# Kernel optimization log

Measured on AMD Instinct MI355X. Metric: run time of the kernel, lower is better.

The kernel has to match this reference:

```python
"""Hybrid bidirectional backbone for a diffusion / flow-matching generator over latent tokens (2 layers).

Inputs:  x (BATCH, SEQ, D_MODEL) noisy latent tokens on a flattened grid (row = t // GRID_W, col = t % GRID_W);
         c (BATCH, D_MODEL) conditioning vector; ctx (BATCH, CTX_LEN, D_MODEL) context tokens;
         c_ctx (D_MODEL,) learned modulation vector for context tokens; plus all layer weights.
Output:  (BATCH, SEQ, D_MODEL) latent stream after the final RMSNorm.
Layer 0: one combined projection feeding multi-head latent attention (8 heads) and a bidirectional mLSTM (4 heads);
Layer 1: one combined projection feeding bidirectional gated linear attention (4 heads) and 2-D neighbourhood attention (8 heads).
Each layer: adaLN-modulated RMSNorm -> mixer heads -> concat -> * SiLU(gate path) -> output projection -> gated residual.
Context tokens are an un-noised prefix: same weights, modulated by c_ctx, read only context; latent tokens read context + latent.
"""
import jax, jax.numpy as jnp
from jax import lax
import numpy as np

D_MODEL = 1024
BATCH = 8
SEQ = 4096
DEPTH = 2

GRID_W = 64
CTX_LEN = 256
EPS = 1e-6
ATTN_QBLOCK = 128
ROPE_BASE = 10000.0

MLA_HEADS = 8
MLA_Q_RANK = 384
MLA_KV_RANK = 256
MLA_NOPE = 64
MLA_ROPE = 32
MLA_V = 64
ROPE_PAIRS = MLA_ROPE // 4
MLSTM_HEADS = 4
MLSTM_DH = 128
MLSTM_CONV = 3
MLSTM_CHUNK = 64
GLA_HEADS = 4
GLA_DK = 64
GLA_DV = 128
GLA_GATE_RANK = 16
GLA_TAU = 16.0
GLA_CHUNK = 64
NA_HEADS = 8
NA_DH = 64
NA_KH = 8
NA_KW = 16

BRANCH_A = MLA_HEADS * MLA_V
BRANCH_B = MLSTM_HEADS * MLSTM_DH
BRANCH_C = GLA_HEADS * GLA_DV
BRANCH_D = NA_HEADS * NA_DH
EVEN_SPLITS = (MLA_Q_RANK, MLA_KV_RANK, MLA_ROPE, BRANCH_B, BRANCH_B, BRANCH_B, BRANCH_B, 4 * MLSTM_HEADS, BRANCH_A + BRANCH_B)
ODD_SPLITS = (GLA_HEADS * GLA_DK, GLA_HEADS * GLA_DK, BRANCH_C, 2 * GLA_GATE_RANK, BRANCH_D, BRANCH_D, BRANCH_D, BRANCH_C + BRANCH_D)
EVEN_IN = sum(EVEN_SPLITS)
ODD_IN = sum(ODD_SPLITS)


def split_cols(a, sizes):
    return jnp.split(a, np.cumsum(sizes)[:-1].tolist(), axis=-1)


def rmsnorm(x, g):
    xf = x.astype(jnp.float32)
    xf = xf * lax.rsqrt(jnp.mean(xf * xf, axis=-1, keepdims=True) + EPS)
    return xf.astype(x.dtype) * g


def head_rmsnorm(x, g, n_heads):
    B, T, W = x.shape
    return rmsnorm(x.reshape(B, T, n_heads, W // n_heads), g.reshape(n_heads, -1)).reshape(B, T, W)


def to_heads(a, n_heads):
    B, T, W = a.shape
    return a.reshape(B, T, n_heads, W // n_heads).transpose(0, 2, 1, 3)


def merge_heads(a):
    B, H, T, d = a.shape
    return a.transpose(0, 2, 1, 3).reshape(B, T, H * d)


def centred_dwconv(x, w, b):
    K = w.shape[0]
    T = x.shape[1]
    pad = K // 2
    xp = jnp.pad(x, ((0, 0), (pad, K - 1 - pad), (0, 0)))
    y = xp[:, 0:T] * w[0]
    for j in range(1, K):
        y = y + xp[:, j:j + T] * w[j]
    return y + b


def rope2d_tables(S):
    t = jnp.arange(S)
    inv = 1.0 / (ROPE_BASE ** (jnp.arange(ROPE_PAIRS, dtype=jnp.float32) / ROPE_PAIRS))
    ang = jnp.concatenate([(t // GRID_W)[:, None] * inv, (t % GRID_W)[:, None] * inv], axis=-1)
    return jnp.cos(ang), jnp.sin(ang)


def apply_rope2d(x, cos, sin):
    cos = cos.astype(x.dtype)
    sin = sin.astype(x.dtype)
    parts = []
    for a in range(2):
        y = x[..., a * 2 * ROPE_PAIRS:(a + 1) * 2 * ROPE_PAIRS]
        y1, y2 = y[..., :ROPE_PAIRS], y[..., ROPE_PAIRS:]
        ca = cos[:, a * ROPE_PAIRS:(a + 1) * ROPE_PAIRS]
        sa = sin[:, a * ROPE_PAIRS:(a + 1) * ROPE_PAIRS]
        parts += [y1 * ca - y2 * sa, y2 * ca + y1 * sa]
    return jnp.concatenate(parts, axis=-1)


def to_chunks(a, L):
    B, H, T = a.shape[:3]
    return jnp.moveaxis(a.reshape(B, H, T // L, L, *a.shape[3:]), 2, 0)


def from_chunks(a):
    nc, B, H, L = a.shape[:4]
    return jnp.moveaxis(a, 0, 2).reshape(B, H, nc * L, *a.shape[4:])


def block_attention(q, k, v, scale):
    B, H, S, dq = q.shape
    nb = S // ATTN_QBLOCK
    qb = jnp.moveaxis(q.reshape(B, H, nb, ATTN_QBLOCK, dq), 2, 0)

    def one_block(qi):
        s = jnp.einsum('bhqd,bhkd->bhqk', qi, k).astype(jnp.float32) * scale
        p = jax.nn.softmax(s, axis=-1).astype(v.dtype)
        return jnp.einsum('bhqk,bhkd->bhqd', p, v)

    o = lax.map(one_block, qb)
    return jnp.moveaxis(o, 0, 2).reshape(B, H, S, v.shape[-1])


def mlstm_chunked(q, k, v, ig, lf, state):
    '''Chunkwise mLSTM. q,k [B,H,T,dk] (q pre-scaled), v [B,H,T,dv], ig input-gate preactivation [B,H,T],
    lf log forget gate [B,H,T]; state (C [B,H,dk,dv], n [B,H,dk], m [B,H]) with C, n stored scaled by exp(-m).'''
    L = MLSTM_CHUNK
    causal = jnp.tril(jnp.ones((L, L), dtype=bool))

    def step(carry, xs):
        C, n, m = carry
        qc, kc, vc, ic, fc = xs
        b = jnp.cumsum(fc, axis=-1)
        logw = jnp.where(causal, b[..., :, None] - b[..., None, :] + ic[..., None, :], -jnp.inf)
        inter = b + m[..., None]
        m_t = jnp.maximum(inter, jnp.max(logw, axis=-1))
        w_intra = jnp.exp(logw - m_t[..., None])
        w_inter = jnp.exp(inter - m_t)
        qk = jnp.einsum('bhtd,bhsd->bhts', qc, kc) * w_intra
        num = jnp.einsum('bhts,bhsv->bhtv', qk, vc) + w_inter[..., None] * jnp.einsum('bhtd,bhdv->bhtv', qc, C)
        den = jnp.sum(qk, axis=-1) + w_inter * jnp.einsum('bhtd,bhd->bht', qc, n)
        h = num / jnp.maximum(jnp.abs(den), jnp.exp(-m_t))[..., None]
        b_last = b[..., -1]
        logk = b_last[..., None] - b + ic
        m_new = jnp.maximum(b_last + m, jnp.max(logk, axis=-1))
        carry_decay = jnp.exp(b_last + m - m_new)
        kw = jnp.exp(logk - m_new[..., None])[..., None] * kc
        C = carry_decay[..., None, None] * C + jnp.einsum('bhsd,bhsv->bhdv', kw, vc)
        n = carry_decay[..., None] * n + jnp.sum(kw, axis=2)
        return (C, n, m_new), h

    xs = tuple(to_chunks(a.astype(jnp.float32), L) for a in (q, k, v, ig, lf))
    state, h = lax.scan(step, state, xs)
    return from_chunks(h), state


def gla_chunked(q, k, v, lg, S0):
    '''Chunkwise gated linear attention: S_t = diag(alpha_t) S_{t-1} + k_t^T v_t, o_t = q_t S_t.
    q,k [B,H,T,dk], v [B,H,T,dv], lg = log alpha [B,H,T,dk]; S0 [B,H,dk,dv].'''
    L = GLA_CHUNK
    causal = jnp.tril(jnp.ones((L, L), dtype=bool))

    def step(S, xs):
        qc, kc, vc, gc = xs
        bcum = jnp.cumsum(gc, axis=2)
        rel = bcum[:, :, :, None, :] - bcum[:, :, None, :, :]
        decay = jnp.exp(jnp.where(causal[:, :, None], rel, -jnp.inf))
        att = jnp.einsum('bhtd,bhsd,bhtsd->bhts', qc, kc, decay)
        o = jnp.einsum('bhts,bhsv->bhtv', att, vc) + jnp.einsum('bhtd,bhdv->bhtv', qc * jnp.exp(bcum), S)
        b_last = bcum[:, :, -1:]
        S_new = jnp.exp(b_last[:, :, 0])[..., None] * S + jnp.einsum('bhsd,bhsv->bhdv', kc * jnp.exp(b_last - bcum), vc)
        return S_new, o

    xs = tuple(to_chunks(a.astype(jnp.float32), L) for a in (q, k, v, lg))
    S, o = lax.scan(step, S0, xs)
    return from_chunks(o), S


def bidirectional_scan(chunk_fn, init_state, shared_c, gates_c, shared_l, gates_l):
    '''Per direction: scan the context from init_state, then scan the latent tokens starting from that
    direction's final context state. shared_*: direction-independent [B,H,T,...]; gates_*: [2,B,H,T,...].
    Returns the sums of the two directions for context and latent outputs.'''
    outs_c, outs_l = [], []
    for d in range(2):
        if d == 0:
            f = lambda a: a
        else:
            f = lambda a: jnp.flip(a, axis=2)
        hc, st = chunk_fn(*[f(a) for a in shared_c], *[f(g[d]) for g in gates_c], init_state)
        hl, _ = chunk_fn(*[f(a) for a in shared_l], *[f(g[d]) for g in gates_l], st)
        outs_c.append(f(hc))
        outs_l.append(f(hl))
    return outs_c[0] + outs_c[1], outs_l[0] + outs_l[1]


def neighbourhood_attention(q, k, v, k_ctx, v_ctx, rpb, rows):
    '''2-D neighbourhood attention on the latent grid plus all context keys in one softmax.
    q,k,v [B,H,S,d]; k_ctx, v_ctx [B,H,N,d]; rpb [H, 2*NA_KH-1, 2*NA_KW-1].'''
    B, H, S, d = q.shape
    kh = min(NA_KH, rows)
    qg = q.reshape(B, H, rows, GRID_W, d)
    kg = k.reshape(B, H, rows, GRID_W, d)
    vg = v.reshape(B, H, rows, GRID_W, d)
    r_idx = jnp.arange(rows)
    c_idx = jnp.arange(GRID_W)
    win_rows = jnp.clip(r_idx - kh // 2, 0, rows - kh)[:, None] + jnp.arange(kh)
    win_cols = jnp.clip(c_idx - NA_KW // 2, 0, GRID_W - NA_KW)[:, None] + jnp.arange(NA_KW)
    dcol = win_cols - c_idx[:, None] + (NA_KW - 1)
    scale = d ** -0.5
    n_loc = kh * NA_KW

    def one_row(r):
        rws = win_rows[r]
        drow = rws - r + (NA_KH - 1)
        bias = rpb[:, drow[None, :, None], dcol[:, None, :]].astype(jnp.float32)
        qr = qg[:, :, r]
        kw = kg[:, :, rws][:, :, :, win_cols]
        vw = vg[:, :, rws][:, :, :, win_cols]
        s_loc = jnp.einsum('bhcd,bhicjd->bhcij', qr, kw).astype(jnp.float32) * scale + bias
        s_ctx = jnp.einsum('bhcd,bhnd->bhcn', qr, k_ctx).astype(jnp.float32) * scale
        logits = jnp.concatenate([s_loc.reshape(B, H, GRID_W, n_loc), s_ctx], axis=-1)
        p = jax.nn.softmax(logits, axis=-1).astype(v.dtype)
        p_loc = p[..., :n_loc].reshape(B, H, GRID_W, kh, NA_KW)
        return jnp.einsum('bhcij,bhicjd->bhcd', p_loc, vw) + jnp.einsum('bhcn,bhnd->bhcd', p[..., n_loc:], v_ctx)

    o = lax.map(one_row, r_idx)
    return jnp.moveaxis(o, 0, 2).reshape(B, H, S, d)


def mla_mlstm_mixer(u_lat, u_ctx, cos, sin, w_in, q_norm, w_uq, kv_norm, w_ukv, conv_w, conv_b, b_i, b_f, h_norm, w_out, need_ctx):
    def project(u, rotate):
        B, T, _ = u.shape
        cq, ckv, k_rope, mq, mk, mv, mo, gates, z = split_cols(u @ w_in, EVEN_SPLITS)
        q = to_heads(rmsnorm(cq, q_norm) @ w_uq, MLA_HEADS)
        kv = to_heads(rmsnorm(ckv, kv_norm) @ w_ukv, MLA_HEADS)
        q_nope, q_rope = q[..., :MLA_NOPE], q[..., MLA_NOPE:]
        k_nope, v = kv[..., :MLA_NOPE], kv[..., MLA_NOPE:]
        k_rope = k_rope[:, None]
        if rotate:
            q_rope = apply_rope2d(q_rope, cos, sin)
            k_rope = apply_rope2d(k_rope, cos, sin)
        q = jnp.concatenate([q_nope, q_rope], axis=-1)
        k = jnp.concatenate([k_nope, jnp.broadcast_to(k_rope, (B, MLA_HEADS, T, MLA_ROPE))], axis=-1)
        qk = jax.nn.silu(centred_dwconv(jnp.concatenate([mq, mk], axis=-1), conv_w, conv_b))
        mq = to_heads(qk[..., :BRANCH_B], MLSTM_HEADS) * MLSTM_DH ** -0.5
        mk = to_heads(qk[..., BRANCH_B:], MLSTM_HEADS)
        mv = to_heads(mv, MLSTM_HEADS)
        g = gates.reshape(B, T, 2, 2, MLSTM_HEADS).astype(jnp.float32)
        ig = (g[:, :, :, 0] + b_i).transpose(2, 0, 3, 1)
        lf = jax.nn.log_sigmoid(g[:, :, :, 1] + b_f).transpose(2, 0, 3, 1)
        return (q, k, v), (mq, mk, mv), (ig, lf), mo, z

    (qa_l, ka_l, va_l), seq_l, gates_l, mo_l, z_l = project(u_lat, True)
    (qa_c, ka_c, va_c), seq_c, gates_c, mo_c, z_c = project(u_ctx, False)
    scale = (MLA_NOPE + MLA_ROPE) ** -0.5
    a_lat = block_attention(qa_l, jnp.concatenate([ka_c, ka_l], axis=2), jnp.concatenate([va_c, va_l], axis=2), scale)
    B = u_lat.shape[0]
    init = (jnp.zeros((B, MLSTM_HEADS, MLSTM_DH, MLSTM_DH), jnp.float32),
            jnp.zeros((B, MLSTM_HEADS, MLSTM_DH), jnp.float32),
            jnp.zeros((B, MLSTM_HEADS), jnp.float32))
    h_c, h_l = bidirectional_scan(mlstm_chunked, init, seq_c, gates_c, seq_l, gates_l)

    def combine(a, h, mo, z, dtype):
        hm = head_rmsnorm(jax.nn.sigmoid(mo.astype(jnp.float32)) * merge_heads(h), h_norm, MLSTM_HEADS).astype(dtype)
        return (jnp.concatenate([merge_heads(a), hm], axis=-1) * jax.nn.silu(z)) @ w_out

    y_lat = combine(a_lat, h_l, mo_l, z_l, u_lat.dtype)
    y_ctx = None
    if need_ctx:
        y_ctx = combine(block_attention(qa_c, ka_c, va_c, scale), h_c, mo_c, z_c, u_ctx.dtype)
    return y_lat, y_ctx


def gla_na_mixer(u_lat, u_ctx, rows, w_in, w_gate, b_gate, gla_norm, rpb, w_out, need_ctx):
    def project(u):
        B, T, _ = u.shape
        gq, gk, gv, ga, nq, nk, nv, z = split_cols(u @ w_in, ODD_SPLITS)
        ga = ga.reshape(B, T, 2, GLA_GATE_RANK)
        lg = jax.nn.log_sigmoid(jnp.einsum('btdr,drk->dbtk', ga, w_gate).astype(jnp.float32) + b_gate[:, None, None]) / GLA_TAU
        lg = lg.reshape(2, B, T, GLA_HEADS, GLA_DK).transpose(0, 1, 3, 2, 4)
        seq = (to_heads(gq, GLA_HEADS) * GLA_DK ** -0.5, to_heads(gk, GLA_HEADS), to_heads(gv, GLA_HEADS))
        na = (to_heads(nq, NA_HEADS), to_heads(nk, NA_HEADS), to_heads(nv, NA_HEADS))
        return seq, (lg,), na, z

    seq_l, gates_l, (nq_l, nk_l, nv_l), z_l = project(u_lat)
    seq_c, gates_c, (nq_c, nk_c, nv_c), z_c = project(u_ctx)
    B = u_lat.shape[0]
    init = jnp.zeros((B, GLA_HEADS, GLA_DK, GLA_DV), jnp.float32)
    o_c, o_l = bidirectional_scan(gla_chunked, init, seq_c, gates_c, seq_l, gates_l)
    na_l = neighbourhood_attention(nq_l, nk_l, nv_l, nk_c, nv_c, rpb, rows)

    def combine(o, na, z, dtype):
        g = head_rmsnorm(merge_heads(o), gla_norm, GLA_HEADS).astype(dtype)
        return (jnp.concatenate([g, merge_heads(na)], axis=-1) * jax.nn.silu(z)) @ w_out

    y_lat = combine(o_l, na_l, z_l, u_lat.dtype)
    y_ctx = None
    if need_ctx:
        y_ctx = combine(o_c, block_attention(nq_c, nk_c, nv_c, NA_DH ** -0.5), z_c, u_ctx.dtype)
    return y_lat, y_ctx


def setup_inputs(seed: int = 0) -> dict:
    key = jax.random.key(seed)
    keys = iter(jax.random.split(key, 32))

    def rnd(shape, s):
        return jax.random.normal(next(keys), shape, jnp.float32) * s

    def gain(n):
        return 1.0 + rnd((n,), 0.05)

    D = D_MODEL
    return {
        'x': rnd((BATCH, SEQ, D), 1.0),
        'c': rnd((BATCH, D), 1.0),
        'ctx': rnd((BATCH, CTX_LEN, D), 1.0),
        'c_ctx': rnd((D,), 1.0),
        'l0_norm': gain(D),
        'l0_w_mod': rnd((D, 3 * D), 0.5 * D ** -0.5),
        'l0_b_mod': rnd((3 * D,), 0.02),
        'l0_w_in': rnd((D, EVEN_IN), D ** -0.5),
        'l0_mla_q_norm': gain(MLA_Q_RANK),
        'l0_mla_w_uq': rnd((MLA_Q_RANK, MLA_HEADS * (MLA_NOPE + MLA_ROPE)), MLA_Q_RANK ** -0.5),
        'l0_mla_kv_norm': gain(MLA_KV_RANK),
        'l0_mla_w_ukv': rnd((MLA_KV_RANK, MLA_HEADS * (MLA_NOPE + MLA_V)), MLA_KV_RANK ** -0.5),
        'l0_mlstm_conv_w': rnd((MLSTM_CONV, 2 * BRANCH_B), MLSTM_CONV ** -0.5),
        'l0_mlstm_conv_b': rnd((2 * BRANCH_B,), 0.02),
        'l0_mlstm_b_i': rnd((2, MLSTM_HEADS), 0.1),
        'l0_mlstm_b_f': jnp.linspace(3.0, 6.0, MLSTM_HEADS)[None] + rnd((2, MLSTM_HEADS), 0.1),
        'l0_mlstm_norm': gain(BRANCH_B),
        'l0_w_out': rnd((BRANCH_A + BRANCH_B, D), (BRANCH_A + BRANCH_B) ** -0.5),
        'l1_norm': gain(D),
        'l1_w_mod': rnd((D, 3 * D), 0.5 * D ** -0.5),
        'l1_b_mod': rnd((3 * D,), 0.02),
        'l1_w_in': rnd((D, ODD_IN), D ** -0.5),
        'l1_gla_w_gate': rnd((2, GLA_GATE_RANK, GLA_HEADS * GLA_DK), GLA_GATE_RANK ** -0.5),
        'l1_gla_b_gate': rnd((2, GLA_HEADS * GLA_DK), 0.5),
        'l1_gla_norm': gain(BRANCH_C),
        'l1_na_rpb': rnd((NA_HEADS, 2 * NA_KH - 1, 2 * NA_KW - 1), 0.1),
        'l1_w_out': rnd((BRANCH_C + BRANCH_D, D), (BRANCH_C + BRANCH_D) ** -0.5),
        'final_norm': gain(D),
    }


def reference(x, c, ctx, c_ctx,
              l0_norm, l0_w_mod, l0_b_mod, l0_w_in, l0_mla_q_norm, l0_mla_w_uq, l0_mla_kv_norm, l0_mla_w_ukv,
              l0_mlstm_conv_w, l0_mlstm_conv_b, l0_mlstm_b_i, l0_mlstm_b_f, l0_mlstm_norm, l0_w_out,
              l1_norm, l1_w_mod, l1_b_mod, l1_w_in, l1_gla_w_gate, l1_gla_b_gate, l1_gla_norm, l1_na_rpb, l1_w_out,
              final_norm):
    S = x.shape[1]
    rows = S // GRID_W
    cos, sin = rope2d_tables(S)
    norms = (l0_norm, l1_norm)
    mods = ((l0_w_mod, l0_b_mod), (l1_w_mod, l1_b_mod))
    mixer_params = (
        (l0_w_in, l0_mla_q_norm, l0_mla_w_uq, l0_mla_kv_norm, l0_mla_w_ukv, l0_mlstm_conv_w, l0_mlstm_conv_b,
         l0_mlstm_b_i, l0_mlstm_b_f, l0_mlstm_norm, l0_w_out),
        (l1_w_in, l1_gla_w_gate, l1_gla_b_gate, l1_gla_norm, l1_na_rpb, l1_w_out),
    )
    h_lat, h_ctx = x, ctx
    for layer in range(DEPTH):
        need_ctx = layer < DEPTH - 1
        w_mod, b_mod = mods[layer]
        shift_l, scale_l, gate_l = jnp.split(jax.nn.silu(c) @ w_mod + b_mod, 3, axis=-1)
        shift_c, scale_c, gate_c = jnp.split(jax.nn.silu(c_ctx) @ w_mod + b_mod, 3, axis=-1)
        u_lat = rmsnorm(h_lat, norms[layer]) * (1 + scale_l[:, None]) + shift_l[:, None]
        u_ctx = rmsnorm(h_ctx, norms[layer]) * (1 + scale_c) + shift_c
        if layer % 2 == 0:
            y_lat, y_ctx = mla_mlstm_mixer(u_lat, u_ctx, cos, sin, *mixer_params[layer], need_ctx=need_ctx)
        else:
            y_lat, y_ctx = gla_na_mixer(u_lat, u_ctx, rows, *mixer_params[layer], need_ctx=need_ctx)
        h_lat = h_lat + gate_l[:, None] * y_lat
        if need_ctx:
            h_ctx = h_ctx + gate_c * y_ctx
    return rmsnorm(h_lat, final_norm)
```

## Files before the change

kernel.hip:

```cpp
#ifndef HOST_TEST
#include <hip/hip_runtime.h>
#include <hip/hip_cooperative_groups.h>
#include <cstdio>
#include <cstdint>
namespace cg = cooperative_groups;
#endif

#if defined(SMALL_CFG)
constexpr int DM = 128, NB = 2, SEQ = 256, GW = 16, CTX = 64, MLA_H = 2, QR = 48, KVR = 32, ML_H = 2, GLA_H = 2, NA_H = 2;
#elif defined(MED_CFG)
constexpr int DM = 256, NB = 1, SEQ = 1024, GW = 64, CTX = 256, MLA_H = 8, QR = 384, KVR = 256, ML_H = 4, GLA_H = 4, NA_H = 8;
#else
constexpr int DM = 1024, NB = 8, SEQ = 4096, GW = 64, CTX = 256, MLA_H = 8, QR = 384, KVR = 256, ML_H = 4, GLA_H = 4, NA_H = 8;
#endif
constexpr int NOPE = 64, ROPE = 32, VD = 64, QD = 96, ML_D = 128, GLA_DK = 64, GLA_DV = 128, GRANK = 16, NA_D = 64, NA_KH = 8, NA_KW = 16;
constexpr float EPS = 1e-6f;
constexpr int BRA = MLA_H * VD, BRB = ML_H * ML_D, BRC = GLA_H * GLA_DV, BRD = NA_H * NA_D;
constexpr int TB = CTX + SEQ, M = NB * TB, MLAT = NB * SEQ, NV = NB + 1, GROWS = SEQ / GW;
constexpr int QW = MLA_H * QD, KVW = MLA_H * (NOPE + VD);
constexpr int S0_CQ = 0, S0_CKV = QR, S0_KR = QR + KVR, S0_MQ = S0_KR + ROPE, S0_MK = S0_MQ + BRB, S0_MV = S0_MK + BRB, S0_MO = S0_MV + BRB,
              S0_G = S0_MO + BRB, S0_Z = S0_G + 4 * ML_H, N0 = S0_Z + BRA + BRB;
constexpr int P0_CQ = 0, P0_CKV = QR, P0_MQ = QR + KVR, P0_MK = P0_MQ + BRB, P0_MV = P0_MK + BRB, P0_MO = P0_MV + BRB, P0_Z = P0_MO + BRB,
              P0_KR = P0_Z + BRA + BRB, P0_G = P0_KR + ROPE;
static_assert(P0_G + 4 * ML_H == N0, "layer-0 column map");
constexpr int S1_GQ = 0, S1_GK = GLA_H * GLA_DK, S1_GV = 2 * GLA_H * GLA_DK, S1_GA = S1_GV + BRC, S1_NQ = S1_GA + 2 * GRANK, S1_NK = S1_NQ + BRD,
              S1_NV = S1_NK + BRD, S1_Z = S1_NV + BRD, N1 = S1_Z + BRC + BRD;
constexpr int P1_GQ = 0, P1_GK = S1_GK, P1_GV = S1_GV, P1_NQ = S1_GA, P1_NK = P1_NQ + BRD, P1_NV = P1_NK + BRD, P1_Z = P1_NV + BRD, P1_GA = P1_Z + BRC + BRD;
static_assert(P1_GA + 2 * GRANK == N1, "layer-1 column map");
constexpr int NMAX = N0 > N1 ? N0 : N1;
constexpr int LDP = (NMAX + 255) / 256 * 256;
constexpr float LOG2E = 1.4426950408889634f;
constexpr float C2Q = 0.10206207261596575f * LOG2E;
constexpr int NTHREADS = 512;
constexpr int RPOS = GW > GROWS ? GW : GROWS;
constexpr int CW0 = BRA + BRB, CW1 = BRC + BRD;
constexpr int LDA = (DM > CW0 ? (DM > CW1 ? DM : CW1) : (CW0 > CW1 ? CW0 : CW1));

__device__ __forceinline__ int l0_src(int j) {
  if (j < P0_MQ) return j;
  if (j < P0_Z) return S0_MQ + (j - P0_MQ);
  if (j < P0_KR) return S0_Z + (j - P0_Z);
  if (j < P0_G) return S0_KR + (j - P0_KR);
  if (j < N0) return S0_G + (j - P0_G);
  return -1;
}
__device__ __forceinline__ int l1_src(int j) {
  if (j < P1_NQ) return j;
  if (j < P1_Z) return S1_NQ + (j - P1_NQ);
  if (j < P1_GA) return S1_Z + (j - P1_Z);
  if (j < N1) return S1_GA + (j - P1_GA);
  return -1;
}

typedef unsigned short bf16_t;
#ifdef HOST_TEST
static inline float fast_exp(float x) { return expf(x); }
static inline float fast_log(float x) { return logf(x); }
#else
__device__ __forceinline__ float fast_exp(float x) { return __expf(x); }
__device__ __forceinline__ float fast_log(float x) { return __logf(x); }
#endif
__device__ __forceinline__ float bf2f(bf16_t h) { unsigned u = (unsigned)h << 16; float f; __builtin_memcpy(&f, &u, 4); return f; }
__device__ __forceinline__ bf16_t f2bf(float f) { unsigned u; __builtin_memcpy(&u, &f, 4); return (bf16_t)((u + 0x7fffu + ((u >> 16) & 1u)) >> 16); }
__device__ __forceinline__ float silu_f(float x) { return x / (1.f + fast_exp(-x)); }
__device__ __forceinline__ float sigmoid_f(float x) { return 1.f / (1.f + fast_exp(-x)); }
__device__ __forceinline__ float log_sigmoid_f(float x) { return fminf(x, 0.f) - log1pf(fast_exp(-fabsf(x))); }

struct Params {
  const float *x, *c, *ctx, *c_ctx;
  const float *l0_norm, *l0_w_mod, *l0_b_mod, *l0_w_in, *q_norm, *w_uq, *kv_norm, *w_ukv, *conv_w, *conv_b, *b_i, *b_f, *h_norm, *l0_w_out;
  const float *l1_norm, *l1_w_mod, *l1_b_mod, *l1_w_in, *w_gate, *b_gate, *gla_norm, *rpb, *l1_w_out, *final_norm;
  float* out;
  float *modv;
  float *sw;
  float *ssq0, *ssq1;
  float *ssq_q, *ssq_kv;
  float *ssq2;
  float *gm1;
  float *ropet;
  float *scanst;
  bf16_t *Wt0, *Wt1, *Wo0, *Wo1, *Wq, *Wkv;
  bf16_t *A0;
  bf16_t *A1;
  bf16_t *mqc, *mkc;
  bf16_t *Pb;
  bf16_t *qb, *kn, *vb;
  bf16_t *Hf, *Hb;
  int ph_lo, ph_hi;
};

__device__ __forceinline__ long gtid() { return (long)blockIdx.x * blockDim.x + threadIdx.x; }
__device__ __forceinline__ long gsize() { return (long)gridDim.x * blockDim.x; }

__device__ __forceinline__ size_t hoff(int c, size_t row, size_t NR) { return ((size_t)(c >> 5) * NR + row) * 32 + (c & 31); }
__device__ __forceinline__ int row_variant(int m) { const int b = m / TB, t = m % TB; return t < CTX ? NB : b; }
__device__ __forceinline__ const float* row_input(const Params& p, int m) {
  const int b = m / TB, t = m % TB;
  return t < CTX ? p.ctx + ((size_t)b * CTX + t) * DM : p.x + ((size_t)b * SEQ + (t - CTX)) * DM;
}
__device__ __forceinline__ float rope_inv(int i) { return exp2f(-(float)i * (13.287712379549449f / 8.f)); }

__device__ __forceinline__ void nv_mod_l(const Params& p, const int l, const float* __restrict__ w, const float* __restrict__ b) {
  for (long idx = gtid(); idx < (long)NV * 3 * DM; idx += gsize()) {
    const int v = (int)(idx / (3 * DM)), j = (int)(idx % (3 * DM));
    const float* cv = p.c + (size_t)(v < NB ? v : 0) * DM;
    float acc = b[j];
    for (int k = 0; k < DM; ++k) { const float cc = v < NB ? cv[k] : p.c_ctx[k]; acc += silu_f(cc) * w[(size_t)k * 3 * DM + j]; }
    p.modv[(size_t)l * NV * 3 * DM + idx] = acc;
  }
}
__device__ __forceinline__ void nv_mod(const Params& p) {
  nv_mod_l(p, 0, p.l0_w_mod, p.l0_b_mod);
  nv_mod_l(p, 1, p.l1_w_mod, p.l1_b_mod);
  for (long i = gtid(); i < M; i += gsize()) { p.ssq_q[i] = 0.f; p.ssq_kv[i] = 0.f; p.ssq1[i] = 0.f; p.ssq0[i] = 0.f; if (i < MLAT) p.ssq2[i] = 0.f; }
}
__device__ __forceinline__ void nv_prep0(const Params& p) {
  for (long m = gtid(); m < M; m += gsize()) {
    const float* xr = row_input(p, (int)m); const int v = row_variant((int)m);
    const float* sc = p.modv + ((size_t)0 * NV + v) * 3 * DM + DM;
    float ss = 0.f;
    for (int k = 0; k < DM; ++k) { const float xv = xr[k]; ss += xv * xv; p.A0[(size_t)m * LDA + k] = f2bf(xv * p.l0_norm[k] * (1.f + sc[k])); }
    p.ssq0[m] = ss;
  }
}
template <int L> __device__ __forceinline__ void nv_sw_l(const Params& p, const float* __restrict__ w) {
  constexpr int NO = L ? N1 : N0;
  for (long idx = gtid(); idx < (long)NV * LDP; idx += gsize()) {
    const int v = (int)(idx / LDP), j = (int)(idx % LDP);
    const int src = L ? l1_src(j) : l0_src(j);
    const float* sh = p.modv + ((size_t)L * NV + v) * 3 * DM;
    float acc = 0.f;
    if (src >= 0) for (int k = 0; k < DM; ++k) acc += sh[k] * w[(size_t)k * NO + src];
    p.sw[(size_t)L * NV * LDP + idx] = acc;
  }
}
__device__ __forceinline__ void nv_sw(const Params& p) { nv_sw_l<0>(p, p.l0_w_in); nv_sw_l<1>(p, p.l1_w_in); }
template <int l> __device__ __forceinline__ void nv_gemm_in(const Params& p) {
  constexpr int NO = l ? N1 : N0; const float* __restrict__ w = l ? p.l1_w_in : p.l0_w_in; const bf16_t* __restrict__ A = l ? p.A1 : p.A0; const float* __restrict__ ssq = l ? p.ssq1 : p.ssq0;
  for (long idx = gtid(); idx < (long)(M / 4) * NO; idx += gsize()) {
    const int j = (int)(idx % NO), mg = (int)(idx / NO);
    const int src = l ? l1_src(j) : l0_src(j);
    const bool rope = (l == 0) && j >= P0_KR && j < P0_KR + ROPE && ((mg * 4) % TB) >= CTX;
    int jj = 0, src2 = src; if (rope) { jj = j - P0_KR; src2 = ((jj & 15) < 8) ? src + 8 : src - 8; }
    float acc[4] = {0.f, 0.f, 0.f, 0.f}, acc2[4] = {0.f, 0.f, 0.f, 0.f};
    for (int k = 0; k < DM; ++k) {
      const float wv = w[(size_t)k * NO + src], wv2 = w[(size_t)k * NO + src2];
#pragma unroll
      for (int r = 0; r < 4; ++r) { const float a = bf2f(A[(size_t)(mg * 4 + r) * LDA + k]); acc[r] += a * wv; acc2[r] += a * wv2; }
    }
#pragma unroll
    for (int r = 0; r < 4; ++r) {
      const int m = mg * 4 + r, v = row_variant(m);
      const float rstd = rsqrtf(ssq[m] * (1.f / DM) + EPS);
      const float* swv = p.sw + ((size_t)l * NV + v) * LDP;
      float val = rstd * acc[r] + swv[j];
      if (rope) {
        const int j2 = ((jj & 15) < 8) ? j + 8 : j - 8;
        const float val2 = rstd * acc2[r] + swv[j2];
        const int tl = (m % TB) - CTX, pos = (jj < 16) ? tl / GW : tl % GW;
        const float ang = (float)pos * rope_inv(jj & 7); const float cs = cosf(ang), sn = sinf(ang);
        val = ((jj & 15) < 8) ? val * cs - val2 * sn : val * cs + val2 * sn;
      }
      p.Pb[(size_t)m * LDP + j] = f2bf(val);
      if (l == 0 && j < QR) atomicAdd(&p.ssq_q[m], val * val); else if (l == 0 && j < QR + KVR) atomicAdd(&p.ssq_kv[m], val * val);
    }
  }
}
// ... 365 lines not shown
        cur = nxt; cA = nA; cB = nB; ++ui;
        if constexpr (ALIGN_EPI) { if (wr == 1) PG8_BAR; }
    }
    PG8_WAIT_V(0);
    if constexpr (!ALIGN_EPI) { if (wr == 0) PG8_BAR; }
    PG8_BAR;
    if constexpr (Epi::AFTER_DRAIN) { E.fused(acc, cur, wr, wc, fr, fq, lds, wid, lane); S.done(cur); }
#undef PG8_SA
#undef PG8_SB
#undef PG8_STAGE
#undef PG8_LDA
#undef PG8_LDB
#undef PG8_MMA
#undef PG8_WAIT_V
#undef PG8_WAIT_L
#undef PG8_BAR
#undef PG8_SCHED
}
}
#else
namespace pg8 {
typedef unsigned short bf16_t;
constexpr int BM = 256, BK = 64, HALF = 128, STAGE_BYTES = 131072, NXCD = 8, WGM = 8;
struct Unit { int pm, pn; };
struct Gemm { const bf16_t* A; const bf16_t* Bt; int M, N, K, lda, ldb; };
struct StaticOrder {
    int nM, nN, nwg, G, c;
    void init(int M, int N, int G_, int c_) { nM = M / BM; nN = N / BM; nwg = nM * nN; G = G_; c = c_; }
    bool next(int i, Unit& u) const {
        const long L = (long)i * G + c; if (L >= nwg) return false;
        int wgid = (int)L; { const int q = nwg / NXCD, r = nwg % NXCD, xcd = wgid % NXCD, off = wgid / NXCD; wgid = (xcd < r ? xcd * (q + 1) : r * (q + 1) + (xcd - r) * q) + off; }
        const int nig = WGM * nN, gid = wgid / nig, fm = gid * WGM, gsz = (nM - fm) < WGM ? (nM - fm) : WGM;
        u.pm = fm + ((wgid % nig) % gsz); u.pn = (wgid % nig) / gsz; return true;
    }
};
template <class Epi, class Sched, bool ALIGN_EPI = false, bool SP2 = false>
static void gemm_phase(unsigned char*, const Gemm g, const Sched& S, const Epi& E) {
    const int tid = threadIdx.x, wid = tid >> 6, lane = tid & 63, wr = wid >> 2, wc = wid & 3, fr = lane & 15, fq = lane >> 4;
    Unit cur;
    for (int ui = 0; S.next(ui, cur); ++ui) {
        f32x4 acc[2][2][4][2];
        for (int ai = 0; ai < 2; ++ai) for (int bj = 0; bj < 2; ++bj) for (int m = 0; m < 4; ++m) for (int n = 0; n < 2; ++n) for (int e = 0; e < 4; ++e) {
            const int row = cur.pm * 256 + ai * 128 + wr * 64 + m * 16 + fr;
            const int col = cur.pn * 256 + bj * 128 + wc * 32 + (Epi::PERM ? 8 * fq + 4 * n + e : 16 * n + 4 * fq + e);
            float sum = 0.f; for (int k = 0; k < g.K; ++k) sum += bf2f(g.A[(size_t)row * g.lda + k]) * bf2f(g.Bt[(size_t)col * g.ldb + k]);
            acc[ai][bj][m][n][e] = sum; }
        E(acc, cur, wr, wc, fr, fq);
    }
}
}
#define PG8_LAS
#endif
typedef float f32x4_t __attribute__((ext_vector_type(4)));
typedef unsigned u32x4_t __attribute__((ext_vector_type(4)));
typedef unsigned u32x2_t __attribute__((ext_vector_type(2)));
#ifdef HOST_TEST
__device__ __forceinline__ unsigned pk2bf(float lo, float hi) { return (unsigned)f2bf(lo) | ((unsigned)f2bf(hi) << 16); }
#else
__device__ __forceinline__ unsigned pk2bf(float lo, float hi) { unsigned r; asm volatile("v_cvt_pk_bf16_f32 %0, %1, %2" : "=v"(r) : "v"(lo), "v"(hi)); return r; }
#endif

template <int MODE>
__device__ __forceinline__ void fp_wt(const float* __restrict__ W, const float* __restrict__ kscale, bf16_t* __restrict__ Wt, const int K, const int NO, const int NP) {
  for (long idx = gtid(); idx < (long)NP * (K / 8); idx += gsize()) {
    const int n = (int)(idx % NP), kc = (int)(idx / NP);
    const int src = MODE == 0 ? l0_src(n) : (MODE == 1 ? l1_src(n) : (n < NO ? n : -1));
    float v[8];
#pragma unroll
    for (int i = 0; i < 8; ++i) { v[i] = src >= 0 ? W[(size_t)(kc * 8 + i) * NO + src] : 0.f; if (MODE == 2 && kscale) v[i] *= kscale[kc * 8 + i]; }
    u32x4_t o; o.x = pk2bf(v[0], v[1]); o.y = pk2bf(v[2], v[3]); o.z = pk2bf(v[4], v[5]); o.w = pk2bf(v[6], v[7]);
    *(u32x4_t*)(Wt + (size_t)n * K + kc * 8) = o;
  }
}
__device__ __forceinline__ void fp_mod(const Params& p, float* ldsf) {
  float* sc = ldsf;
  float* red = ldsf + NV * DM;
  const int tid = threadIdx.x, jl = tid & 63, ks = tid >> 6;
  for (int i = tid; i < NV * DM; i += NTHREADS) sc[i] = silu_f(i < NB * DM ? p.c[i] : p.c_ctx[i - NB * DM]);
  __syncthreads();
  constexpr int NJB = 3 * DM / 64, KS = DM / 8;
  for (int item = blockIdx.x; item < 2 * NJB; item += gridDim.x) {
    const int l = item / NJB, j = (item % NJB) * 64 + jl;
    const float* w = l ? p.l1_w_mod : p.l0_w_mod; const float* bm = l ? p.l1_b_mod : p.l0_b_mod;
    float acc[NV];
#pragma unroll
    for (int v = 0; v < NV; ++v) acc[v] = 0.f;
    for (int k = ks * KS; k < (ks + 1) * KS; ++k) { const float wv = w[(size_t)k * 3 * DM + j];
#pragma unroll
      for (int v = 0; v < NV; ++v) acc[v] += sc[v * DM + k] * wv; }
#pragma unroll
    for (int v = 0; v < NV; ++v) red[(ks * NV + v) * 64 + jl] = acc[v];
    __syncthreads();
    for (int o = tid; o < NV * 64; o += NTHREADS) { const int v = o / 64, jj = o % 64; float t = bm[(item % NJB) * 64 + jj];
#pragma unroll
      for (int q = 0; q < 8; ++q) t += red[(q * NV + v) * 64 + jj];
      p.modv[((size_t)l * NV + v) * 3 * DM + (item % NJB) * 64 + jj] = t; }
    __syncthreads();
  }
}

template <int L> __device__ __forceinline__ void fp_sw_l(const Params& p, float* ldsf, const float* __restrict__ w) {
  float* sh = ldsf;
  float* red = ldsf + NV * DM;
  const int tid = threadIdx.x, jl = tid & 63, ks = tid >> 6;
  for (int i = tid; i < NV * DM; i += NTHREADS) { const int v = i / DM, k = i % DM; sh[i] = p.modv[((size_t)L * NV + v) * 3 * DM + k]; }
  __syncthreads();
  constexpr int NJB = LDP / 64, KS = DM / 8, NO = L ? N1 : N0;
  for (int item = blockIdx.x; item < NJB; item += gridDim.x) {
    const int j = item * 64 + jl;
    const int src = L ? l1_src(j) : l0_src(j);
    float acc[NV];
#pragma unroll
    for (int v = 0; v < NV; ++v) acc[v] = 0.f;
    if (src >= 0) {
#pragma unroll 8
      for (int k = ks * KS; k < (ks + 1) * KS; ++k) { const float wv = w[(size_t)k * NO + src];
#pragma unroll
        for (int v = 0; v < NV; ++v) acc[v] += sh[v * DM + k] * wv; } }
#pragma unroll
    for (int v = 0; v < NV; ++v) red[(ks * NV + v) * 64 + jl] = acc[v];
    __syncthreads();
    for (int o = tid; o < NV * 64; o += NTHREADS) { const int v = o / 64, jj = o % 64; float t = 0.f;
#pragma unroll
      for (int q = 0; q < 8; ++q) t += red[(q * NV + v) * 64 + jj];
      p.sw[((size_t)L * NV + v) * LDP + item * 64 + jj] = t; }
    __syncthreads();
  }
  __syncthreads();
}
__device__ __forceinline__ void fp_sw(const Params& p, float* ldsf) { fp_sw_l<0>(p, ldsf, p.l0_w_in); fp_sw_l<1>(p, ldsf, p.l1_w_in); }
__device__ __forceinline__ void fp_zero(const Params& p) {
  for (long i = gtid(); i < (long)RPOS * 8; i += gsize()) { const int pos = (int)(i / 8), e = (int)(i % 8); float sn, cs; sincosf((float)pos * rope_inv(e), &sn, &cs); p.ropet[i] = cs; p.ropet[RPOS * 8 + i] = sn; }
  for (long i = gtid(); i < M; i += gsize()) { p.ssq_q[i] = 0.f; p.ssq_kv[i] = 0.f; p.ssq1[i] = 0.f; p.ssq0[i] = 0.f; if (i < MLAT) p.ssq2[i] = 0.f; }
}
__device__ __forceinline__ float wave_sum(float v) {
#pragma unroll
  for (int o = 1; o < 64; o <<= 1) v += __shfl_xor(v, o);
  return v;
}
__device__ __forceinline__ void fp_prep0(const Params& p) {
  const int lane = threadIdx.x & 63, gw = (int)(gtid() >> 6), ngw = (int)(gsize() >> 6);
  for (int m = gw; m < M; m += ngw) {
    const float* xr = row_input(p, m); const int v = row_variant(m);
    const float* sc = p.modv + ((size_t)0 * NV + v) * 3 * DM + DM;
    float ss = 0.f;
    for (int c = lane * 4; c < DM; c += 256) {
      const f32x4_t xv = *(const f32x4_t*)(xr + c), g = *(const f32x4_t*)(p.l0_norm + c), s1 = *(const f32x4_t*)(sc + c);
      ss += xv.x * xv.x + xv.y * xv.y + xv.z * xv.z + xv.w * xv.w;
      u32x2_t o; o.x = pk2bf(xv.x * g.x * (1.f + s1.x), xv.y * g.y * (1.f + s1.y)); o.y = pk2bf(xv.z * g.z * (1.f + s1.z), xv.w * g.w * (1.f + s1.w));
      *(u32x2_t*)(p.A0 + (size_t)m * LDA + c) = o; }
    ss = wave_sum(ss);
    if (lane == 0) p.ssq0[m] = ss;
  }
}
__device__ __forceinline__ void fp_gm1(const Params& p) {
  for (long idx = gtid(); idx < (long)NV * DM; idx += gsize()) { const int v = (int)(idx / DM), k = (int)(idx % DM);
    p.gm1[idx] = p.l1_norm[k] * (1.f + p.modv[((size_t)1 * NV + v) * 3 * DM + DM + k]); }
}

__device__ __forceinline__ void rope8(const float* __restrict__ ropet, f32x4_t& v0, f32x4_t& v1, const int fq, const int tl) {
  const int pos = fq < 2 ? tl / GW : tl % GW; const bool first = (fq & 1) == 0;
  const f32x4_t c0 = *(const f32x4_t*)(ropet + pos * 8), c1 = *(const f32x4_t*)(ropet + pos * 8 + 4), s0 = *(const f32x4_t*)(ropet + RPOS * 8 + pos * 8), s1 = *(const f32x4_t*)(ropet + RPOS * 8 + pos * 8 + 4);
#pragma unroll
  for (int e = 0; e < 8; ++e) {
    const float own = e < 4 ? v0[e & 3] : v1[e & 3]; const float oth = __shfl_xor(own, 16);
    const float cs = e < 4 ? c0[e & 3] : c1[e & 3], sn = e < 4 ? s0[e & 3] : s1[e & 3];
    const float r = first ? own * cs - oth * sn : own * cs + oth * sn;
    if (e < 4) v0[e & 3] = r; else v1[e & 3] = r;
  }
}
template <int L> struct EpiIn {
  static constexpr bool PERM = true, AFTER_DRAIN = false;
  bf16_t* Pb; const float* ssq; const float* sw; float* ssq_q; float* ssq_kv; const float* ropet;
  __device__ __forceinline__ void operator()(const f32x4_t (&acc)[2][2][4][2], const pg8::Unit& u, int wr, int wc, int fr, int fq) const {
    const int r0 = u.pm * 256, tt = r0 % TB, b = r0 / TB; const bool latent = tt >= CTX; const int v = latent ? b : NB;
    const float* swv = sw + (size_t)v * LDP;
    float rstd[2][4];
#pragma unroll
    for (int ai = 0; ai < 2; ++ai)
#pragma unroll
      for (int m = 0; m < 4; ++m) rstd[ai][m] = rsqrtf(ssq[r0 + ai * 128 + wr * 64 + m * 16 + fr] * (1.f / DM) + EPS);
#pragma unroll
    for (int bj = 0; bj < 2; ++bj) {
      const int cg = u.pn * 256 + bj * 128 + wc * 32, c0 = cg + 8 * fq;
      const f32x4_t s0 = *(const f32x4_t*)(swv + c0), s1 = *(const f32x4_t*)(swv + c0 + 4);
      const bool is_rope = L == 0 && cg == P0_KR && latent;
      const int seg = L == 0 ? (cg < QR ? 1 : (cg < QR + KVR ? 2 : 0)) : 0;
#pragma unroll
      for (int ai = 0; ai < 2; ++ai)
#pragma unroll
        for (int m = 0; m < 4; ++m) {
          const int row = r0 + ai * 128 + wr * 64 + m * 16 + fr;
          f32x4_t v0 = acc[ai][bj][m][0] * rstd[ai][m] + s0, v1 = acc[ai][bj][m][1] * rstd[ai][m] + s1;
          if (seg) { float q = v0.x * v0.x + v0.y * v0.y + v0.z * v0.z + v0.w * v0.w + v1.x * v1.x + v1.y * v1.y + v1.z * v1.z + v1.w * v1.w;
            q += __shfl_xor(q, 16); q += __shfl_xor(q, 32); if (fq == 0) atomicAdd(seg == 1 ? &ssq_q[row] : &ssq_kv[row], q); }
          if (is_rope) rope8(ropet, v0, v1, fq, tt - CTX + ai * 128 + wr * 64 + m * 16 + fr);
          u32x4_t o; o.x = pk2bf(v0.x, v0.y); o.y = pk2bf(v0.z, v0.w); o.z = pk2bf(v1.x, v1.y); o.w = pk2bf(v1.z, v1.w);
          *(u32x4_t*)(Pb + (size_t)row * LDP + c0) = o;
        }
    }
  }
};
struct EpiQ {
  static constexpr bool PERM = true, AFTER_DRAIN = false;
  bf16_t* qb; const float* ssq_q; const float* ropet;
  __device__ __forceinline__ void operator()(const f32x4_t (&acc)[2][2][4][2], const pg8::Unit& u, int wr, int wc, int fr, int fq) const {
    const int r0 = u.pm * 256, tt = r0 % TB; const bool latent = tt >= CTX;
    float rsv[2][4];
#pragma unroll
    for (int ai = 0; ai < 2; ++ai)
#pragma unroll
      for (int m = 0; m < 4; ++m) rsv[ai][m] = rsqrtf(ssq_q[r0 + ai * 128 + wr * 64 + m * 16 + fr] * (1.f / QR) + EPS);
#pragma unroll
    for (int bj = 0; bj < 2; ++bj) {
      const int cg = u.pn * 256 + bj * 128 + wc * 32, c0 = cg + 8 * fq;
      const bool is_rope = latent && ((cg / 32) % 3 == 2);
#pragma unroll
      for (int ai = 0; ai < 2; ++ai)
#pragma unroll
        for (int m = 0; m < 4; ++m) {
          const int row = r0 + ai * 128 + wr * 64 + m * 16 + fr;
          const float rs = rsv[ai][m];
          f32x4_t v0 = acc[ai][bj][m][0] * rs, v1 = acc[ai][bj][m][1] * rs;
          if (is_rope) rope8(ropet, v0, v1, fq, tt - CTX + ai * 128 + wr * 64 + m * 16 + fr);
          v0 = v0 * C2Q; v1 = v1 * C2Q;
          u32x4_t o; o.x = pk2bf(v0.x, v0.y); o.y = pk2bf(v0.z, v0.w); o.z = pk2bf(v1.x, v1.y); o.w = pk2bf(v1.z, v1.w);
          if (c0 < QW) *(u32x4_t*)(qb + (size_t)row * QW + c0) = o;
        }
    }
  }
};
struct EpiKV {
  static constexpr bool PERM = true, AFTER_DRAIN = false;
  bf16_t* kn; bf16_t* vb; const float* ssq_kv;
  __device__ __forceinline__ void operator()(const f32x4_t (&acc)[2][2][4][2], const pg8::Unit& u, int wr, int wc, int fr, int fq) const {
    const int r0 = u.pm * 256;
    float rsv[2][4];
#pragma unroll
    for (int ai = 0; ai < 2; ++ai)
#pragma unroll
      for (int m = 0; m < 4; ++m) rsv[ai][m] = rsqrtf(ssq_kv[r0 + ai * 128 + wr * 64 + m * 16 + fr] * (1.f / KVR) + EPS);
#pragma unroll
    for (int bj = 0; bj < 2; ++bj) {
      const int cg = u.pn * 256 + bj * 128 + wc * 32, G = cg / 32, hh = G / 4, part = G % 4;
      bf16_t* dst = (part < 2 ? kn : vb) + hh * 64 + (part & 1) * 32 + 8 * fq;
#pragma unroll
      for (int ai = 0; ai < 2; ++ai)
#pragma unroll
        for (int m = 0; m < 4; ++m) {
          const int row = r0 + ai * 128 + wr * 64 + m * 16 + fr;
          const float rs = rsv[ai][m];
          const f32x4_t v0 = acc[ai][bj][m][0] * rs, v1 = acc[ai][bj][m][1] * rs;
          u32x4_t o; o.x = pk2bf(v0.x, v0.y); o.y = pk2bf(v0.z, v0.w); o.z = pk2bf(v1.x, v1.y); o.w = pk2bf(v1.z, v1.w);
          if (cg < KVW) *(u32x4_t*)(dst + (size_t)row * BRA) = o;
        }
    }
  }
};
#ifndef EPI_MB
#define EPI_MB 2
#endif
struct EpiOut0 {
  static constexpr bool PERM = false, AFTER_DRAIN = false;
  const float* x; const float* ctx; const float* modv; const float* gm1; float* out; bf16_t* A1; float* ssq1;
  __device__ __forceinline__ void operator()(const f32x4_t (&acc)[2][2][4][2], const pg8::Unit& u, int wr, int wc, int fr, int fq) const {
    const int r0 = u.pm * 256, tt = r0 % TB, b = r0 / TB; const bool latent = tt >= CTX; const int v = latent ? b : NB;
    const float* gate = modv + ((size_t)0 * NV + v) * 3 * DM + 2 * DM; const float* gm = gm1 + (size_t)v * DM;
    const int cb = u.pn * 256 + wc * 32 + fq * 4;
    f32x4_t gt[2][2], gv[2][2];
#pragma unroll
    for (int bj = 0; bj < 2; ++bj)
#pragma unroll
      for (int n = 0; n < 2; ++n) { gt[bj][n] = *(const f32x4_t*)(gate + cb + bj * 128 + n * 16); gv[bj][n] = *(const f32x4_t*)(gm + cb + bj * 128 + n * 16); }
    const float* xb = latent ? x + ((size_t)b * SEQ + (tt - CTX)) * DM : ctx + ((size_t)b * CTX + tt) * DM;
    float* ob = latent ? out + ((size_t)b * SEQ + (tt - CTX)) * DM : out;
#pragma unroll
    for (int ai = 0; ai < 2; ++ai)
#pragma unroll
      for (int mb = 0; mb < 4; mb += EPI_MB) {
        f32x4_t xv[EPI_MB][2][2];
#pragma unroll
        for (int mm = 0; mm < EPI_MB; ++mm)
#pragma unroll
          for (int bj = 0; bj < 2; ++bj)
#pragma unroll
            for (int n = 0; n < 2; ++n) xv[mm][bj][n] = *(const f32x4_t*)(xb + (unsigned)((ai * 128 + wr * 64 + (mb + mm) * 16 + fr) * DM + cb + bj * 128 + n * 16));
#pragma unroll
        for (int mm = 0; mm < EPI_MB; ++mm) {
          const int m = mb + mm, rl = ai * 128 + wr * 64 + m * 16 + fr, row = r0 + rl; float q = 0.f;
#pragma unroll
          for (int bj = 0; bj < 2; ++bj)
#pragma unroll
            for (int n = 0; n < 2; ++n) {
              const int co = cb + bj * 128 + n * 16;
              const f32x4_t h1 = xv[mm][bj][n] + gt[bj][n] * acc[ai][bj][m][n];
              q += h1.x * h1.x + h1.y * h1.y + h1.z * h1.z + h1.w * h1.w;
              if (latent) *(f32x4_t*)(ob + (unsigned)(rl * DM + co)) = h1;
              const f32x4_t a = h1 * gv[bj][n];
              u32x2_t o; o.x = pk2bf(a.x, a.y); o.y = pk2bf(a.z, a.w);
              *(u32x2_t*)(A1 + (size_t)row * LDA + co) = o;
            }
          q += __shfl_xor(q, 16); q += __shfl_xor(q, 32); if (fq == 0) atomicAdd(&ssq1[row], q);
        }
      }
  }
};
struct EpiOut1 {
  static constexpr bool PERM = false, AFTER_DRAIN = false;
  const float* modv; float* out; float* ssq2;
  __device__ __forceinline__ void operator()(const f32x4_t (&acc)[2][2][4][2], const pg8::Unit& u, int wr, int wc, int fr, int fq) const {
    const int r0 = u.pm * 256, b = r0 / SEQ;
    const float* gate = modv + ((size_t)1 * NV + b) * 3 * DM + 2 * DM;
    const int cb = u.pn * 256 + wc * 32 + fq * 4;
    f32x4_t gt[2][2];
#pragma unroll
    for (int bj = 0; bj < 2; ++bj)
#pragma unroll
      for (int n = 0; n < 2; ++n) gt[bj][n] = *(const f32x4_t*)(gate + cb + bj * 128 + n * 16);
    float* ob = out + (size_t)r0 * DM;
#pragma unroll
    for (int ai = 0; ai < 2; ++ai)
#pragma unroll
      for (int mb = 0; mb < 4; mb += EPI_MB) {
        f32x4_t xv[EPI_MB][2][2];
#pragma unroll
        for (int mm = 0; mm < EPI_MB; ++mm)
#pragma unroll
          for (int bj = 0; bj < 2; ++bj)
#pragma unroll
            for (int n = 0; n < 2; ++n) xv[mm][bj][n] = *(const f32x4_t*)(ob + (unsigned)((ai * 128 + wr * 64 + (mb + mm) * 16 + fr) * DM + cb + bj * 128 + n * 16));
#pragma unroll
        for (int mm = 0; mm < EPI_MB; ++mm) {
          const int m = mb + mm, rl = ai * 128 + wr * 64 + m * 16 + fr; float q = 0.f;
#pragma unroll
          for (int bj = 0; bj < 2; ++bj)
#pragma unroll
            for (int n = 0; n < 2; ++n) {
              const f32x4_t h2 = xv[mm][bj][n] + gt[bj][n] * acc[ai][bj][m][n];
              q += h2.x * h2.x + h2.y * h2.y + h2.z * h2.z + h2.w * h2.w;
              *(f32x4_t*)(ob + (unsigned)(rl * DM + cb + bj * 128 + n * 16)) = h2;
            }
          q += __shfl_xor(q, 16); q += __shfl_xor(q, 32); if (fq == 0) atomicAdd(&ssq2[r0 + rl], q);
        }
      }
  }
};
template <class Epi> __device__ __forceinline__ void run_gemm(unsigned char* lds, const bf16_t* A, int lda, const bf16_t* Bt, int ldb, int Mr, int N, int K, const Epi& E) {
  pg8::Gemm g{A, Bt, Mr, N, K, lda, ldb}; pg8::StaticOrder S; S.init(Mr, N, (int)gridDim.x, (int)blockIdx.x);
  pg8::gemm_phase<Epi, pg8::StaticOrder, true, true>((PG8_LAS unsigned char*)lds, g, S, E);
}
__device__ __forceinline__ void fp_final(const Params& p) {
  const int lane = threadIdx.x & 63, gw = (int)(gtid() >> 6), ngw = (int)(gsize() >> 6);
  for (int ml = gw; ml < MLAT; ml += ngw) {
    const float rstd = rsqrtf(p.ssq2[ml] * (1.f / DM) + EPS); float* r = p.out + (size_t)ml * DM;
    for (int c = lane * 4; c < DM; c += 256) { const f32x4_t h = *(const f32x4_t*)(r + c), g = *(const f32x4_t*)(p.final_norm + c); *(f32x4_t*)(r + c) = h * rstd * g; }
  }
}


typedef short bf16x8_t __attribute__((ext_vector_type(8)));
typedef short s16x4_t __attribute__((ext_vector_type(4)));
typedef float f32x16_t __attribute__((ext_vector_type(16)));
#ifdef HOST_TEST
#define SBAR()
#define MFMA_ASM_PAD()
#define LGKM_WAIT()
#define VM_WAIT3()
#define VM_WAIT0()
__device__ __forceinline__ unsigned cvtpk(float lo, float hi) { return pk2bf(lo, hi); }
#define MFMA32(a, b, c) shim_mfma_32x32x16(a, b, c)
#define MFMA16(a, b, c) shim_mfma_16x16x32(a, b, c)
#define TR_READ(vb, OFF) shim_tr_read((vb) + (OFF))
#define LDS_ADDR(ptr) ((int)((const unsigned char*)(ptr) - g_lds_base))
#define EXP2F(x) exp2f(x)
#define RCPF(x) (1.f / (x))
#else
#define SBAR() __builtin_amdgcn_sched_barrier(0)
#define MFMA_ASM_PAD() do { __builtin_amdgcn_sched_barrier(0); asm volatile("s_nop 15\n\ts_nop 3" ::: "memory"); __builtin_amdgcn_sched_barrier(0); } while (0)
#define LGKM_WAIT() asm volatile("s_waitcnt lgkmcnt(0)" ::: "memory")
#define VM_WAIT3() asm volatile("s_waitcnt vmcnt(3)" ::: "memory")
#define VM_WAIT0() asm volatile("s_waitcnt vmcnt(0)" ::: "memory")
__device__ __forceinline__ unsigned cvtpk(float lo, float hi) { unsigned r; asm volatile("v_cvt_pk_bf16_f32 %0, %1, %2" : "=v"(r) : "v"(lo), "v"(hi)); return r; }
#define MFMA32(a, b, c) __builtin_amdgcn_mfma_f32_32x32x16_bf16(a, b, c, 0, 0, 0)
#define MFMA16(a, b, c) __builtin_amdgcn_mfma_f32_16x16x32_bf16(a, b, c, 0, 0, 0)
template <int OFF> __device__ __forceinline__ s16x4_t tr_read_dev(int vb) { s16x4_t r; asm volatile("ds_read_b64_tr_b16 %0, %1 offset:%2" : "=&v"(r) : "v"(vb), "i"(OFF) : "memory"); return r; }
#define TR_READ(vb, OFF) tr_read_dev<OFF>(vb)
#define LDS_ADDR(ptr) ((int)(uintptr_t)(ptr))
#define EXP2F(x) __builtin_amdgcn_exp2f(x)
#define RCPF(x) __builtin_amdgcn_rcpf(x)
#endif
namespace att {
constexpr int NW = 8, QBLK = 32, KVBLK = 64;
constexpr int SHM_K = KVBLK * 256, SHM_V = KVBLK * 128 * 2;
constexpr int NBUF = 3;
constexpr int OFF_V = 0, OFF_K = NBUF * SHM_V, OFF_WS = NBUF * SHM_V + NBUF * SHM_K, LDS_ATT = OFF_WS + NW * 64 * 4;
constexpr float THR2 = 11.5f;
#define KSWZ(row, colB) ((row) * 256 + ((colB) ^ (((row) & 7) << 4)))
__device__ __forceinline__ int crow(int r, int hi) { return (r & 3) + 8 * (r >> 2) + 4 * hi; }
__device__ __forceinline__ void partialSM(f32x16_t& p0, f32x16_t& p1, float& m_reg, float& mn, float& alpha) {
  float pmax = p0[0];
#pragma unroll
// ... 95 lines not shown
    SBAR(); qkt(pA0, pA1, K_lds + bn * SHM_K, qr, r32, hi);
    finishSM(pB0, pB1, alB, l_reg, pa0, pa1, pa2, pa3); SBAR();
    if (j + 3 < NT) SLOAD(sA, (j + 3) * KVBLK); SBAR();
    pv_d0(o, vb0 + bc * SHM_V, pa0, pa1, pa2, pa3); partialSM(pA0, pA1, m_reg, mnA, alA);
    VM_WAIT3(); SWRITE(bw, sB);
    RESC(alA); __syncthreads(); ROT();
  }
  SBAR(); qkt(pB0, pB1, K_lds + bn * SHM_K, qr, r32, hi);
  finishSM(pA0, pA1, alA, l_reg, pa0, pa1, pa2, pa3); SBAR();
  pv_d0(o, vb0 + bc * SHM_V, pa0, pa1, pa2, pa3); partialSM(pB0, pB1, m_reg, mnB, alB);
  RESC(alB);
  finishSM(pB0, pB1, alB, l_reg, pa0, pa1, pa2, pa3); SBAR();
  pv_d0(o, vb0 + bn * SHM_V, pa0, pa1, pa2, pa3);
  __syncthreads();
#undef ROT
  if (hi == 0) li_l[r32] = l_reg;
  WAVE_LDS_SYNC();
  float rli[16];
#pragma unroll
  for (int r = 0; r < 16; ++r) rli[r] = RCPF(li_l[crow(r, hi)]);
  WAVE_LDS_SYNC();
#pragma unroll
  for (int r = 0; r < 16; ++r) { const unsigned orow = (unsigned)(wid * QBLK + crow(r, hi));
#pragma unroll
    for (int d0 = 0; d0 < 2; ++d0) { const unsigned col = (unsigned)(d0 * 32 + r32); const float z = bf2f(Zb[orow * LDP + col]);
      Ob[orow * LDA + col] = f2bf(o[d0][r] * rli[r] * silu_f(z)); } }
#undef SLOAD
#undef SWRITE
#undef RESC
#undef OPAQUE_TID
}
}
__device__ __forceinline__ void fp_attn(const Params& p, unsigned char* lds) {
  const int G = (int)gridDim.x, bx = (int)blockIdx.x; const int vcu = (G % 8 == 0) ? (bx % 8) * (G / 8) + bx / 8 : bx;
  constexpr int QPB = SEQ / 256, NLAT = NB * MLA_H * QPB, NCTXU = NB * MLA_H;
#pragma unroll 1
  for (int u = vcu; u < NLAT + NCTXU; u += G) {
    int b, h, t0, nkeys;
    if (u < NLAT) { const int bh = u / QPB, qblk = u % QPB; b = bh / MLA_H; h = bh % MLA_H; t0 = CTX + qblk * 256; nkeys = TB; }
    else { const int bh = u - NLAT; b = bh / MLA_H; h = bh % MLA_H; t0 = 0; nkeys = CTX; }
    const size_t m0 = (size_t)b * TB + t0, k0 = (size_t)b * TB;
    att::attn_unit(p.qb + m0 * QW + h * QD, p.kn + k0 * BRA + h * NOPE, p.Pb + k0 * LDP + P0_KR, p.vb + k0 * BRA + h * VD, nkeys,
                   p.A0 + m0 * LDA + h * VD, p.Pb + m0 * LDP + P0_Z + h * VD, lds);
  }
}


namespace scan {
constexpr int VT_LD = 72;
constexpr int NSEG = 8;
struct WaveLds { bf16_t vt[32 * VT_LD]; float Tg[64], Te1[64], Te2[64], Tw2[64], Tden[64], Tinv[64]; int Trow[64]; float Tn[128]; };
static_assert(sizeof(WaveLds) % 16 == 0, "per-wave LDS block alignment");
constexpr int ST_STRIDE = 4096 + 128 + 8;
__device__ __forceinline__ float wave_psum(float v, int lane) {
#pragma unroll
  for (int d = 1; d < 64; d <<= 1) { const float o = __shfl_up(v, d); if (lane >= d) v += o; }
  return v;
}
__device__ __forceinline__ float wave_pmax(float v, int lane) {
#pragma unroll
  for (int d = 1; d < 64; d <<= 1) { const float o = __shfl_up(v, d); if (lane >= d) v = fmaxf(v, o); }
  return v;
}
__device__ __forceinline__ int crow(int r, int hi) { return (r & 3) + 8 * (r >> 2) + 4 * hi; }
__device__ __forceinline__ bf16x8_t acc_frag(const f32x16_t& x, int s) {
  u32x4_t w = {cvtpk(x[8 * s + 0], x[8 * s + 1]), cvtpk(x[8 * s + 2], x[8 * s + 3]), cvtpk(x[8 * s + 4], x[8 * s + 5]), cvtpk(x[8 * s + 6], x[8 * s + 7])};
  return __builtin_bit_cast(bf16x8_t, w);
}
__device__ __forceinline__ bf16x8_t pk4_frag(const f32x16_t& P, int base) {
  const unsigned a0 = cvtpk(P[base + 0], P[base + 1]), a1 = cvtpk(P[base + 2], P[base + 3]), b0 = cvtpk(P[base + 4], P[base + 5]), b1 = cvtpk(P[base + 6], P[base + 7]);
  auto r0 = __builtin_amdgcn_permlane32_swap(a0, b0, false, false); auto r1 = __builtin_amdgcn_permlane32_swap(a1, b1, false, false);
  u32x4_t w = {(unsigned)r0[0], (unsigned)r1[0], (unsigned)r0[1], (unsigned)r1[1]}; return __builtin_bit_cast(bf16x8_t, w);
}
typedef short s16x4v __attribute__((ext_vector_type(4)));
__device__ __forceinline__ bf16x8_t ld_nat(const bf16_t* p) { return *reinterpret_cast<const bf16x8_t*>(p); }
__device__ __forceinline__ bf16x8_t ld_perm(const bf16_t* p, int hi) {
  const s16x4v a = *reinterpret_cast<const s16x4v*>(p + 4 * hi), b = *reinterpret_cast<const s16x4v*>(p + 8 + 4 * hi);
  return (bf16x8_t){a[0], a[1], a[2], a[3], b[0], b[1], b[2], b[3]};
}
__device__ __forceinline__ void seg_range(int seg, int& c0, int& nc) { constexpr int nch = TB / 64, base = nch / NSEG, rem = nch % NSEG; c0 = seg * base + (seg < rem ? seg : rem); nc = base + (seg < rem ? 1 : 0); }

template <bool FULL>
__device__ __forceinline__ void mlstm_chunk(const Params& p, WaveLds& L, const int b, const int h, const int dir, const int vs, const int pc,
                                            f32x16_t (&C)[4], float (&nk)[4], float& m, float& bsum, const int lane) {
  const int r32 = lane & 31, hi = lane >> 5;
  const int mrow_l = b * TB + seq_token(pc * 64 + lane, dir);
  const int mr[2] = {b * TB + seq_token(pc * 64 + r32, dir), b * TB + seq_token(pc * 64 + 32 + r32, dir)};
  const bf16_t* Kb[2] = {p.mkc + (size_t)mr[0] * BRB + h * ML_D, p.mkc + (size_t)mr[1] * BRB + h * ML_D};
  const bf16_t* Qb[2] = {p.mqc + (size_t)mr[0] * BRB + h * ML_D, p.mqc + (size_t)mr[1] * BRB + h * ML_D};
  const bf16_t* pg = p.Pb + (size_t)mrow_l * LDP + P0_G + dir * 2 * ML_H + h;
  const float ig = bf2f(pg[0]) + p.b_i[dir * ML_H + h];
  const float lf = log_sigmoid_f(bf2f(pg[ML_H]) + p.b_f[dir * ML_H + h]);
  const float bc = wave_psum(lf, lane), g = ig - bc, pm = wave_pmax(g, lane);
  const float pm63 = __shfl(pm, 63), blast = __shfl(bc, 63), mm63 = fmaxf(m, pm63);
  { const bf16_t* vr = p.Pb + (size_t)mrow_l * LDP + P0_MV + h * ML_D + vs * 32;
#pragma unroll
    for (int c = 0; c < 4; ++c) { const bf16x8_t v8 = ld_nat(vr + c * 8);
#pragma unroll
      for (int e = 0; e < 8; ++e) L.vt[(c * 8 + e) * VT_LD + lane] = (bf16_t)v8[e]; } }
  L.Tw2[lane] = fast_exp(g - mm63);
  MFMA_ASM_PAD();
  float qn = 0.f, expmt = 0.f;
  if (FULL) {
    const float mm = fmaxf(m, pm);
    L.Tg[lane] = g; L.Te1[lane] = fast_exp(pm - mm); L.Te2[lane] = fast_exp(m - mm); L.Trow[lane] = mrow_l; expmt = fast_exp(-(bc + mm));
    const bf16_t* qrow = p.mqc + (size_t)mrow_l * BRB + h * ML_D;
#pragma unroll 4
    for (int c = 0; c < 16; ++c) { const bf16x8_t q8 = ld_nat(qrow + c * 8);
#pragma unroll
      for (int e = 0; e < 8; ++e) qn += bf2f((bf16_t)q8[e]) * L.Tn[c * 8 + e]; }
  }
  WAVE_LDS_SYNC();
  if (FULL) {
    f32x16_t O[2], Y[2];
#pragma unroll
    for (int tblk = 0; tblk < 2; ++tblk) {
#pragma unroll
      for (int r = 0; r < 16; ++r) { O[tblk][r] = 0.f; Y[tblk][r] = 0.f; }
      const int t = r32 + 32 * tblk; const float pm_t = __shfl(pm, t); float denl = 0.f;
#pragma unroll
      for (int sblk = 0; sblk <= tblk; ++sblk) {
        f32x16_t S;
#pragma unroll
        for (int r = 0; r < 16; ++r) S[r] = 0.f;
#pragma unroll
        for (int st = 0; st < 8; ++st) S = MFMA32(ld_nat(Kb[sblk] + 16 * st + 8 * hi), ld_nat(Qb[tblk] + 16 * st + 8 * hi), S);
#pragma unroll
        for (int r = 0; r < 16; ++r) { const int sidx = crow(r, hi) + 32 * sblk; const float w = fast_exp(L.Tg[sidx] - pm_t); const float pr = (sidx <= t) ? S[r] * w : 0.f; S[r] = pr; denl += pr; }
        const bf16x8_t pa0 = pk4_frag(S, 0), pa1 = pk4_frag(S, 8);
        O[tblk] = MFMA32(pa0, ld_nat(L.vt + r32 * VT_LD + 32 * sblk + 8 * hi), O[tblk]);
        O[tblk] = MFMA32(pa1, ld_nat(L.vt + r32 * VT_LD + 32 * sblk + 16 + 8 * hi), O[tblk]);
      }
      denl += __shfl_xor(denl, 32);
      if (hi == 0) L.Tden[t] = denl;
#pragma unroll
      for (int kblk = 0; kblk < 4; ++kblk)
#pragma unroll
        for (int s2 = 0; s2 < 2; ++s2) Y[tblk] = MFMA32(ld_perm(Qb[tblk] + 32 * kblk + 16 * s2, hi), acc_frag(C[kblk], s2), Y[tblk]);
    }
    WAVE_LDS_SYNC();
    { const float den = L.Te1[lane] * L.Tden[lane] + L.Te2[lane] * qn; L.Tinv[lane] = 1.f / fmaxf(fabsf(den), expmt); }
    WAVE_LDS_SYNC();
    bf16_t* Hout = (dir ? p.Hb : p.Hf) + (size_t)(h * 4 + vs) * M * 32 + r32;
#pragma unroll
    for (int tblk = 0; tblk < 2; ++tblk)
#pragma unroll
      for (int r = 0; r < 16; ++r) { const int t = crow(r, hi) + 32 * tblk;
// ... 76 lines not shown
      if (lane == 0) { st[4096 + 128] = m; st[4096 + 129] = bsum; }
    }
  }
}
}


namespace scan {
constexpr int OFF_TILES = 8 * (int)sizeof(WaveLds);
struct Pre { bf16x8_t tq[4], tk[4], v[4]; float g0, g1; };
constexpr int MQ_LD = ML_D + 8;
constexpr int M_TILE = 64 * MQ_LD;
template <bool LIGHT>
__device__ __forceinline__ void mlstm_prefetch(const Params& p, Pre& R, const int b, const int h, const int dir, const int vs, const int pc, const int gt, const int lane) {
  const int tlo = dir ? seq_token(pc * 64 + 63, dir) : seq_token(pc * 64, dir);
  const size_t m0 = (size_t)b * TB + tlo;
  const bf16_t* qb = p.mqc + m0 * BRB + h * ML_D; const bf16_t* kb = p.mkc + m0 * BRB + h * ML_D;
#pragma unroll
  for (int i = 0; i < 4; ++i) { const int j = gt + 256 * i, row = j >> 4; const unsigned off = (unsigned)((dir ? 63 - row : row) * BRB + (j & 15) * 8); if (!LIGHT) R.tq[i] = ld_nat(qb + off); R.tk[i] = ld_nat(kb + off); }
  if (LIGHT) {
    const unsigned voff = (unsigned)((dir ? 63 - lane : lane) * LDP);
    const bf16_t* vr = p.Pb + m0 * LDP + P0_MV + h * ML_D + vs * 32 + voff;
#pragma unroll
    for (int c = 0; c < 4; ++c) R.v[c] = ld_nat(vr + c * 8);
    const bf16_t* pg = p.Pb + m0 * LDP + P0_G + dir * 2 * ML_H + h + voff;
    R.g0 = bf2f(pg[0]); R.g1 = bf2f(pg[ML_H]);
  }
}
template <bool LIGHT>
__device__ __forceinline__ void mlstm_tiles_to_lds(const Pre& R, bf16_t* Qt, bf16_t* Kt, const int gt) {
#pragma unroll
  for (int i = 0; i < 4; ++i) { const int j = gt + 256 * i, row = j >> 4, c16 = j & 15;
    if (!LIGHT) *reinterpret_cast<bf16x8_t*>(Qt + row * MQ_LD + c16 * 8) = R.tq[i]; *reinterpret_cast<bf16x8_t*>(Kt + row * MQ_LD + c16 * 8) = R.tk[i]; }
}
template <bool FULL>
__device__ __forceinline__ void mlstm_chunk2(const Params& p, WaveLds& L, const bf16_t* Qt, const bf16_t* Kt, Pre& R, const int b, const int h, const int dir, const int vs, const int pc, const int pc_next,
                                             f32x16_t (&C)[4], float (&nk)[4], float& m, float& bsum, const int gt_in, const int lane_in) {
  int lane = lane_in, gt = gt_in;
#ifndef HOST_TEST
  asm volatile("" : "+v"(lane), "+v"(gt));
#endif
  const int r32 = lane & 31, hi = lane >> 5;
  const int mrow_l = b * TB + seq_token(pc * 64 + lane, dir);
  const bf16_t* prow = p.Pb + (size_t)mrow_l * LDP;
  const float ig = (FULL ? bf2f(prow[P0_G + dir * 2 * ML_H + h]) : R.g0) + p.b_i[dir * ML_H + h];
  const float lf = log_sigmoid_f((FULL ? bf2f(prow[P0_G + dir * 2 * ML_H + ML_H + h]) : R.g1) + p.b_f[dir * ML_H + h]);
  { const bf16_t* vr = prow + P0_MV + h * ML_D + vs * 32;
#pragma unroll
    for (int c = 0; c < 4; ++c) { const bf16x8_t v8 = FULL ? ld_nat(vr + c * 8) : R.v[c];
#pragma unroll
      for (int e = 0; e < 8; ++e) L.vt[(c * 8 + e) * VT_LD + lane] = (bf16_t)v8[e]; } }
  if (!FULL && pc_next >= 0) mlstm_prefetch<true>(p, R, b, h, dir, vs, pc_next, gt, lane);
  const float bc = wave_psum(lf, lane), g = ig - bc, pm = wave_pmax(g, lane);
  const float pm63 = __shfl(pm, 63), blast = __shfl(bc, 63), mm63 = fmaxf(m, pm63);
  L.Tw2[lane] = fast_exp(g - mm63);
  MFMA_ASM_PAD();
  float qn = 0.f, expmt = 0.f;
  if (FULL) {
    const float mm = fmaxf(m, pm);
    L.Tg[lane] = g; L.Te2[lane] = fast_exp(m - mm); L.Trow[lane] = mrow_l; expmt = fast_exp(-(bc + mm));
    const bf16_t* qrow = Qt + lane * MQ_LD;
#pragma unroll 4
    for (int c = 0; c < 16; ++c) { const bf16x8_t q8 = ld_nat(qrow + c * 8);
#pragma unroll
      for (int e = 0; e < 8; ++e) qn += bf2f((bf16_t)q8[e]) * L.Tn[c * 8 + e]; }
  }
  WAVE_LDS_SYNC();
  if (FULL) {
    bf16_t* Hout = (dir ? p.Hb : p.Hf) + (size_t)(h * 4 + vs) * M * 32 + r32;
    const float mm_l = fmaxf(m, pm);
#pragma unroll
    for (int tblk = 0; tblk < 2; ++tblk) {
      asm volatile("" ::: "memory");
      f32x16_t A;
#pragma unroll
      for (int r = 0; r < 16; ++r) A[r] = 0.f;
      const int t = r32 + 32 * tblk; const float mm_t = __shfl(mm_l, t); float denl = 0.f;
      const bf16_t* Qb = Qt + (32 * tblk + r32) * MQ_LD;
#pragma unroll
      for (int kblk = 0; kblk < 4; ++kblk)
#pragma unroll
        for (int s2 = 0; s2 < 2; ++s2) A = MFMA32(ld_perm(Qb + 32 * kblk + 16 * s2, hi), acc_frag(C[kblk], s2), A);
#pragma unroll
      for (int r = 0; r < 16; ++r) A[r] *= L.Te2[crow(r, hi) + 32 * tblk];
#pragma unroll
      for (int sblk = 0; sblk <= tblk; ++sblk) {
        asm volatile("" ::: "memory");
        const bf16_t* Kb = Kt + (32 * sblk + r32) * MQ_LD;
        f32x16_t S;
#pragma unroll
        for (int r = 0; r < 16; ++r) S[r] = 0.f;
#pragma unroll
        for (int st = 0; st < 8; ++st) S = MFMA32(ld_nat(Kb + 16 * st + 8 * hi), ld_nat(Qb + 16 * st + 8 * hi), S);
#pragma unroll
        for (int r = 0; r < 16; ++r) { const int sidx = crow(r, hi) + 32 * sblk; const float w = fast_exp(L.Tg[sidx] - mm_t); const float pr = (sidx <= t) ? S[r] * w : 0.f; S[r] = pr; denl += pr; }
        const bf16x8_t pa0 = pk4_frag(S, 0), pa1 = pk4_frag(S, 8);
        A = MFMA32(pa0, ld_nat(L.vt + r32 * VT_LD + 32 * sblk + 8 * hi), A);
        A = MFMA32(pa1, ld_nat(L.vt + r32 * VT_LD + 32 * sblk + 16 + 8 * hi), A);
      }
      denl += __shfl_xor(denl, 32);
      if (hi == 0) L.Tden[t] = denl;
      WAVE_LDS_SYNC();
      if ((lane >> 5) == tblk) { const float den = L.Tden[lane] + L.Te2[lane] * qn; L.Tinv[lane] = 1.f / fmaxf(fabsf(den), expmt); }
      WAVE_LDS_SYNC();
#pragma unroll
      for (int r = 0; r < 16; ++r) { const int tt = crow(r, hi) + 32 * tblk; Hout[(size_t)L.Trow[tt] * 32] = f2bf(A[r] * L.Tinv[tt]); }
    }
  }
  asm volatile("" ::: "memory");
  if (FULL && pc_next >= 0) mlstm_prefetch<false>(p, R, b, h, dir, vs, pc_next, gt, lane);
  const float a = fast_exp(m - mm63);
  bf16x8_t I0, I1;
#pragma unroll
  for (int j = 0; j < 8; ++j) { I0[j] = (r32 == 8 * hi + j) ? (short)0x3F80 : (short)0; I1[j] = (r32 == 16 + 8 * hi + j) ? (short)0x3F80 : (short)0; }
#pragma unroll
  for (int kblk = 0; kblk < 4; ++kblk) {
    asm volatile("" ::: "memory");
#pragma unroll
    for (int r = 0; r < 16; ++r) C[kblk][r] *= a;
    float nsum = 0.f;
#pragma unroll
    for (int sblk = 0; sblk < 2; ++sblk) {
      const bf16_t* Kb = Kt + (32 * sblk + r32) * MQ_LD;
      f32x16_t X;
#pragma unroll
      for (int r = 0; r < 16; ++r) X[r] = 0.f;
      X = MFMA32(ld_nat(Kb + 32 * kblk + 8 * hi), I0, X);
      X = MFMA32(ld_nat(Kb + 32 * kblk + 16 + 8 * hi), I1, X);
#pragma unroll
      for (int r = 0; r < 16; ++r) { X[r] *= L.Tw2[crow(r, hi) + 32 * sblk]; nsum += X[r]; }
      C[kblk] = MFMA32(acc_frag(X, 0), ld_perm(L.vt + r32 * VT_LD + 32 * sblk, hi), C[kblk]);
      C[kblk] = MFMA32(acc_frag(X, 1), ld_perm(L.vt + r32 * VT_LD + 32 * sblk + 16, hi), C[kblk]);
    }
    nsum += __shfl_xor(nsum, 32);
    nk[kblk] = a * nk[kblk] + nsum;
  }
  m = blast + mm63; bsum += blast;
  WAVE_LDS_SYNC();
  if (FULL && hi == 0) {
#pragma unroll
    for (int kblk = 0; kblk < 4; ++kblk) L.Tn[kblk * 32 + r32] = nk[kblk];
  }
  WAVE_LDS_SYNC();
}
template <int PASS> __device__ __forceinline__ void mlstm_block(const Params& p, unsigned char* lds) {
  const int tid = threadIdx.x, lane = tid & 63, wid = UNIFORM(tid >> 6), r32 = lane & 31, hi = lane >> 5, grp = wid >> 2, vs = wid & 3, gt = tid & 255;
  WaveLds& L = *reinterpret_cast<WaveLds*>(lds + (size_t)wid * sizeof(WaveLds));
  bf16_t* Qt = reinterpret_cast<bf16_t*>(lds + OFF_TILES) + (size_t)grp * 2 * M_TILE; bf16_t* Kt = Qt + M_TILE;
  constexpr int NIT = NB * ML_H * 2 * NSEG;
#pragma unroll 1
  for (int pidx = (int)blockIdx.x; pidx < NIT / 2; pidx += (int)gridDim.x) {
    const int it = 2 * pidx + grp, seg = it % NSEG, dir = (it / NSEG) % 2, h = (it / (NSEG * 2)) % ML_H, b = it / (NSEG * 2 * ML_H);
    int c0, nc, c0b, ncb; seg_range(seg, c0, nc); seg_range((2 * pidx + (grp ^ 1)) % NSEG, c0b, ncb);
    if (PASS == 1 && seg == NSEG - 1) nc = 0;
    if (PASS == 1 && (2 * pidx + (grp ^ 1)) % NSEG == NSEG - 1) ncb = 0;
    const int ncmax = nc > ncb ? nc : ncb;
    f32x16_t C[4]; float nk[4] = {0.f, 0.f, 0.f, 0.f}; float m = (PASS == 1) ? -1e30f : 0.f, bsum = 0.f;
#pragma unroll
    for (int k = 0; k < 4; ++k)
#pragma unroll
      for (int r = 0; r < 16; ++r) C[k][r] = 0.f;
    float* stbase = p.scanst + (size_t)((((b * ML_H + h) * 2 + dir) * 4 + vs)) * (NSEG - 1) * ST_STRIDE;
    if (PASS == 2) {
#pragma unroll 1
      for (int j = 0; j < seg; ++j) {
        const float* st = stbase + (size_t)j * ST_STRIDE;
        const float m2 = st[4096 + 128], B2 = st[4096 + 129];
        const float mn = fmaxf(B2 + m, m2), fa = fast_exp(B2 + m - mn), fb = fast_exp(m2 - mn);
        const float* sp = st;
#pragma unroll
        for (int k = 0; k < 4; ++k) {
#pragma unroll
          for (int r = 0; r < 16; ++r) { C[k][r] = fa * C[k][r] + fb * sp[lane]; sp += 64; }
          nk[k] = fa * nk[k] + fb * st[4096 + k * 32 + r32]; }
        m = mn;
      }
      if (hi == 0) {
#pragma unroll
        for (int k = 0; k < 4; ++k) L.Tn[k * 32 + r32] = nk[k]; }
      WAVE_LDS_SYNC();
    }
    Pre R;
    if (nc > 0) { mlstm_prefetch<PASS == 1>(p, R, b, h, dir, vs, c0, gt, lane); mlstm_tiles_to_lds<PASS == 1>(R, Qt, Kt, gt); }
    __syncthreads();
#pragma unroll 1
    for (int ci = 0; ci < ncmax; ++ci) {
      const bool act = ci < nc, more = ci + 1 < nc;
      if (act) mlstm_chunk2<PASS == 2>(p, L, Qt, Kt, R, b, h, dir, vs, c0 + ci, more ? c0 + ci + 1 : -1, C, nk, m, bsum, gt, lane);
      __syncthreads();
      if (more) mlstm_tiles_to_lds<PASS == 1>(R, Qt, Kt, gt);
      __syncthreads();
    }
    if (PASS == 1 && nc > 0) {
      float* st = stbase + (size_t)seg * ST_STRIDE;
      float* sp = st;
#pragma unroll
      for (int k = 0; k < 4; ++k) {
#pragma unroll
        for (int r = 0; r < 16; ++r) { sp[lane] = C[k][r]; sp += 64; }
        if (hi == 0) st[4096 + k * 32 + r32] = nk[k]; }
      if (lane == 0) { st[4096 + 128] = m; st[4096 + 129] = bsum; }
    }
  }
}
}

namespace scan {
constexpr int GK = GLA_H * GLA_DK;
constexpr int NCH = TB / 64;
constexpr int GST_STRIDE = 2048 + 64 + 8;
static_assert(4 * GK <= LDA, "Q'|K' for both directions fit in the A1 region");
__device__ __forceinline__ bf16_t* gla_qp(const Params& p, int dir) { return p.A1 + (size_t)dir * M * GK; }
__device__ __forceinline__ bf16_t* gla_kp(const Params& p, int dir) { return p.A1 + (size_t)(2 + dir) * M * GK; }
__device__ __forceinline__ float* gla_ebl(const Params& p) { return p.scanst + (size_t)NB * GLA_H * 2 * 4 * (NSEG - 1) * GST_STRIDE; }
constexpr int PRE_WLDS = 2 * 64 * 64 * 2 + 64 * GRANK * 2;
__device__ __forceinline__ void gla_prepass(const Params& p, unsigned char* lds) {
  const int lane = threadIdx.x & 63, wid = UNIFORM((int)(threadIdx.x >> 6)), nwaves = (int)gridDim.x * (NTHREADS / 64);
  bf16_t* qt = reinterpret_cast<bf16_t*>(lds + (size_t)wid * PRE_WLDS); bf16_t* kt = qt + 64 * 64; bf16_t* gat = kt + 64 * 64;
#pragma unroll 1
  for (int item = (int)blockIdx.x * (NTHREADS / 64) + wid; item < NB * 2 * NCH * GLA_H; item += nwaves) {
    const int h = item % GLA_H, pc = (item / GLA_H) % NCH, dir = (item / (GLA_H * NCH)) % 2, b = item / (GLA_H * NCH * 2);
    const size_t m = (size_t)b * TB + seq_token(pc * 64 + lane, dir);
    const bf16_t* prow = p.Pb + m * LDP;
    { bf16x8_t qv[8], kv[8];
#pragma unroll
      for (int c = 0; c < 8; ++c) { qv[c] = ld_nat(prow + P1_GQ + h * GLA_DK + c * 8); kv[c] = ld_nat(prow + P1_GK + h * GLA_DK + c * 8); }
      const bf16x8_t g0 = ld_nat(prow + P1_GA + dir * GRANK), g1 = ld_nat(prow + P1_GA + dir * GRANK + 8);
#pragma unroll
      for (int c = 0; c < 8; ++c) { *reinterpret_cast<bf16x8_t*>(qt + lane * 64 + c * 8) = qv[c]; *reinterpret_cast<bf16x8_t*>(kt + lane * 64 + c * 8) = kv[c]; }
      *reinterpret_cast<bf16x8_t*>(gat + lane * GRANK) = g0; *reinterpret_cast<bf16x8_t*>(gat + lane * GRANK + 8) = g1; }
    float wg[GRANK];
#pragma unroll
    for (int r = 0; r < GRANK; ++r) wg[r] = p.w_gate[((size_t)dir * GRANK + r) * GK + h * GLA_DK + lane];
    const float bg = p.b_gate[dir * GK + h * GLA_DK + lane];
    WAVE_LDS_SYNC();
    float bc = 0.f;
#pragma unroll 4
    for (int i = 0; i < 64; ++i) {
      const bf16x8_t g0 = *reinterpret_cast<const bf16x8_t*>(gat + i * GRANK), g1 = *reinterpret_cast<const bf16x8_t*>(gat + i * GRANK + 8);
      float gp = bg;
#pragma unroll
      for (int r = 0; r < 8; ++r) gp += bf2f((bf16_t)g0[r]) * wg[r] + bf2f((bf16_t)g1[r]) * wg[8 + r];
      bc += (fminf(gp, 0.f) - fast_log(1.f + fast_exp(-fabsf(gp)))) * (1.f / 16.f);
      const float q = bf2f(qt[i * 64 + lane]) * 0.125f, k = bf2f(kt[i * 64 + lane]);
      qt[i * 64 + lane] = f2bf(q * fast_exp(bc)); kt[i * 64 + lane] = f2bf(k * fast_exp(-bc));
    }
    gla_ebl(p)[(((size_t)dir * NB + b) * NCH + pc) * GK + h * GLA_DK + lane] = fast_exp(bc);
    WAVE_LDS_SYNC();
    bf16_t* Qo = gla_qp(p, dir) + m * GK + h * GLA_DK; bf16_t* Ko = gla_kp(p, dir) + m * GK + h * GLA_DK;
#pragma unroll
    for (int c = 0; c < 8; ++c) { *reinterpret_cast<bf16x8_t*>(Qo + c * 8) = *reinterpret_cast<const bf16x8_t*>(qt + lane * 64 + c * 8);
      *reinterpret_cast<bf16x8_t*>(Ko + c * 8) = *reinterpret_cast<const bf16x8_t*>(kt + lane * 64 + c * 8); }
    WAVE_LDS_SYNC();
  }
}
template <bool FULL>
__device__ __forceinline__ void gla_chunk(const Params& p, WaveLds& L, const int b, const int h, const int dir, const int vs, const int pc, f32x16_t (&S)[2], float (&dprod)[2], const int lane) {
  const int r32 = lane & 31, hi = lane >> 5;
  const int tok_l = seq_token(pc * 64 + lane, dir), mrow_l = b * TB + tok_l;
  const int mr[2] = {b * TB + seq_token(pc * 64 + r32, dir), b * TB + seq_token(pc * 64 + 32 + r32, dir)};
  const bf16_t* Kb[2] = {gla_kp(p, dir) + (size_t)mr[0] * GK + h * GLA_DK, gla_kp(p, dir) + (size_t)mr[1] * GK + h * GLA_DK};
  const bf16_t* Qb[2] = {gla_qp(p, dir) + (size_t)mr[0] * GK + h * GLA_DK, gla_qp(p, dir) + (size_t)mr[1] * GK + h * GLA_DK};
  const float* eb = gla_ebl(p) + (((size_t)dir * NB + b) * NCH + pc) * GK + h * GLA_DK;
  { const bf16_t* vr = p.Pb + (size_t)mrow_l * LDP + P1_GV + h * GLA_DV + vs * 32;
#pragma unroll
    for (int c = 0; c < 4; ++c) { const bf16x8_t v8 = ld_nat(vr + c * 8);
#pragma unroll
      for (int e = 0; e < 8; ++e) L.vt[(c * 8 + e) * VT_LD + lane] = (bf16_t)v8[e]; } }
  L.Tg[lane] = eb[lane];
  MFMA_ASM_PAD();
  const bool emit = FULL && pc >= CTX / 64;
  if (emit) L.Trow[lane] = b * SEQ + (tok_l - CTX);
  WAVE_LDS_SYNC();
  if (emit) {
    bf16_t* Oout = (dir ? p.Hb : p.Hf) + (size_t)(h * 4 + vs) * MLAT * 32 + r32;
#pragma unroll
    for (int tblk = 0; tblk < 2; ++tblk) {
      f32x16_t O;
#pragma unroll
      for (int r = 0; r < 16; ++r) O[r] = 0.f;
      const int t = r32 + 32 * tblk;
#pragma unroll
      for (int sblk = 0; sblk <= tblk; ++sblk) {
        f32x16_t P;
#pragma unroll
        for (int r = 0; r < 16; ++r) P[r] = 0.f;
#pragma unroll
        for (int st = 0; st < 4; ++st) P = MFMA32(ld_nat(Kb[sblk] + 16 * st + 8 * hi), ld_nat(Qb[tblk] + 16 * st + 8 * hi), P);
#pragma unroll
        for (int r = 0; r < 16; ++r) { const int sidx = crow(r, hi) + 32 * sblk; P[r] = (sidx <= t) ? P[r] : 0.f; }
        MFMA_ASM_PAD();
        const bf16x8_t pa0 = pk4_frag(P, 0), pa1 = pk4_frag(P, 8);
        O = MFMA32(pa0, ld_nat(L.vt + r32 * VT_LD + 32 * sblk + 8 * hi), O);
        O = MFMA32(pa1, ld_nat(L.vt + r32 * VT_LD + 32 * sblk + 16 + 8 * hi), O);
      }
#pragma unroll
      for (int kblk = 0; kblk < 2; ++kblk)
#pragma unroll
        for (int s2 = 0; s2 < 2; ++s2) O = MFMA32(ld_perm(Qb[tblk] + 32 * kblk + 16 * s2, hi), acc_frag(S[kblk], s2), O);
#pragma unroll
      for (int r = 0; r < 16; ++r) Oout[(size_t)L.Trow[crow(r, hi) + 32 * tblk] * 32] = f2bf(O[r]);
    }
  }
  bf16x8_t I0, I1;
#pragma unroll
// ... 114 lines not shown
#pragma unroll
      for (int kblk = 0; kblk < 2; ++kblk)
#pragma unroll
        for (int s2 = 0; s2 < 2; ++s2) O = MFMA32(ld_perm(Qb + 32 * kblk + 16 * s2, hi), acc_frag(S[kblk], s2), O);
#pragma unroll
      for (int r = 0; r < 16; ++r) Oout[(size_t)L.Trow[crow(r, hi) + 32 * tblk] * 32] = f2bf(O[r]);
    }
  }
  if (pc_next >= 0) gla_prefetch(p, R, b, h, dir, pc_next, gt);
  bf16x8_t I0, I1;
#pragma unroll
  for (int j = 0; j < 8; ++j) { I0[j] = (r32 == 8 * hi + j) ? (short)0x3F80 : (short)0; I1[j] = (r32 == 16 + 8 * hi + j) ? (short)0x3F80 : (short)0; }
#pragma unroll
  for (int kblk = 0; kblk < 2; ++kblk) {
    const float ek = eb[32 * kblk + r32];
#pragma unroll
    for (int r = 0; r < 16; ++r) S[kblk][r] *= L.Tg[crow(r, hi) + 32 * kblk];
#pragma unroll
    for (int sblk = 0; sblk < 2; ++sblk) {
      const bf16_t* Kb = Kt + (32 * sblk + r32) * GQ_LD;
      f32x16_t X;
#pragma unroll
      for (int r = 0; r < 16; ++r) X[r] = 0.f;
      X = MFMA32(ld_nat(Kb + 32 * kblk + 8 * hi), I0, X);
      X = MFMA32(ld_nat(Kb + 32 * kblk + 16 + 8 * hi), I1, X);
#pragma unroll
      for (int r = 0; r < 16; ++r) X[r] *= ek;
      S[kblk] = MFMA32(acc_frag(X, 0), ld_perm(L.vt + r32 * VT_LD + 32 * sblk, hi), S[kblk]);
      S[kblk] = MFMA32(acc_frag(X, 1), ld_perm(L.vt + r32 * VT_LD + 32 * sblk + 16, hi), S[kblk]);
    }
    dprod[kblk] *= ek;
  }
  WAVE_LDS_SYNC();
}
template <int PASS> __device__ __forceinline__ void gla_block(const Params& p, unsigned char* lds) {
  const int tid = threadIdx.x, lane = tid & 63, wid = UNIFORM(tid >> 6), r32 = lane & 31, hi = lane >> 5, grp = wid >> 2, vs = wid & 3, gt = tid & 255;
  WaveLds& L = *reinterpret_cast<WaveLds*>(lds + (size_t)wid * sizeof(WaveLds));
  bf16_t* Qt = reinterpret_cast<bf16_t*>(lds + OFF_TILES) + (size_t)grp * 2 * G_TILE; bf16_t* Kt = Qt + G_TILE;
  constexpr int NIT = NB * GLA_H * 2 * NSEG;
#pragma unroll 1
  for (int pidx = (int)blockIdx.x; pidx < NIT / 2; pidx += (int)gridDim.x) {
    const int it = 2 * pidx + grp, seg = it % NSEG, dir = (it / NSEG) % 2, h = (it / (NSEG * 2)) % GLA_H, b = it / (NSEG * 2 * GLA_H);
    int c0, nc, c0b, ncb; seg_range(seg, c0, nc); seg_range((2 * pidx + (grp ^ 1)) % NSEG, c0b, ncb);
    if (PASS == 1 && seg == NSEG - 1) nc = 0;
    if (PASS == 1 && (2 * pidx + (grp ^ 1)) % NSEG == NSEG - 1) ncb = 0;
    const int ncmax = nc > ncb ? nc : ncb;
    f32x16_t S[2]; float dprod[2] = {1.f, 1.f};
#pragma unroll
    for (int k = 0; k < 2; ++k)
#pragma unroll
      for (int r = 0; r < 16; ++r) S[k][r] = 0.f;
    float* stbase = p.scanst + (size_t)((((b * GLA_H + h) * 2 + dir) * 4 + vs)) * (NSEG - 1) * GST_STRIDE;
    if (PASS == 2) {
#pragma unroll 1
      for (int j = 0; j < seg; ++j) { const float* st = stbase + (size_t)j * GST_STRIDE; const float* sp = st;
#pragma unroll
        for (int k = 0; k < 2; ++k)
#pragma unroll
          for (int r = 0; r < 16; ++r) { S[k][r] = st[2048 + 32 * k + crow(r, hi)] * S[k][r] + sp[lane]; sp += 64; } }
    }
    GPre R;
    if (nc > 0) { gla_prefetch(p, R, b, h, dir, c0, gt); gla_tiles_to_lds(R, Qt, Kt, gt); }
    __syncthreads();
#pragma unroll 1
    for (int ci = 0; ci < ncmax; ++ci) {
      const bool act = ci < nc, more = ci + 1 < nc;
      if (act) gla_chunk2<PASS == 2>(p, L, Qt, Kt, R, b, h, dir, vs, c0 + ci, more ? c0 + ci + 1 : -1, S, dprod, gt, lane);
      __syncthreads();
      if (more) gla_tiles_to_lds(R, Qt, Kt, gt);
      __syncthreads();
    }
    if (PASS == 1 && nc > 0) { float* st = stbase + (size_t)seg * GST_STRIDE; float* sp = st;
#pragma unroll
      for (int k = 0; k < 2; ++k) {
#pragma unroll
        for (int r = 0; r < 16; ++r) { sp[lane] = S[k][r]; sp += 64; }
        if (hi == 0) st[2048 + 32 * k + r32] = dprod[k]; } }
  }
}
}

namespace na {
constexpr int VP = 144, WLDS = 64 * VP;
static_assert(NA_D == 64 && NA_KW == 16 && NA_KH == 8 && CTX % 64 == 0, "NA geometry");
__device__ __forceinline__ unsigned char* wave_lds(unsigned char* lds, int wid) { return lds + (size_t)wid * WLDS; }
template <int GRP> __device__ __forceinline__ void pv_group(f32x4_t (&O)[4], const int vb, const bf16x8_t pf) {
  const s16x4_t a0 = TR_READ(vb, GRP * 32 * VP + 0), b0 = TR_READ(vb, GRP * 32 * VP + 4 * VP + 0), a1 = TR_READ(vb, GRP * 32 * VP + 32), b1 = TR_READ(vb, GRP * 32 * VP + 4 * VP + 32);
  const s16x4_t a2 = TR_READ(vb, GRP * 32 * VP + 64), b2 = TR_READ(vb, GRP * 32 * VP + 4 * VP + 64), a3 = TR_READ(vb, GRP * 32 * VP + 96), b3 = TR_READ(vb, GRP * 32 * VP + 4 * VP + 96);
  LGKM_WAIT(); SBAR();
#define PKV(L, H) (bf16x8_t){L[0], L[1], L[2], L[3], H[0], H[1], H[2], H[3]}
  O[0] = MFMA16(pf, PKV(a0, b0), O[0]); O[1] = MFMA16(pf, PKV(a1, b1), O[1]); O[2] = MFMA16(pf, PKV(a2, b2), O[2]); O[3] = MFMA16(pf, PKV(a3, b3), O[3]);
#undef PKV
}
__device__ __forceinline__ bf16x8_t p_frag(const float (&pv)[8]) {
  u32x4_t w = {cvtpk(pv[0], pv[1]), cvtpk(pv[2], pv[3]), cvtpk(pv[4], pv[5]), cvtpk(pv[6], pv[7])}; return __builtin_bit_cast(bf16x8_t, w);
}
template <int PART>
__device__ __forceinline__ void na_part(const Params& p, unsigned char* wl, const bf16_t* __restrict__ Pbb, const int h, const int r, const int rs, const int cb, const int cs, const int qc, const int g0ctx,
                                        const bf16x8_t (&qf)[2], f32x4_t (&O)[4], float& mrun, float& lrun, const bool first, const int lane) {
  const int qi = lane & 15, g = lane >> 4;
  const int kap0 = 8 * (qi >> 2) + (qi & 3);
  float sv[8][8];
#pragma unroll
  for (int half = 0; half < 2; ++half) {
    bf16x8_t kf[4][2][2]; float bias[4][8];
#pragma unroll
    for (int q4 = 0; q4 < 4; ++q4) { const int gi = half * 4 + q4;
      const int tokbase = PART == 0 ? CTX + (rs + gi) * GW + cb : 32 * (g0ctx + gi);
#pragma unroll
      for (int T = 0; T < 2; ++T) { const bf16_t* kr = Pbb + (size_t)(tokbase + kap0 + 4 * T) * LDP + P1_NK + h * NA_D + 8 * g;
        kf[q4][T][0] = *reinterpret_cast<const bf16x8_t*>(kr); kf[q4][T][1] = *reinterpret_cast<const bf16x8_t*>(kr + 32);
#pragma unroll
        for (int e = 0; e < 4; ++e) { bias[q4][4 * T + e] = 0.f;
          if (PART == 0) { const int kcol = cb + 8 * g + 4 * T + e; const bool valid = kcol >= cs && kcol < cs + NA_KW;
            const int bi = (h * (2 * NA_KH - 1) + (rs + gi - r + NA_KH - 1)) * (2 * NA_KW - 1) + (valid ? kcol - qc + NA_KW - 1 : 0);
            bias[q4][4 * T + e] = valid ? p.rpb[bi] : -1e30f; } } } }
#pragma unroll
    for (int q4 = 0; q4 < 4; ++q4) { const int gi = half * 4 + q4;
#pragma unroll
      for (int T = 0; T < 2; ++T) {
        f32x4_t acc = {0.f, 0.f, 0.f, 0.f};
        acc = MFMA16(kf[q4][T][0], qf[0], acc); acc = MFMA16(kf[q4][T][1], qf[1], acc);
#pragma unroll
        for (int e = 0; e < 4; ++e) { const float sc = acc[e] * 0.125f; sv[gi][4 * T + e] = (PART == 0) ? (bias[q4][4 * T + e] < -1e29f ? -1e30f : sc + bias[q4][4 * T + e]) : sc; }
      } }
  }
  float mx = sv[0][0];
#pragma unroll
  for (int gi = 0; gi < 8; ++gi)
#pragma unroll
// ... 76 lines not shown
  for (int gg = 0; gg < NG; ++gg) {
    const int k0 = local ? 64 * gg + cb : 32 * gg;
    const bool act = !local || (gg == 0 ? act0 : act1);
#pragma unroll
    for (int T = 0; T < 2; ++T) {
      const unsigned char* kr = Kst + (k0 + kap0 + 4 * T) * VP + 16 * g;
      f32x4_t acc = {0.f, 0.f, 0.f, 0.f};
      acc = MFMA16(*reinterpret_cast<const bf16x8_t*>(kr), qf[0], acc);
      acc = MFMA16(*reinterpret_cast<const bf16x8_t*>(kr + 64), qf[1], acc);
#pragma unroll
      for (int e = 0; e < 4; ++e) {
        float sc = acc[e] * 0.125f;
        if (local) { const int kcol = cb + 8 * g + 4 * T + e; const bool valid = act && kcol >= cs && kcol < cs + NA_KW;
          const int bi = (krow0 + gg - r + NA_KH - 1) * (2 * NA_KW - 1) + (valid ? kcol - qc + NA_KW - 1 : 0);
          sc = valid ? sc + rpl[valid ? bi : 0] : -1e30f; }
        sv[gg][4 * T + e] = sc;
      }
    }
  }
  float mx = sv[0][0];
#pragma unroll
  for (int gg = 0; gg < NG; ++gg)
#pragma unroll
    for (int e = 0; e < 8; ++e) mx = fmaxf(mx, sv[gg][e]);
  if (__any(mx > mrun + 8.f)) {
    mx = fmaxf(mx, __shfl_xor(mx, 16)); mx = fmaxf(mx, __shfl_xor(mx, 32));
    const float mn = fmaxf(mrun, mx), alpha = fast_exp(mrun - mn);
    lrun *= alpha; mrun = mn;
#pragma unroll
    for (int e = 0; e < 4; ++e) { const float f = __shfl(alpha, 4 * g + e);
#pragma unroll
      for (int dt = 0; dt < 4; ++dt) O[dt][e] *= f; }
  }
  float ls = 0.f;
#pragma unroll
  for (int gg = 0; gg < NG; ++gg)
#pragma unroll
    for (int e = 0; e < 8; ++e) { const float pe = fast_exp(sv[gg][e] - mrun); sv[gg][e] = pe; ls += pe; }
  lrun += ls;
#pragma unroll
  for (int gg = 0; gg < NG; ++gg) {
    const int k0 = local ? 64 * gg + cb : 32 * gg;
    const int vb = LDS_ADDR(Vst) + (k0 + 8 * g + (qi >> 2)) * VP + 8 * (qi & 3);
    na::pv_group<0>(O, vb, na::p_frag(sv[gg]));
  }
}
__device__ __forceinline__ void fp_na2(const Params& p, unsigned char* lds) {
  const int tid = threadIdx.x, lane = tid & 63, wid = UNIFORM(tid >> 6), qi = lane & 15, g = lane >> 4;
  const int skk = tid >> 3, sc16 = tid & 7;
  constexpr int NU = NB * NA_H * (GROWS / 2), NCS = CTX / 128;
  static_assert(CTX % 128 == 0, "context keys are staged 128 at a time");
  float* rpl = reinterpret_cast<float*>(lds + OFF_RPB);
  static_assert(NRPB <= NTHREADS, "bias table staging");
#pragma unroll 1
  for (int u = (int)blockIdx.x; u < NU; u += (int)gridDim.x) {
    const int rp = u % (GROWS / 2), h = (u / (GROWS / 2)) % NA_H, b = u / ((GROWS / 2) * NA_H);
    const int r = 2 * rp + (wid >> 2), cg = wid & 3, qc = cg * 16 + qi;
    int rs = r - NA_KH / 2; rs = rs < 0 ? 0 : (rs > GROWS - NA_KH ? GROWS - NA_KH : rs);
    int rlo = 2 * rp - NA_KH / 2; rlo = rlo < 0 ? 0 : (rlo > GROWS - NA_KH ? GROWS - NA_KH : rlo);
    int rhi = 2 * rp + 1 - NA_KH / 2; rhi = (rhi < 0 ? 0 : (rhi > GROWS - NA_KH ? GROWS - NA_KH : rhi)) + NA_KH - 1;
    const int nloc = (rhi - rlo + 2) / 2, nsteps = nloc + NCS;
    int cb = cg * 16 - 8; cb = cb < 0 ? 0 : (cb > GW - 32 ? GW - 32 : cb);
    int cs = qc - NA_KW / 2; cs = cs < 0 ? 0 : (cs > GW - NA_KW ? GW - NA_KW : cs);
    const bf16_t* Pbb = p.Pb + (size_t)b * TB * LDP;
    const size_t tq = (size_t)CTX + r * GW + qc;
    bf16x8_t qf[2];
    qf[0] = *reinterpret_cast<const bf16x8_t*>(Pbb + tq * LDP + P1_NQ + h * NA_D + 8 * g);
    qf[1] = *reinterpret_cast<const bf16x8_t*>(Pbb + tq * LDP + P1_NQ + h * NA_D + 32 + 8 * g);
    f32x4_t O[4];
#pragma unroll
    for (int dt = 0; dt < 4; ++dt) O[dt] = (f32x4_t){0.f, 0.f, 0.f, 0.f};
    float mrun = -1e30f, lrun = 0.f;
    static_assert(CTX / 128 + (NA_KH + 2) / 2 <= 7, "NA step unroll");
    u32x4_t ka0, va0, kb0, vb0_, ka1, va1, kb1, vb1_, ka2, va2, kb2, vb2_, ka3, va3, kb3, vb3_;
#define NA_LOAD(R_, s_) do { const int sl_ = (s_) < nsteps ? (s_) : nsteps - 1; \
    const int rowA_ = rlo + 2 * sl_, rowB_ = rowA_ + 1 > rhi ? rhi : rowA_ + 1; \
    const int tokA_ = sl_ < nloc ? CTX + rowA_ * GW : 128 * (sl_ - nloc), tokB_ = sl_ < nloc ? CTX + rowB_ * GW : 128 * (sl_ - nloc) + 64; \
    const bf16_t* sa_ = Pbb + (size_t)(tokA_ + skk) * LDP + h * NA_D + sc16 * 8; const bf16_t* sb_ = Pbb + (size_t)(tokB_ + skk) * LDP + h * NA_D + sc16 * 8; \
    ka##R_ = *reinterpret_cast<const u32x4_t*>(sa_ + P1_NK); va##R_ = *reinterpret_cast<const u32x4_t*>(sa_ + P1_NV); \
    kb##R_ = *reinterpret_cast<const u32x4_t*>(sb_ + P1_NK); vb##R_##_ = *reinterpret_cast<const u32x4_t*>(sb_ + P1_NV); } while (0)
#define NA_STORE(R_, buf_) do { unsigned char* kd_ = lds + OFF_K + (buf_) * STG + skk * VP + sc16 * 16; unsigned char* vd_ = lds + OFF_V + (buf_) * STG + skk * VP + sc16 * 16; \
    *reinterpret_cast<u32x4_t*>(kd_) = ka##R_; *reinterpret_cast<u32x4_t*>(vd_) = va##R_; *reinterpret_cast<u32x4_t*>(kd_ + ROWB) = kb##R_; *reinterpret_cast<u32x4_t*>(vd_ + ROWB) = vb##R_##_; } while (0)
#define NA_COMPUTE(s_, buf_) do { const unsigned char* Kst = lds + OFF_K + (buf_) * STG; const unsigned char* Vst = lds + OFF_V + (buf_) * STG; \
    if ((s_) < nloc) { const int kr0_ = rlo + 2 * (s_); const bool a0_ = kr0_ >= rs && kr0_ < rs + NA_KH, a1_ = kr0_ + 1 <= rhi && kr0_ + 1 >= rs && kr0_ + 1 < rs + NA_KH; \
      if (a0_ || a1_) na_step<2>(rpl, Kst, Vst, true, cb, r, kr0_, a0_, a1_, cs, qc, qf, O, mrun, lrun, lane); } \
    else if ((s_) < nsteps) na_step<4>(rpl, Kst, Vst, false, 0, r, 0, true, true, cs, qc, qf, O, mrun, lrun, lane); } while (0)
#define NA_STEP(s_, cur_, nxt_, buf_, nbuf_) do { NA_LOAD(cur_, (s_) + 4); NA_COMPUTE(s_, buf_); NA_STORE(nxt_, nbuf_); __syncthreads(); } while (0)
    NA_LOAD(0, 0); NA_LOAD(1, 1); NA_LOAD(2, 2); NA_LOAD(3, 3);
    if (tid < NRPB) rpl[tid] = p.rpb[(size_t)h * NRPB + tid];
    NA_STORE(0, 0);
    __syncthreads();
    NA_STEP(0, 0, 1, 0, 1);
    NA_STEP(1, 1, 2, 1, 0);
    NA_STEP(2, 2, 3, 0, 1);
    NA_STEP(3, 3, 0, 1, 0);
    NA_STEP(4, 0, 1, 0, 1);
    NA_STEP(5, 1, 2, 1, 0);
    NA_STEP(6, 2, 3, 0, 1);
#undef NA_STEP
#undef NA_COMPUTE
#undef NA_LOAD
#undef NA_STORE
    lrun += __shfl_xor(lrun, 16); lrun += __shfl_xor(lrun, 32);
    const float invl = 1.f / lrun;
#pragma unroll
    for (int e = 0; e < 4; ++e) {
      const float f = __shfl(invl, 4 * g + e);
      const size_t tl = (size_t)r * GW + cg * 16 + 4 * g + e, ml = (size_t)b * SEQ + tl;
      const bf16_t* zr = Pbb + ((size_t)CTX + tl) * LDP + P1_Z + BRC + h * NA_D + qi;
      bf16_t* orow = p.A0 + ml * LDA + BRC + h * NA_D + qi;
#pragma unroll
      for (int dt = 0; dt < 4; ++dt) orow[dt * 16] = f2bf(O[dt][e] * f * silu_f(bf2f(zr[dt * 16])));
    }
  }
}
}

__device__ __forceinline__ void fp_conv(const Params& p) {
  constexpr int CH8 = 2 * BRB / 8;
  for (long idx = gtid(); idx < (long)M * CH8; idx += gsize()) {
    const int c8 = (int)(idx % CH8), m = (int)(idx / CH8), t = m % TB, j0 = c8 * 8;
    const int lo = t < CTX ? 0 : CTX, hi = t < CTX ? CTX : TB;
    float y[8];
#pragma unroll
    for (int e = 0; e < 8; ++e) y[e] = p.conv_b[j0 + e];
#pragma unroll
    for (int tap = 0; tap < 3; ++tap) { const int tt = t + tap - 1;
      if (tt >= lo && tt < hi) { const bf16x8_t v = *reinterpret_cast<const bf16x8_t*>(p.Pb + (size_t)(m + tap - 1) * LDP + P0_MQ + j0);
#pragma unroll
        for (int e = 0; e < 8; ++e) y[e] += bf2f((bf16_t)v[e]) * p.conv_w[tap * 2 * BRB + j0 + e]; } }
    const float sc = j0 < BRB ? 0.08838834764831845f : 1.f;
#pragma unroll
    for (int e = 0; e < 8; ++e) y[e] = silu_f(y[e]) * sc;
    u32x4_t o; o.x = pk2bf(y[0], y[1]); o.y = pk2bf(y[2], y[3]); o.z = pk2bf(y[4], y[5]); o.w = pk2bf(y[6], y[7]);
    bf16_t* dst = j0 < BRB ? p.mqc + (size_t)m * BRB + j0 : p.mkc + (size_t)m * BRB + (j0 - BRB);
    *reinterpret_cast<u32x4_t*>(dst) = o;
  }
}
template <int LAYER> __device__ __forceinline__ void fp_comb(const Params& p) {
  static_assert(BRB == 512 && BRC == 512, "fp_comb: 4 heads x 128 channels");
  const int lane = threadIdx.x & 63, gw = (int)(gtid() >> 6), ngw = (int)(gsize() >> 6), c0 = lane * 8;
  const int NR = LAYER == 0 ? M : MLAT;
  for (int row = gw; row < NR; row += ngw) {
    const size_t m = LAYER == 0 ? (size_t)row : ((size_t)(row / SEQ) * TB + CTX + (row % SEQ));
    const bf16x8_t a = *reinterpret_cast<const bf16x8_t*>(p.Hf + hoff(c0, (size_t)row, (size_t)NR)), b = *reinterpret_cast<const bf16x8_t*>(p.Hb + hoff(c0, (size_t)row, (size_t)NR));
    const bf16x8_t z8 = *reinterpret_cast<const bf16x8_t*>(p.Pb + m * LDP + (LAYER == 0 ? P0_Z + BRA : P1_Z) + c0);
    float g[8]; float ss = 0.f;
    if (LAYER == 0) { const bf16x8_t mo = *reinterpret_cast<const bf16x8_t*>(p.Pb + m * LDP + P0_MO + c0);
#pragma unroll
      for (int e = 0; e < 8; ++e) g[e] = sigmoid_f(bf2f((bf16_t)mo[e])) * (bf2f((bf16_t)a[e]) + bf2f((bf16_t)b[e])); }
    else {
#pragma unroll
      for (int e = 0; e < 8; ++e) g[e] = bf2f((bf16_t)a[e]) + bf2f((bf16_t)b[e]); }
#pragma unroll
    for (int e = 0; e < 8; ++e) ss += g[e] * g[e];
    ss += __shfl_xor(ss, 1); ss += __shfl_xor(ss, 2); ss += __shfl_xor(ss, 4); ss += __shfl_xor(ss, 8);
    const float rstd = rsqrtf(ss * (1.f / 128.f) + EPS);
    const float* gain = (LAYER == 0 ? p.h_norm : p.gla_norm) + c0;
    float o[8];
#pragma unroll
    for (int e = 0; e < 8; ++e) o[e] = g[e] * rstd * gain[e] * silu_f(bf2f((bf16_t)z8[e]));
    u32x4_t w; w.x = pk2bf(o[0], o[1]); w.y = pk2bf(o[2], o[3]); w.z = pk2bf(o[4], o[5]); w.w = pk2bf(o[6], o[7]);
    *reinterpret_cast<u32x4_t*>(p.A0 + (size_t)row * LDA + (LAYER == 0 ? BRA : 0) + c0) = w;
  }
}

#ifndef NA_PHASE
#define NA_PHASE 9
#endif
constexpr int NPHASE = 15;
constexpr int DMP = (DM + 255) / 256 * 256, QWP = (QW + 255) / 256 * 256, KVWP = (KVW + 255) / 256 * 256;
constexpr bool FAST_OK = (TB % 256 == 0) && (CTX == 256) && (DM % 128 == 0) && (DM >= 256) && (QR % 128 == 0) && (KVR % 128 == 0) && (CW0 % 128 == 0) && (CW1 % 128 == 0);
template <int ph> __device__ __forceinline__ void run_phase_t(const Params& p, unsigned char* lds) {
  switch (ph) {
    case 0:
      if (FAST_OK) {
        fp_wt<0>(p.l0_w_in, nullptr, p.Wt0, DM, N0, LDP); fp_wt<1>(p.l1_w_in, nullptr, p.Wt1, DM, N1, LDP);
        fp_wt<2>(p.l0_w_out, nullptr, p.Wo0, CW0, DM, DMP); fp_wt<2>(p.l1_w_out, nullptr, p.Wo1, CW1, DM, DMP);
        fp_wt<2>(p.w_uq, p.q_norm, p.Wq, QR, QW, QWP); fp_wt<2>(p.w_ukv, p.kv_norm, p.Wkv, KVR, KVW, KVWP);
      }
      if (USE_FAST(0)) { fp_mod(p, (float*)lds); fp_zero(p); } else nv_mod(p);
      break;
    case 1:
      if (USE_FAST(1)) { fp_sw(p, (float*)lds); fp_prep0(p); } else { nv_prep0(p); nv_sw(p); }
      fp_gm1(p);
      break;
    case 2:
      if (USE_FAST(2)) run_gemm(lds, p.A0, LDA, p.Wt0, DM, M, LDP, DM, EpiIn<0>{p.Pb, p.ssq0, p.sw, p.ssq_q, p.ssq_kv, p.ropet});
      else nv_gemm_in<0>(p);
      break;
    case 3:
      if (USE_FAST(3)) { run_gemm(lds, p.Pb + P0_CQ, LDP, p.Wq, QR, M, QWP, QR, EpiQ{p.qb, p.ssq_q, p.ropet});
                         run_gemm(lds, p.Pb + P0_CKV, LDP, p.Wkv, KVR, M, KVWP, KVR, EpiKV{p.kn, p.vb, p.ssq_kv}); }
      else { nv_uq(p); nv_ukv(p); }
      if (USE_FAST(12)) fp_conv(p); else nv_conv(p);
      break;
    case 4:
      if (USE_FAST(13)) scan::mlstm_block<1>(p, lds); else nv_mlstm(p);
      if (USE_FAST(4)) { __syncthreads(); fp_attn(p, lds); } else nv_attn_mla(p);
      break;
    case 5: if (USE_FAST(13)) scan::mlstm_block<2>(p, lds); break;
    case 6: if (USE_FAST(5)) fp_comb<0>(p); else nv_comb0(p); break;
    case 7:
      if (USE_FAST(6)) run_gemm(lds, p.A0, LDA, p.Wo0, CW0, M, DMP, CW0, EpiOut0{p.x, p.ctx, p.modv, p.gm1, p.out, p.A1, p.ssq1});
      else nv_out0(p);
      break;
    case 8:
      if (USE_FAST(7)) run_gemm(lds, p.A1, LDA, p.Wt1, DM, M, LDP, DM, EpiIn<1>{p.Pb, p.ssq1, p.sw + (size_t)NV * LDP, nullptr, nullptr, nullptr});
      else nv_gemm_in<1>(p);
      break;
    case 9:
      if (USE_FAST(8)) scan::gla_prepass(p, lds); else nv_gla(p);
      if (NA_PHASE == 9) { if (USE_FAST(14)) { __syncthreads(); na2::fp_na2(p, lds); } else nv_na(p); }
      break;
    case 10:
      if (NA_PHASE == 10) { if (USE_FAST(14)) { na2::fp_na2(p, lds); __syncthreads(); } else nv_na(p); }
      if (USE_FAST(8)) scan::gla_block<1>(p, lds);
      break;
    case 11: if (USE_FAST(8)) scan::gla_block<2>(p, lds); break;
    case 12: if (USE_FAST(9)) fp_comb<1>(p); else nv_comb1(p); break;
    case 13:
      if (USE_FAST(10)) run_gemm(lds, p.A0, LDA, p.Wo1, CW1, MLAT, DMP, CW1, EpiOut1{p.modv, p.out, p.ssq2});
      else nv_out1(p);
      break;
    case 14: if (USE_FAST(11)) fp_final(p); else nv_final(p); break;
    default: break;
  }
}

#ifdef HOST_TEST
constexpr int TEST_THREADS = 512, TEST_GRID = 3;
static int phase_threads(int ph) {
  auto F = [](int b) { return (g_fastmask >> b) & 1; };
  switch (ph) {
    case 0: return F(0) ? 512 : 0;  case 1: return F(1) ? 512 : 0;  case 2: return F(2) ? 512 : 0;  case 3: return (F(3) || F(12)) ? 512 : 0;
    case 4: return (F(4) || F(13)) ? 512 : 128;  case 5: return 512;  case 6: return F(5) ? 512 : 0;  case 7: return F(6) ? 512 : 0;  case 8: return F(7) ? 512 : 0;
    case 9: return (F(8) || F(14)) ? 512 : 128;  case 10: return 512;  case 11: return 512;  case 12: return F(9) ? 512 : 0;  case 13: return F(10) ? 512 : 0;  case 14: return F(11) ? 512 : 0;
  }
  return 512;
}
#endif
constexpr size_t al256(size_t x) { return (x + 255) / 256 * 256; }
constexpr size_t WS_PB = 0;
constexpr size_t WS_A0 = WS_PB + al256((size_t)M * LDP * 2);
constexpr size_t WS_A1 = WS_A0 + al256((size_t)M * LDA * 2);
constexpr size_t WS_H = WS_A1 + al256((size_t)M * (LDA > 2 * BRB ? LDA : 2 * BRB) * 2);
constexpr size_t WS_SMALL = WS_H + al256((size_t)M * BRB * 2 * 2);
constexpr size_t WS_MODV = WS_SMALL;
constexpr size_t WS_SW = WS_MODV + al256((size_t)2 * NV * 3 * DM * 4);
constexpr size_t WS_SSQ = WS_SW + al256((size_t)2 * NV * LDP * 4);
constexpr size_t WS_GM1 = WS_SSQ + al256((size_t)5 * M * 4);
constexpr size_t WS_ROPE = WS_GM1 + al256((size_t)NV * DM * 4);
constexpr size_t WS_WT0 = WS_ROPE + al256((size_t)RPOS * 16 * 4);
constexpr size_t WS_WT1 = WS_WT0 + al256((size_t)LDP * DM * 2);
constexpr size_t WS_WO0 = WS_WT1 + al256((size_t)LDP * DM * 2);
constexpr size_t WS_WO1 = WS_WO0 + al256((size_t)DMP * CW0 * 2);
constexpr size_t WS_WQ = WS_WO1 + al256((size_t)DMP * CW1 * 2);
constexpr size_t WS_WKV = WS_WQ + al256((size_t)QWP * QR * 2);
constexpr size_t WS_SCAN = WS_WKV + al256((size_t)KVWP * KVR * 2);
constexpr size_t WS_END0 = WS_SCAN + al256((size_t)NB * ML_H * 2 * 4 * 7 * (4096 + 128 + 8) * 4);
constexpr bool QKV_IN_OUT = (size_t)M * (QW + 2 * BRA) * 2 <= (size_t)MLAT * DM * 4;
constexpr size_t WS_BAR = WS_END0;
constexpr size_t WS_BAR_BYTES = 16384;
constexpr size_t WS_QKV = WS_BAR + WS_BAR_BYTES;
constexpr size_t WS_END = WS_QKV + (QKV_IN_OUT ? 0 : al256((size_t)M * (QW + 2 * BRA) * 2));

__host__ __device__ inline void carve(Params& p, unsigned char* ws, float* out) {
  p.out = out;
  p.Pb = (bf16_t*)(ws + WS_PB); p.A0 = (bf16_t*)(ws + WS_A0); p.A1 = (bf16_t*)(ws + WS_A1);
  p.mqc = p.A1; p.mkc = p.A1 + (size_t)M * BRB;
  p.Hf = (bf16_t*)(ws + WS_H); p.Hb = p.Hf + (size_t)M * BRB;
  p.modv = (float*)(ws + WS_MODV); p.sw = (float*)(ws + WS_SW);
  float* s = (float*)(ws + WS_SSQ); p.ssq0 = s; p.ssq1 = s + M; p.ssq_q = s + 2 * M; p.ssq_kv = s + 3 * M; p.ssq2 = s + 4 * M;
  p.gm1 = (float*)(ws + WS_GM1); p.ropet = (float*)(ws + WS_ROPE); p.scanst = (float*)(ws + WS_SCAN);
  p.Wt0 = (bf16_t*)(ws + WS_WT0); p.Wt1 = (bf16_t*)(ws + WS_WT1); p.Wo0 = (bf16_t*)(ws + WS_WO0); p.Wo1 = (bf16_t*)(ws + WS_WO1); p.Wq = (bf16_t*)(ws + WS_WQ); p.Wkv = (bf16_t*)(ws + WS_WKV);
  p.qb = QKV_IN_OUT ? (bf16_t*)out : (bf16_t*)(ws + WS_QKV); p.kn = p.qb + (size_t)M * QW; p.vb = p.kn + (size_t)M * BRA;
}
__host__ __device__ inline void set_inputs(Params& p, void* const* d_in) {
  const float* const* in = (const float* const*)d_in;
  p.x = in[0]; p.c = in[1]; p.ctx = in[2]; p.c_ctx = in[3];
  p.l0_norm = in[4]; p.l0_w_mod = in[5]; p.l0_b_mod = in[6]; p.l0_w_in = in[7]; p.q_norm = in[8]; p.w_uq = in[9]; p.kv_norm = in[10]; p.w_ukv = in[11];
  p.conv_w = in[12]; p.conv_b = in[13]; p.b_i = in[14]; p.b_f = in[15]; p.h_norm = in[16]; p.l0_w_out = in[17];
  p.l1_norm = in[18]; p.l1_w_mod = in[19]; p.l1_b_mod = in[20]; p.l1_w_in = in[21]; p.w_gate = in[22]; p.b_gate = in[23]; p.gla_norm = in[24]; p.rpb = in[25];
  p.l1_w_out = in[26]; p.final_norm = in[27];
}


#ifndef HOST_TEST
#define LAS __attribute__((address_space(3)))
#define XB_TMO      128
#define XB_XCNT(j)  (256  + 64 * (j))
#define XB_XSUB(j)  (1280 + 64 * (j))
#define XB_XGEN(j)  (2304 + 64 * (j))
#define XB_TOP      3328
#define XB_TOPGEN   3392
#define XCD_BAR_WORDS 3456
#define XB_SPIN_CAP (1u << 18)

__device__ __forceinline__ unsigned xb_ld(unsigned* p)              { return __hip_atomic_load(p, __ATOMIC_RELAXED, __HIP_MEMORY_SCOPE_AGENT); }
__device__ __forceinline__ unsigned xb_add(unsigned* p, unsigned v) { return __hip_atomic_fetch_add(p, v, __ATOMIC_RELAXED, __HIP_MEMORY_SCOPE_AGENT); }
__device__ __forceinline__ unsigned xb_xcc_id() { return (unsigned)__builtin_amdgcn_s_getreg((3 << 11) | 20) & 0xFu; }
#define XB_SPIN(cond, bar) do { unsigned _sp = 0; while (cond) { __builtin_amdgcn_s_sleep(1); \
    if ((++_sp & 255u) == 0u) { if (xb_ld(&(bar)[XB_TMO])) break; if (_sp > XB_SPIN_CAP) { atomicAdd(&(bar)[XB_TMO], 1u); break; } } } } while (0)

struct XcdBarrier {
    unsigned* bar; unsigned x;
    volatile LAS unsigned* st;
};

__device__ __forceinline__ XcdBarrier xcd_barrier_post(unsigned* bar, volatile LAS unsigned* st) {
    XcdBarrier b; b.bar = bar; b.x = xb_xcc_id(); b.st = st;
    if (threadIdx.x == 0) (void)xb_add(&bar[XB_XCNT(b.x)], 1u);
    return b;
}
__device__ __forceinline__ void xcd_barrier_complete(unsigned* bar, unsigned x, unsigned& nloc, unsigned& nx) {
    const unsigned G = gridDim.x * gridDim.y * gridDim.z;
    unsigned sum, cnt, mine, sp = 0u;
    for (;;) {
        sum = 0u; cnt = 0u; mine = 0u;
#pragma unroll
        for (unsigned j = 0; j < 16; ++j) { const unsigned c = xb_ld(&bar[XB_XCNT(j)]); sum += c; cnt += (c > 0u) ? 1u : 0u; mine = (j == x) ? c : mine; }
        if (sum == G) break;
        __builtin_amdgcn_s_sleep(1);
        if ((++sp & 255u) == 0u) { if (xb_ld(&bar[XB_TMO])) break; if (sp > XB_SPIN_CAP) { atomicAdd(&bar[XB_TMO], 1u); break; } }
    }
    nloc = mine > 0u ? mine : 1u; nx = cnt > 0u ? cnt : 1u;
}

__device__ __forceinline__ void xcd_barrier(const XcdBarrier& b) {
    asm volatile("s_waitcnt vmcnt(0)" ::: "memory");
    __syncthreads();
    if (threadIdx.x == 0) {
        unsigned* bar = b.bar;
        __builtin_amdgcn_s_waitcnt(0);
        unsigned nloc = b.st[0], nx = b.st[1];
        if (nloc == 0u) { xcd_barrier_complete(bar, b.x, nloc, nx); b.st[0] = nloc; b.st[1] = nx; }
        const unsigned old = xb_add(&bar[XB_XSUB(b.x)], 1u);
        const unsigned gen = old / nloc;
        if (old + 1u == (gen + 1u) * nloc) {
            __builtin_amdgcn_fence(__ATOMIC_RELEASE, "agent");
            asm volatile("s_waitcnt vmcnt(0)" ::: "memory");
            const unsigned og = xb_add(&bar[XB_TOP], 1u);
            const unsigned tg = og / nx;
            if (og + 1u == (tg + 1u) * nx) xb_add(&bar[XB_TOPGEN], 1u);
            else XB_SPIN(xb_ld(&bar[XB_TOPGEN]) == tg, bar);
            __builtin_amdgcn_fence(__ATOMIC_ACQUIRE, "agent");
            xb_add(&bar[XB_XGEN(b.x)], 1u);
            asm volatile("s_waitcnt vmcnt(0)" ::: "memory");
        } else {
            XB_SPIN(xb_ld(&bar[XB_XGEN(b.x)]) == gen, bar);
            __builtin_amdgcn_fence(__ATOMIC_ACQUIRE, "agent");
            asm volatile("s_waitcnt vmcnt(0)" ::: "memory");
        }
    }
    __syncthreads();
}
#endif
struct KArgs { const float* in[28]; float* out; unsigned char* ws; int ph_lo, ph_hi; };
template <int ph> __device__ __forceinline__ void phase_scoped(const KArgs& a, unsigned char* lds) {
  Params p; set_inputs(p, (void* const*)a.in); carve(p, a.ws, a.out); p.ph_lo = 0; p.ph_hi = 0;
  run_phase_t<ph>(p, lds);
}
#ifdef HOST_TEST
static void run_phase(const KArgs& a, int ph, unsigned char* lds) {
  switch (ph) { case 0: phase_scoped<0>(a, lds); break; case 1: phase_scoped<1>(a, lds); break; case 2: phase_scoped<2>(a, lds); break; case 3: phase_scoped<3>(a, lds); break;
    case 4: phase_scoped<4>(a, lds); break; case 5: phase_scoped<5>(a, lds); break; case 6: phase_scoped<6>(a, lds); break; case 7: phase_scoped<7>(a, lds); break;
    case 8: phase_scoped<8>(a, lds); break; case 9: phase_scoped<9>(a, lds); break; case 10: phase_scoped<10>(a, lds); break; case 11: phase_scoped<11>(a, lds); break; case 12: phase_scoped<12>(a, lds); break; case 13: phase_scoped<13>(a, lds); break; case 14: phase_scoped<14>(a, lds); break; default: break; }
}
#endif

#ifndef HOST_TEST
constexpr int LDS_BYTES = 151552;
__global__ void __launch_bounds__(NTHREADS, 2) mega(KArgs a) {
  extern __shared__ __attribute__((aligned(16))) unsigned char lds[];
  cg::grid_group grid = cg::this_grid();
  volatile LAS unsigned* bst = (volatile LAS unsigned*)((LAS unsigned char*)lds + (LDS_BYTES - 64));
  if (threadIdx.x < 2) bst[threadIdx.x] = 0u;
  __syncthreads();
  const XcdBarrier bar = xcd_barrier_post((unsigned*)(a.ws + WS_BAR), bst);
#ifndef DUPMASK
#define DUPMASK 0
#endif
#define PHASE(k) if (a.ph_lo <= (k) && (k) < a.ph_hi) { if ((DUPMASK >> (k)) & 1) { phase_scoped<k>(a, lds); xcd_barrier(bar); } phase_scoped<k>(a, lds); if ((k) + 1 < a.ph_hi) { if ((k) == 0) { asm volatile("s_waitcnt vmcnt(0) lgkmcnt(0)" ::: "memory"); grid.sync(); } else xcd_barrier(bar); } }
  PHASE(0) PHASE(1) PHASE(2) PHASE(3) PHASE(4) PHASE(5) PHASE(6) PHASE(7) PHASE(8) PHASE(9) PHASE(10) PHASE(11) PHASE(12) PHASE(13) PHASE(14)
#undef PHASE
}

extern "C" void kernel_launch(void* const* d_in, const int* in_sizes, int n_in, void* d_out, int out_size, void* d_ws, size_t ws_size, hipStream_t stream) {
  static int grid = 0;
  if (grid == 0) {
    int dev = 0, cus = 0, per_cu = 0;
    (void)hipGetDevice(&dev);
    (void)hipDeviceGetAttribute(&cus, hipDeviceAttributeMultiprocessorCount, dev);
    (void)hipFuncSetAttribute((const void*)mega, hipFuncAttributeMaxDynamicSharedMemorySize, LDS_BYTES);
    (void)hipOccupancyMaxActiveBlocksPerMultiprocessor(&per_cu, (const void*)mega, NTHREADS, LDS_BYTES);
    fprintf(stderr, "kernel_launch: cus=%d per_cu=%d ws_size=%zu need=%zu n_in=%d out_size=%d\n", cus, per_cu, ws_size, (size_t)WS_END, n_in, out_size);
    grid = cus;
    if (n_in != 28 || ws_size < WS_END || out_size != MLAT * DM || per_cu < 1) { fprintf(stderr, "kernel_launch: unexpected shapes / workspace; nothing launched\n"); grid = -1; }
  }
  if (grid < 0) return;
  if (hipMemsetAsync((unsigned char*)d_ws + WS_BAR, 0, WS_BAR_BYTES, stream) != hipSuccess) { fprintf(stderr, "kernel_launch: memset of the barrier words failed\n"); return; }
  KArgs a{};
  for (int i = 0; i < 28; ++i) a.in[i] = (const float*)d_in[i];
  a.out = (float*)d_out; a.ws = (unsigned char*)d_ws; a.ph_lo = 0; a.ph_hi = NPHASE;
  void* args[] = {&a};
  hipError_t e = hipLaunchCooperativeKernel((const void*)mega, dim3(grid), dim3(NTHREADS), args, LDS_BYTES, stream);
  if (e != hipSuccess) fprintf(stderr, "cooperative launch failed: %s (grid %d)\n", hipGetErrorString(e), grid);
}
#endif
```

Measured before the change: 2.251 ms.

## Overlap weight prep with modulation, merge phase seams, fuse final norm, drop memset

Several independent changes land together. Modulation GEMVs are restructured into block-tiled work items that post per-item flags, so phase 1 can wait on flags instead of a grid barrier. Weight transposition becomes LDS-staged tiles with software prefetch, and the layer-1 weight conversion is deferred into the light blocks of the phase-7 GEMM. Several phase seams are replaced by local syncs, the final RMSNorm is fused into the last output GEMM epilogue, the host memset is replaced by in-kernel barrier zeroing, and prep0 gains multi-row batching with nontemporal loads. The aim is fewer grid-wide barriers, less serial startup and less launch overhead, at the cost of flag-based ordering that could race or deadlock if the assumptions fail.

```diff
diff --git a/kernel.hip b/kernel.hip
--- a/kernel.hip
+++ b/kernel.hip
@@ -71,6 +71,7 @@
   const float *l0_norm, *l0_w_mod, *l0_b_mod, *l0_w_in, *q_norm, *w_uq, *kv_norm, *w_ukv, *conv_w, *conv_b, *b_i, *b_f, *h_norm, *l0_w_out;
   const float *l1_norm, *l1_w_mod, *l1_b_mod, *l1_w_in, *w_gate, *b_gate, *gla_norm, *rpb, *l1_w_out, *final_norm;
   float* out;
+  unsigned* bar;
   float *modv;
   float *sw;
   float *ssq0, *ssq1;
@@ -112,7 +113,7 @@
 __device__ __forceinline__ void nv_mod(const Params& p) {
   nv_mod_l(p, 0, p.l0_w_mod, p.l0_b_mod);
   nv_mod_l(p, 1, p.l1_w_mod, p.l1_b_mod);
-  for (long i = gtid(); i < M; i += gsize()) { p.ssq_q[i] = 0.f; p.ssq_kv[i] = 0.f; p.ssq1[i] = 0.f; p.ssq0[i] = 0.f; if (i < MLAT) p.ssq2[i] = 0.f; }
+  for (long i = gtid(); i < M; i += gsize()) { p.ssq_q[i] = 0.f; p.ssq_kv[i] = 0.f; p.ssq1[i] = 0.f; if (i < MLAT) p.ssq2[i] = 0.f; }
 }
 __device__ __forceinline__ void nv_prep0(const Params& p) {
   for (long m = gtid(); m < M; m += gsize()) {
@@ -584,6 +585,21 @@
 #define PG8_LAS
 #endif
 typedef float f32x4_t __attribute__((ext_vector_type(4)));
+#ifdef HOST_TEST
+#define CO_LOAD(p_) (*(p_))
+#define CO_STORE(p_, v_) (*(p_) = (v_))
+#else
+#define CO_LOAD(p_) __hip_atomic_load((p_), __ATOMIC_RELAXED, __HIP_MEMORY_SCOPE_AGENT)
+#define CO_STORE(p_, v_) __hip_atomic_store((p_), (v_), __ATOMIC_RELAXED, __HIP_MEMORY_SCOPE_AGENT)
+#endif
+#define MOD_FLAG0 3712
+#ifdef HOST_TEST
+#define W_LOAD(p) (*(p))
+#define NT_LOAD4(p) (*(const f32x4_t*)(p))
+#else
+#define W_LOAD(p) __builtin_nontemporal_load(p)
+#define NT_LOAD4(p) __builtin_nontemporal_load((const f32x4_t*)(p))
+#endif
 typedef unsigned u32x4_t __attribute__((ext_vector_type(4)));
 typedef unsigned u32x2_t __attribute__((ext_vector_type(2)));
 #ifdef HOST_TEST
@@ -602,6 +618,103 @@
     for (int i = 0; i < 8; ++i) { v[i] = src >= 0 ? W[(size_t)(kc * 8 + i) * NO + src] : 0.f; if (MODE == 2 && kscale) v[i] *= kscale[kc * 8 + i]; }
     u32x4_t o; o.x = pk2bf(v[0], v[1]); o.y = pk2bf(v[2], v[3]); o.z = pk2bf(v[4], v[5]); o.w = pk2bf(v[6], v[7]);
     *(u32x4_t*)(Wt + (size_t)n * K + kc * 8) = o;
+  }
+}
+template <bool IN> __device__ __forceinline__ void fp_wt_pair(const float* __restrict__ Wa, const float* __restrict__ Wb, bf16_t* __restrict__ Ta, bf16_t* __restrict__ Tb, const int K, const int NOa, const int NOb, const int NP) {
+  for (long idx = gtid(); idx < (long)NP * (K / 8); idx += gsize()) {
+    const int n = (int)(idx % NP), kc = (int)(idx / NP);
+    const int sa = IN ? l0_src(n) : (n < NOa ? n : -1), sb = IN ? l1_src(n) : (n < NOb ? n : -1);
+    float va[8], vb[8];
+#pragma unroll
+    for (int i = 0; i < 8; ++i) va[i] = sa >= 0 ? W_LOAD(Wa + (size_t)(kc * 8 + i) * NOa + sa) : 0.f;
+#pragma unroll
+    for (int i = 0; i < 8; ++i) vb[i] = sb >= 0 ? W_LOAD(Wb + (size_t)(kc * 8 + i) * NOb + sb) : 0.f;
+    u32x4_t o; o.x = pk2bf(va[0], va[1]); o.y = pk2bf(va[2], va[3]); o.z = pk2bf(va[4], va[5]); o.w = pk2bf(va[6], va[7]);
+    *(u32x4_t*)(Ta + (size_t)n * K + kc * 8) = o;
+    o.x = pk2bf(vb[0], vb[1]); o.y = pk2bf(vb[2], vb[3]); o.z = pk2bf(vb[4], vb[5]); o.w = pk2bf(vb[6], vb[7]);
+    *(u32x4_t*)(Tb + (size_t)n * K + kc * 8) = o;
+  }
+}
+__device__ __forceinline__ void fp_wt_rev(const float* __restrict__ W, const float* __restrict__ kscale, bf16_t* __restrict__ Wt, const int K, const int NO, const int NP) {
+  for (long idx = (long)(gridDim.x - 1 - blockIdx.x) * blockDim.x + threadIdx.x; idx < (long)NP * (K / 8); idx += gsize()) {
+    const int n = (int)(idx % NP), kc = (int)(idx / NP);
+    float v[8];
+#pragma unroll
+    for (int i = 0; i < 8; ++i) v[i] = n < NO ? W_LOAD(W + (size_t)(kc * 8 + i) * NO + n) * kscale[kc * 8 + i] : 0.f;
+    u32x4_t o; o.x = pk2bf(v[0], v[1]); o.y = pk2bf(v[2], v[3]); o.z = pk2bf(v[4], v[5]); o.w = pk2bf(v[6], v[7]);
+    *(u32x4_t*)(Wt + (size_t)n * K + kc * 8) = o;
+  }
+}
+struct WtItem { const float* W; const float* ks; bf16_t* T; int K, NO, mode, k0, n0; };
+constexpr int WT_ROWB = 144;
+constexpr int WT_NI_IN = (DM / 64) * (LDP / 128), WT_NI_O0 = (CW0 / 64) * (((DM + 255) / 256 * 256) / 128), WT_NI_O1 = (CW1 / 64) * (((DM + 255) / 256 * 256) / 128),
+              WT_NI_Q = (QR / 64) * (((QW + 255) / 256 * 256) / 128), WT_NI_KV = (KVR / 64) * (((KVW + 255) / 256 * 256) / 128);
+constexpr int WT_NITEMS = 2 * WT_NI_IN + WT_NI_O0 + WT_NI_O1 + WT_NI_Q + WT_NI_KV;
+constexpr bool WT_CAN_DEFER = true;
+constexpr bool WT_OK = (DM % 64 == 0) && (CW0 % 64 == 0) && (CW1 % 64 == 0) && (QR % 64 == 0) && (KVR % 64 == 0) && (LDP % 128 == 0) && (NTHREADS == 512);
+constexpr int WT_N0 = WT_NI_IN + WT_NI_O0 + WT_NI_Q + WT_NI_KV, WT_N1 = WT_NI_IN + WT_NI_O1;
+template <int SET> __device__ __forceinline__ WtItem wt_item(const Params& p, int it) {
+  WtItem r; int nt;
+  if (SET == 0) {
+    if (it < WT_NI_IN) { r.W = p.l0_w_in; r.ks = nullptr; r.T = p.Wt0; r.K = DM; r.NO = N0; r.mode = 0; nt = LDP / 128; }
+    else if ((it -= WT_NI_IN) < WT_NI_O0) { r.W = p.l0_w_out; r.ks = nullptr; r.T = p.Wo0; r.K = CW0; r.NO = DM; r.mode = 2; nt = ((DM + 255) / 256 * 256) / 128; }
+    else if ((it -= WT_NI_O0) < WT_NI_Q) { r.W = p.w_uq; r.ks = p.q_norm; r.T = p.Wq; r.K = QR; r.NO = QW; r.mode = 2; nt = ((QW + 255) / 256 * 256) / 128; }
+    else { it -= WT_NI_Q; r.W = p.w_ukv; r.ks = p.kv_norm; r.T = p.Wkv; r.K = KVR; r.NO = KVW; r.mode = 2; nt = ((KVW + 255) / 256 * 256) / 128; }
+  } else {
+    if (it < WT_NI_IN) { r.W = p.l1_w_in; r.ks = nullptr; r.T = p.Wt1; r.K = DM; r.NO = N1; r.mode = 1; nt = LDP / 128; }
+    else { it -= WT_NI_IN; r.W = p.l1_w_out; r.ks = nullptr; r.T = p.Wo1; r.K = CW1; r.NO = DM; r.mode = 2; nt = ((DM + 255) / 256 * 256) / 128; }
+  }
+  r.k0 = (it / nt) * 64; r.n0 = (it % nt) * 128;
+  return r;
+}
+__device__ __forceinline__ void wt_load(const WtItem& w, float (&v)[2][8]) {
+  const int lane = threadIdx.x & 63, wv = UNIFORM((int)(threadIdx.x >> 6));
+#pragma unroll
+  for (int h = 0; h < 2; ++h) {
+    const int n = w.n0 + h * 64 + lane;
+    const int src = w.mode == 0 ? l0_src(n) : (w.mode == 1 ? l1_src(n) : (n < w.NO ? n : -1));
+    const float* col = w.W + (size_t)(w.k0 + wv * 8) * w.NO + (src >= 0 ? src : 0);
+#pragma unroll
+    for (int i = 0; i < 8; ++i) v[h][i] = src >= 0 ? W_LOAD(col + (size_t)i * w.NO) : 0.f;
+  }
+}
+__device__ __forceinline__ void wt_store(const WtItem& w, const float (&v)[2][8], unsigned char* lds) {
+  const int tid = threadIdx.x, lane = tid & 63, wv = UNIFORM((int)(tid >> 6));
+  float sc[8];
+#pragma unroll
+  for (int i = 0; i < 8; ++i) sc[i] = w.ks ? w.ks[w.k0 + wv * 8 + i] : 1.f;
+#pragma unroll
+  for (int h = 0; h < 2; ++h) {
+    u32x4_t o; o.x = pk2bf(v[h][0] * sc[0], v[h][1] * sc[1]); o.y = pk2bf(v[h][2] * sc[2], v[h][3] * sc[3]); o.z = pk2bf(v[h][4] * sc[4], v[h][5] * sc[5]); o.w = pk2bf(v[h][6] * sc[6], v[h][7] * sc[7]);
+    *(u32x4_t*)(lds + (h * 64 + lane) * WT_ROWB + wv * 16) = o;
+  }
+  __syncthreads();
+#pragma unroll
+  for (int ps = 0; ps < 2; ++ps) {
+    const int nl = ps * 64 + (tid >> 3), ch = tid & 7;
+    const u32x4_t o = *(const u32x4_t*)(lds + nl * WT_ROWB + ch * 16);
+    *(u32x4_t*)(w.T + (size_t)(w.n0 + nl) * w.K + w.k0 + ch * 8) = o;
+  }
+  __syncthreads();
+}
+__device__ __forceinline__ int wt_slot(int s, const int b, const int nb, const int nmod, const int extra) {
+  if (b >= nmod) { if (s < extra) return (b - nmod) * extra + s; s -= extra; }
+  return (nb - nmod) * extra + s * nb + b;
+}
+template <int SET> __device__ __forceinline__ void fp_wt_tiles(const Params& p, unsigned char* lds, const int b, const int nb, const int nmod, const int extra) {
+  constexpr int NI = SET ? WT_N1 : WT_N0;
+  float va[2][8], vb[2][8];
+  int s = 0, item = wt_slot(0, b, nb, nmod, extra);
+  if (item < NI) wt_load(wt_item<SET>(p, item), va);
+  while (item < NI) {
+    const int nitem = wt_slot(s + 1, b, nb, nmod, extra);
+    if (nitem < NI) wt_load(wt_item<SET>(p, nitem), vb);
+    wt_store(wt_item<SET>(p, item), va, lds);
+#pragma unroll
+    for (int h = 0; h < 2; ++h)
+#pragma unroll
+      for (int i = 0; i < 8; ++i) va[h][i] = vb[h][i];
+    item = nitem; ++s;
   }
 }
 __device__ __forceinline__ void fp_mod(const Params& p, float* ldsf) {
@@ -661,33 +774,121 @@
   __syncthreads();
 }
 __device__ __forceinline__ void fp_sw(const Params& p, float* ldsf) { fp_sw_l<0>(p, ldsf, p.l0_w_in); fp_sw_l<1>(p, ldsf, p.l1_w_in); }
+constexpr int GV_KS = DM / 64;
+constexpr bool GV_OK = (DM % 64 == 0) && (N0 % 4 == 0) && (N1 % 4 == 0) && (LDP % 32 == 0) && ((3 * DM) % 32 == 0) && (P0_MQ % 4 == 0) && (P0_Z % 4 == 0) && (P0_KR % 4 == 0) && (P0_G % 4 == 0) && (P1_NQ % 4 == 0) &&
+                         (P1_Z % 4 == 0) && (P1_GA % 4 == 0) && (S0_MQ % 4 == 0) && (S0_Z % 4 == 0) && (S0_KR % 4 == 0) && (S0_G % 4 == 0) && (S1_NQ % 4 == 0) && (S1_Z % 4 == 0) && (S1_GA % 4 == 0) && (NTHREADS == 512);
+__device__ __forceinline__ void gemv32_partial(const float* vec, float* red, const float* __restrict__ W, const int NO, const int src) {
+  const int tid = threadIdx.x, cl = tid & 7, ks = tid >> 3;
+  f32x4_t acc[NV];
+#pragma unroll
+  for (int v = 0; v < NV; ++v) acc[v] = f32x4_t{0.f, 0.f, 0.f, 0.f};
+  if (src >= 0) {
+    f32x4_t w[GV_KS];
+#pragma unroll
+    for (int i = 0; i < GV_KS; ++i) w[i] = *(const f32x4_t*)(W + (size_t)(ks * GV_KS + i) * NO + src);
+#pragma unroll
+    for (int i = 0; i < GV_KS; ++i)
+#pragma unroll
+      for (int v = 0; v < NV; ++v) acc[v] += w[i] * vec[v * DM + ks * GV_KS + i];
+  }
+#pragma unroll
+  for (int v = 0; v < NV; ++v) *(f32x4_t*)(red + (ks * NV + v) * 32 + cl * 4) = acc[v];
+}
+__device__ __forceinline__ float gemv32_sum(const float* red, const int v, const int jj) { float t = 0.f;
+#pragma unroll 8
+  for (int q = 0; q < 64; ++q) t += red[(q * NV + v) * 32 + jj];
+  return t; }
+__device__ __forceinline__ void fp_mod2(const Params& p, float* ldsf) {
+  float* sc = ldsf; float* red = ldsf + NV * DM;
+  const int tid = threadIdx.x, cl = tid & 7;
+  constexpr int NJB = 3 * DM / 32;
+  if ((int)blockIdx.x < 2 * NJB) {
+    constexpr int NL = (NV * DM + NTHREADS - 1) / NTHREADS; float cv[NL];
+#pragma unroll
+    for (int r = 0; r < NL; ++r) { const int i = tid + r * NTHREADS; cv[r] = i < NB * DM ? p.c[i] : (i < NV * DM ? p.c_ctx[i - NB * DM] : 0.f); }
+#pragma unroll
+    for (int r = 0; r < NL; ++r) { const int i = tid + r * NTHREADS; if (i < NV * DM) sc[i] = silu_f(cv[r]); }
+  }
+  __syncthreads();
+  for (int item = blockIdx.x; item < 2 * NJB; item += gridDim.x) {
+    const int l = item / NJB, j0 = (item % NJB) * 32;
+    gemv32_partial(sc, red, l ? p.l1_w_mod : p.l0_w_mod, 3 * DM, j0 + 4 * cl);
+    __syncthreads();
+    const float* bm = l ? p.l1_b_mod : p.l0_b_mod;
+    for (int o = tid; o < NV * 32; o += NTHREADS) { const int v = o / 32, jj = o % 32; CO_STORE(&p.modv[((size_t)l * NV + v) * 3 * DM + j0 + jj], bm[j0 + jj] + gemv32_sum(red, v, jj)); }
+#ifndef HOST_TEST
+    asm volatile("s_waitcnt vmcnt(0)" ::: "memory");
+#endif
+    __syncthreads();
+#ifndef HOST_TEST
+    if (tid == 0) __hip_atomic_store(&p.bar[MOD_FLAG0 + item], 1u, __ATOMIC_RELAXED, __HIP_MEMORY_SCOPE_AGENT);
+#endif
+  }
+}
+__device__ __forceinline__ void fp_sw2(const Params& p, float* ldsf) {
+  float* sh = ldsf; float* red = ldsf + NV * DM;
+  const int tid = threadIdx.x, cl = tid & 7;
+  constexpr int NJB = LDP / 32;
+  for (int item = blockIdx.x; item < 2 * NJB; item += gridDim.x) {
+    const int l = item / NJB, j0 = (item % NJB) * 32;
+    { constexpr int NL = (NV * DM + NTHREADS - 1) / NTHREADS; float cv[NL];
+#pragma unroll
+      for (int r = 0; r < NL; ++r) { const int i = tid + r * NTHREADS, v = i / DM, k = i % DM; cv[r] = i < NV * DM ? CO_LOAD(&p.modv[((size_t)l * NV + v) * 3 * DM + k]) : 0.f; }
+#pragma unroll
+      for (int r = 0; r < NL; ++r) { const int i = tid + r * NTHREADS; if (i < NV * DM) sh[i] = cv[r]; } }
+    __syncthreads();
+    gemv32_partial(sh, red, l ? p.l1_w_in : p.l0_w_in, l ? N1 : N0, l ? l1_src(j0 + 4 * cl) : l0_src(j0 + 4 * cl));
+    __syncthreads();
+    for (int o = tid; o < NV * 32; o += NTHREADS) { const int v = o / 32, jj = o % 32; p.sw[((size_t)l * NV + v) * LDP + j0 + jj] = gemv32_sum(red, v, jj); }
+    __syncthreads();
+  }
+}
 __device__ __forceinline__ void fp_zero(const Params& p) {
   for (long i = gtid(); i < (long)RPOS * 8; i += gsize()) { const int pos = (int)(i / 8), e = (int)(i % 8); float sn, cs; sincosf((float)pos * rope_inv(e), &sn, &cs); p.ropet[i] = cs; p.ropet[RPOS * 8 + i] = sn; }
-  for (long i = gtid(); i < M; i += gsize()) { p.ssq_q[i] = 0.f; p.ssq_kv[i] = 0.f; p.ssq1[i] = 0.f; p.ssq0[i] = 0.f; if (i < MLAT) p.ssq2[i] = 0.f; }
+  for (long i = gtid(); i < M; i += gsize()) { p.ssq_q[i] = 0.f; p.ssq_kv[i] = 0.f; p.ssq1[i] = 0.f; if (i < MLAT) p.ssq2[i] = 0.f; }
 }
 __device__ __forceinline__ float wave_sum(float v) {
 #pragma unroll
   for (int o = 1; o < 64; o <<= 1) v += __shfl_xor(v, o);
   return v;
 }
-__device__ __forceinline__ void fp_prep0(const Params& p) {
+__device__ __forceinline__ void fp_prep0(const Params& p, float* scl) {
+  { constexpr int NL = (NV * DM + NTHREADS - 1) / NTHREADS; float cv[NL];
+#pragma unroll
+    for (int r = 0; r < NL; ++r) { const int i = (int)threadIdx.x + r * NTHREADS, v = i / DM, k = i % DM; cv[r] = i < NV * DM ? CO_LOAD(&p.modv[((size_t)0 * NV + v) * 3 * DM + DM + k]) : 0.f; }
+#pragma unroll
+    for (int r = 0; r < NL; ++r) { const int i = (int)threadIdx.x + r * NTHREADS; if (i < NV * DM) scl[i] = cv[r]; } }
+  __syncthreads();
   const int lane = threadIdx.x & 63, gw = (int)(gtid() >> 6), ngw = (int)(gsize() >> 6);
-  for (int m = gw; m < M; m += ngw) {
-    const float* xr = row_input(p, m); const int v = row_variant(m);
-    const float* sc = p.modv + ((size_t)0 * NV + v) * 3 * DM + DM;
-    float ss = 0.f;
-    for (int c = lane * 4; c < DM; c += 256) {
-      const f32x4_t xv = *(const f32x4_t*)(xr + c), g = *(const f32x4_t*)(p.l0_norm + c), s1 = *(const f32x4_t*)(sc + c);
-      ss += xv.x * xv.x + xv.y * xv.y + xv.z * xv.z + xv.w * xv.w;
-      u32x2_t o; o.x = pk2bf(xv.x * g.x * (1.f + s1.x), xv.y * g.y * (1.f + s1.y)); o.y = pk2bf(xv.z * g.z * (1.f + s1.z), xv.w * g.w * (1.f + s1.w));
-      *(u32x2_t*)(p.A0 + (size_t)m * LDA + c) = o; }
-    ss = wave_sum(ss);
-    if (lane == 0) p.ssq0[m] = ss;
+  constexpr int NQ = DM / 256;
+  static_assert(DM % 256 == 0, "fp_prep0: DM must be a multiple of 256");
+  f32x4_t g[NQ];
+#pragma unroll
+  for (int q = 0; q < NQ; ++q) g[q] = *(const f32x4_t*)(p.l0_norm + lane * 4 + q * 256);
+  for (int m0 = gw; m0 < M; m0 += 4 * ngw) {
+    f32x4_t xv[4][NQ];
+#pragma unroll
+    for (int r = 0; r < 4; ++r) { const int m = m0 + r * ngw;
+      if (m < M) { const float* xr = row_input(p, m);
+#pragma unroll
+        for (int q = 0; q < NQ; ++q) xv[r][q] = NT_LOAD4(xr + lane * 4 + q * 256); } }
+#pragma unroll
+    for (int r = 0; r < 4; ++r) { const int m = m0 + r * ngw;
+      if (m < M) {
+        const float* sc = scl + row_variant(m) * DM;
+        float ss = 0.f;
+#pragma unroll
+        for (int q = 0; q < NQ; ++q) { const int c = lane * 4 + q * 256; const f32x4_t x4 = xv[r][q], s1 = *(const f32x4_t*)(sc + c);
+          ss += x4.x * x4.x + x4.y * x4.y + x4.z * x4.z + x4.w * x4.w;
+          u32x2_t o; o.x = pk2bf(x4.x * g[q].x * (1.f + s1.x), x4.y * g[q].y * (1.f + s1.y)); o.y = pk2bf(x4.z * g[q].z * (1.f + s1.z), x4.w * g[q].w * (1.f + s1.w));
+          *(u32x2_t*)(p.A0 + (size_t)m * LDA + c) = o; }
+        ss = wave_sum(ss);
+        if (lane == 0) p.ssq0[m] = ss; } }
   }
 }
 __device__ __forceinline__ void fp_gm1(const Params& p) {
   for (long idx = gtid(); idx < (long)NV * DM; idx += gsize()) { const int v = (int)(idx / DM), k = (int)(idx % DM);
-    p.gm1[idx] = p.l1_norm[k] * (1.f + p.modv[((size_t)1 * NV + v) * 3 * DM + DM + k]); }
+    p.gm1[idx] = p.l1_norm[k] * (1.f + CO_LOAD(&p.modv[((size_t)1 * NV + v) * 3 * DM + DM + k])); }
 }
 
 __device__ __forceinline__ void rope8(const float* __restrict__ ropet, f32x4_t& v0, f32x4_t& v1, const int fq, const int tl) {
@@ -793,17 +994,17 @@
 #define EPI_MB 2
 #endif
 struct EpiOut0 {
-  static constexpr bool PERM = false, AFTER_DRAIN = false;
+  static constexpr bool PERM = true, AFTER_DRAIN = false;
   const float* x; const float* ctx; const float* modv; const float* gm1; float* out; bf16_t* A1; float* ssq1;
   __device__ __forceinline__ void operator()(const f32x4_t (&acc)[2][2][4][2], const pg8::Unit& u, int wr, int wc, int fr, int fq) const {
     const int r0 = u.pm * 256, tt = r0 % TB, b = r0 / TB; const bool latent = tt >= CTX; const int v = latent ? b : NB;
     const float* gate = modv + ((size_t)0 * NV + v) * 3 * DM + 2 * DM; const float* gm = gm1 + (size_t)v * DM;
-    const int cb = u.pn * 256 + wc * 32 + fq * 4;
+    const int cb = u.pn * 256 + wc * 32 + fq * 8;
     f32x4_t gt[2][2], gv[2][2];
 #pragma unroll
     for (int bj = 0; bj < 2; ++bj)
 #pragma unroll
-      for (int n = 0; n < 2; ++n) { gt[bj][n] = *(const f32x4_t*)(gate + cb + bj * 128 + n * 16); gv[bj][n] = *(const f32x4_t*)(gm + cb + bj * 128 + n * 16); }
+      for (int n = 0; n < 2; ++n) { gt[bj][n] = *(const f32x4_t*)(gate + cb + bj * 128 + n * 4); gv[bj][n] = *(const f32x4_t*)(gm + cb + bj * 128 + n * 4); }
     const float* xb = latent ? x + ((size_t)b * SEQ + (tt - CTX)) * DM : ctx + ((size_t)b * CTX + tt) * DM;
     float* ob = latent ? out + ((size_t)b * SEQ + (tt - CTX)) * DM : out;
 #pragma unroll
@@ -816,39 +1017,41 @@
 #pragma unroll
           for (int bj = 0; bj < 2; ++bj)
 #pragma unroll
-            for (int n = 0; n < 2; ++n) xv[mm][bj][n] = *(const f32x4_t*)(xb + (unsigned)((ai * 128 + wr * 64 + (mb + mm) * 16 + fr) * DM + cb + bj * 128 + n * 16));
+            for (int n = 0; n < 2; ++n) xv[mm][bj][n] = *(const f32x4_t*)(xb + (unsigned)((ai * 128 + wr * 64 + (mb + mm) * 16 + fr) * DM + cb + bj * 128 + n * 4));
 #pragma unroll
         for (int mm = 0; mm < EPI_MB; ++mm) {
           const int m = mb + mm, rl = ai * 128 + wr * 64 + m * 16 + fr, row = r0 + rl; float q = 0.f;
 #pragma unroll
-          for (int bj = 0; bj < 2; ++bj)
+          for (int bj = 0; bj < 2; ++bj) {
+            u32x4_t o;
 #pragma unroll
             for (int n = 0; n < 2; ++n) {
-              const int co = cb + bj * 128 + n * 16;
+              const int co = cb + bj * 128 + n * 4;
               const f32x4_t h1 = xv[mm][bj][n] + gt[bj][n] * acc[ai][bj][m][n];
               q += h1.x * h1.x + h1.y * h1.y + h1.z * h1.z + h1.w * h1.w;
               if (latent) *(f32x4_t*)(ob + (unsigned)(rl * DM + co)) = h1;
               const f32x4_t a = h1 * gv[bj][n];
-              u32x2_t o; o.x = pk2bf(a.x, a.y); o.y = pk2bf(a.z, a.w);
-              *(u32x2_t*)(A1 + (size_t)row * LDA + co) = o;
+              if (n == 0) { o.x = pk2bf(a.x, a.y); o.y = pk2bf(a.z, a.w); } else { o.z = pk2bf(a.x, a.y); o.w = pk2bf(a.z, a.w); }
             }
+            *(u32x4_t*)(A1 + (size_t)row * LDA + cb + bj * 128) = o;
+          }
           q += __shfl_xor(q, 16); q += __shfl_xor(q, 32); if (fq == 0) atomicAdd(&ssq1[row], q);
         }
       }
   }
 };
 struct EpiOut1 {
-  static constexpr bool PERM = false, AFTER_DRAIN = false;
+  static constexpr bool PERM = true, AFTER_DRAIN = false;
   const float* modv; float* out; float* ssq2;
   __device__ __forceinline__ void operator()(const f32x4_t (&acc)[2][2][4][2], const pg8::Unit& u, int wr, int wc, int fr, int fq) const {
     const int r0 = u.pm * 256, b = r0 / SEQ;
     const float* gate = modv + ((size_t)1 * NV + b) * 3 * DM + 2 * DM;
-    const int cb = u.pn * 256 + wc * 32 + fq * 4;
+    const int cb = u.pn * 256 + wc * 32 + fq * 8;
     f32x4_t gt[2][2];
 #pragma unroll
     for (int bj = 0; bj < 2; ++bj)
 #pragma unroll
-      for (int n = 0; n < 2; ++n) gt[bj][n] = *(const f32x4_t*)(gate + cb + bj * 128 + n * 16);
+      for (int n = 0; n < 2; ++n) gt[bj][n] = *(const f32x4_t*)(gate + cb + bj * 128 + n * 4);
     float* ob = out + (size_t)r0 * DM;
 #pragma unroll
     for (int ai = 0; ai < 2; ++ai)
@@ -860,7 +1063,7 @@
 #pragma unroll
           for (int bj = 0; bj < 2; ++bj)
 #pragma unroll
-            for (int n = 0; n < 2; ++n) xv[mm][bj][n] = *(const f32x4_t*)(ob + (unsigned)((ai * 128 + wr * 64 + (mb + mm) * 16 + fr) * DM + cb + bj * 128 + n * 16));
+            for (int n = 0; n < 2; ++n) xv[mm][bj][n] = *(const f32x4_t*)(ob + (unsigned)((ai * 128 + wr * 64 + (mb + mm) * 16 + fr) * DM + cb + bj * 128 + n * 4));
 #pragma unroll
         for (int mm = 0; mm < EPI_MB; ++mm) {
           const int m = mb + mm, rl = ai * 128 + wr * 64 + m * 16 + fr; float q = 0.f;
@@ -870,15 +1073,103 @@
             for (int n = 0; n < 2; ++n) {
               const f32x4_t h2 = xv[mm][bj][n] + gt[bj][n] * acc[ai][bj][m][n];
               q += h2.x * h2.x + h2.y * h2.y + h2.z * h2.z + h2.w * h2.w;
-              *(f32x4_t*)(ob + (unsigned)(rl * DM + cb + bj * 128 + n * 16)) = h2;
+              *(f32x4_t*)(ob + (unsigned)(rl * DM + cb + bj * 128 + n * 4)) = h2;
             }
           q += __shfl_xor(q, 16); q += __shfl_xor(q, 32); if (fq == 0) atomicAdd(&ssq2[r0 + rl], q);
         }
       }
   }
 };
-template <class Epi> __device__ __forceinline__ void run_gemm(unsigned char* lds, const bf16_t* A, int lda, const bf16_t* Bt, int ldb, int Mr, int N, int K, const Epi& E) {
-  pg8::Gemm g{A, Bt, Mr, N, K, lda, ldb}; pg8::StaticOrder S; S.init(Mr, N, (int)gridDim.x, (int)blockIdx.x);
+#ifndef HOST_TEST
+#define LAS __attribute__((address_space(3)))
+#define XB_TMO      128
+#define XB_XCNT(j)  (256  + 64 * (j))
+#define XB_XSUB(j)  (1280 + 64 * (j))
+#define XB_XGEN(j)  (2304 + 64 * (j))
+#define XB_TOP      3328
+#define XB_TOPGEN   3392
+#define XCD_BAR_WORDS 3456
+#define XB_SPIN_CAP (1u << 18)
+
+__device__ __forceinline__ unsigned xb_ld(unsigned* p)              { return __hip_atomic_load(p, __ATOMIC_RELAXED, __HIP_MEMORY_SCOPE_AGENT); }
+__device__ __forceinline__ unsigned xb_add(unsigned* p, unsigned v) { return __hip_atomic_fetch_add(p, v, __ATOMIC_RELAXED, __HIP_MEMORY_SCOPE_AGENT); }
+__device__ __forceinline__ unsigned xb_xcc_id() { return (unsigned)__builtin_amdgcn_s_getreg((3 << 11) | 20) & 0xFu; }
+#define XB_SPIN(cond, bar) do { unsigned _sp = 0; while (cond) { __builtin_amdgcn_s_sleep(1); \
+    if ((++_sp & 255u) == 0u) { if (xb_ld(&(bar)[XB_TMO])) break; if (_sp > XB_SPIN_CAP) { atomicAdd(&(bar)[XB_TMO], 1u); break; } } } } while (0)
+
+#define XB_PANEL 3584
+struct EpiOut1F {
+  static constexpr bool PERM = true, AFTER_DRAIN = false;
+  const float* modv; float* out; float* ssq2; const float* fnorm; unsigned* bar;
+  __device__ __forceinline__ void operator()(const f32x4_t (&acc)[2][2][4][2], const pg8::Unit& u, int wr, int wc, int fr, int fq) const {
+    const int r0 = u.pm * 256, b = r0 / SEQ;
+    const float* gate = modv + ((size_t)1 * NV + b) * 3 * DM + 2 * DM;
+    const int cb = u.pn * 256 + wc * 32 + fq * 8;
+    f32x4_t gt[2][2];
+#pragma unroll
+    for (int bj = 0; bj < 2; ++bj)
+#pragma unroll
+      for (int n = 0; n < 2; ++n) gt[bj][n] = *(const f32x4_t*)(gate + cb + bj * 128 + n * 4);
+    float* ob = out + (size_t)r0 * DM;
+    f32x4_t h[2][4][2][2];
+#pragma unroll
+    for (int ai = 0; ai < 2; ++ai)
+#pragma unroll
+      for (int mb = 0; mb < 4; mb += EPI_MB) {
+        f32x4_t xv[EPI_MB][2][2];
+#pragma unroll
+        for (int mm = 0; mm < EPI_MB; ++mm)
+#pragma unroll
+          for (int bj = 0; bj < 2; ++bj)
+#pragma unroll
+            for (int n = 0; n < 2; ++n) xv[mm][bj][n] = *(const f32x4_t*)(ob + (unsigned)((ai * 128 + wr * 64 + (mb + mm) * 16 + fr) * DM + cb + bj * 128 + n * 4));
+#pragma unroll
+        for (int mm = 0; mm < EPI_MB; ++mm) {
+          const int m = mb + mm, rl = ai * 128 + wr * 64 + m * 16 + fr; float q = 0.f;
+#pragma unroll
+          for (int bj = 0; bj < 2; ++bj)
+#pragma unroll
+            for (int n = 0; n < 2; ++n) {
+              const f32x4_t h2 = xv[mm][bj][n] + gt[bj][n] * acc[ai][bj][m][n];
+              q += h2.x * h2.x + h2.y * h2.y + h2.z * h2.z + h2.w * h2.w;
+              h[ai][m][bj][n] = h2;
+            }
+          q += __shfl_xor(q, 16); q += __shfl_xor(q, 32); if (fq == 0) atomicAdd(&ssq2[r0 + rl], q);
+        }
+      }
+    asm volatile("s_waitcnt vmcnt(0)" ::: "memory");
+    __syncthreads();
+    if (threadIdx.x == 0) {
+      (void)xb_add(&bar[XB_PANEL + u.pm], 1u);
+      XB_SPIN(xb_ld(&bar[XB_PANEL + u.pm]) < (unsigned)(((DM + 255) / 256 * 256) / 256), bar);
+    }
+    __syncthreads();
+    f32x4_t gn[2][2];
+#pragma unroll
+    for (int bj = 0; bj < 2; ++bj)
+#pragma unroll
+      for (int n = 0; n < 2; ++n) gn[bj][n] = *(const f32x4_t*)(fnorm + cb + bj * 128 + n * 4);
+    float sq[2][4];
+#pragma unroll
+    for (int ai = 0; ai < 2; ++ai)
+#pragma unroll
+      for (int m = 0; m < 4; ++m) sq[ai][m] = __hip_atomic_load(&ssq2[r0 + ai * 128 + wr * 64 + m * 16 + fr], __ATOMIC_RELAXED, __HIP_MEMORY_SCOPE_AGENT);
+#pragma unroll
+    for (int ai = 0; ai < 2; ++ai)
+#pragma unroll
+      for (int m = 0; m < 4; ++m) {
+        const int rl = ai * 128 + wr * 64 + m * 16 + fr; const float rstd = rsqrtf(sq[ai][m] * (1.f / DM) + EPS);
+#pragma unroll
+        for (int bj = 0; bj < 2; ++bj)
+#pragma unroll
+          for (int n = 0; n < 2; ++n) *(f32x4_t*)(ob + (unsigned)(rl * DM + cb + bj * 128 + n * 4)) = h[ai][m][bj][n] * rstd * gn[bj][n];
+      }
+  }
+};
+#endif
+template <class Epi> __device__ __forceinline__ void run_gemm(unsigned char* lds, const bf16_t* A, int lda, const bf16_t* Bt, int ldb, int Mr, int N, int K, const Epi& E, const int rot = 0) {
+  const int G = (int)gridDim.x;
+  pg8::Gemm g{A, Bt, Mr, N, K, lda, ldb}; pg8::StaticOrder S; S.init(Mr, N, G, ((int)blockIdx.x + G - rot % G) % G);
   pg8::gemm_phase<Epi, pg8::StaticOrder, true, true>((PG8_LAS unsigned char*)lds, g, S, E);
 }
 __device__ __forceinline__ void fp_final(const Params& p) {
@@ -1080,6 +1371,7 @@
 struct WaveLds { bf16_t vt[32 * VT_LD]; float Tg[64], Te1[64], Te2[64], Tw2[64], Tden[64], Tinv[64]; int Trow[64]; float Tn[128]; };
 static_assert(sizeof(WaveLds) % 16 == 0, "per-wave LDS block alignment");
 constexpr int ST_STRIDE = 4096 + 128 + 8;
+#ifdef HOST_TEST
 __device__ __forceinline__ float wave_psum(float v, int lane) {
 #pragma unroll
   for (int d = 1; d < 64; d <<= 1) { const float o = __shfl_up(v, d); if (lane >= d) v += o; }
@@ -1090,6 +1382,25 @@
   for (int d = 1; d < 64; d <<= 1) { const float o = __shfl_up(v, d); if (lane >= d) v = fmaxf(v, o); }
   return v;
 }
+#else
+#define WDPP(v_, ident_, ctrl_, rmask_) __builtin_bit_cast(float, __builtin_amdgcn_update_dpp(__builtin_bit_cast(int, (float)(ident_)), __builtin_bit_cast(int, (v_)), (ctrl_), (rmask_), 0xF, false))
+__device__ __forceinline__ float wave_psum(float v, int) {
+  v += WDPP(v, 0.f, 0x111, 0xF); v += WDPP(v, 0.f, 0x112, 0xF); v += WDPP(v, 0.f, 0x114, 0xF); v += WDPP(v, 0.f, 0x118, 0xF);
+  v += WDPP(v, 0.f, 0x142, 0xA); v += WDPP(v, 0.f, 0x143, 0xC);
+  return v;
+}
+__device__ __forceinline__ float wave_pmax(float v, int) {
+  constexpr float NI = -3.0e38f;
+  v = fmaxf(v, WDPP(v, NI, 0x111, 0xF)); v = fmaxf(v, WDPP(v, NI, 0x112, 0xF)); v = fmaxf(v, WDPP(v, NI, 0x114, 0xF)); v = fmaxf(v, WDPP(v, NI, 0x118, 0xF));
+  v = fmaxf(v, WDPP(v, NI, 0x142, 0xA)); v = fmaxf(v, WDPP(v, NI, 0x143, 0xC));
+  return v;
+}
+#endif
+#ifdef HOST_TEST
+#define LANE63(x_) __shfl((x_), 63)
+#else
+#define LANE63(x_) __builtin_bit_cast(float, __builtin_amdgcn_readlane(__builtin_bit_cast(int, (x_)), 63))
+#endif
 __device__ __forceinline__ int crow(int r, int hi) { return (r & 3) + 8 * (r >> 2) + 4 * hi; }
 __device__ __forceinline__ bf16x8_t acc_frag(const f32x16_t& x, int s) {
   u32x4_t w = {cvtpk(x[8 * s + 0], x[8 * s + 1]), cvtpk(x[8 * s + 2], x[8 * s + 3]), cvtpk(x[8 * s + 4], x[8 * s + 5]), cvtpk(x[8 * s + 6], x[8 * s + 7])};
@@ -1120,7 +1431,7 @@
   const float ig = bf2f(pg[0]) + p.b_i[dir * ML_H + h];
   const float lf = log_sigmoid_f(bf2f(pg[ML_H]) + p.b_f[dir * ML_H + h]);
   const float bc = wave_psum(lf, lane), g = ig - bc, pm = wave_pmax(g, lane);
-  const float pm63 = __shfl(pm, 63), blast = __shfl(bc, 63), mm63 = fmaxf(m, pm63);
+  const float pm63 = LANE63(pm), blast = LANE63(bc), mm63 = fmaxf(m, pm63);
   { const bf16_t* vr = p.Pb + (size_t)mrow_l * LDP + P0_MV + h * ML_D + vs * 32;
 #pragma unroll
     for (int c = 0; c < 4; ++c) { const bf16x8_t v8 = ld_nat(vr + c * 8);
@@ -1303,7 +1614,7 @@
       for (int e = 0; e < 8; ++e) L.vt[(c * 8 + e) * VT_LD + lane] = (bf16_t)v8[e]; } }
   if (!FULL && pc_next >= 0) mlstm_prefetch<true>(p, R, b, h, dir, vs, pc_next, gt, lane);
   const float bc = wave_psum(lf, lane), g = ig - bc, pm = wave_pmax(g, lane);
-  const float pm63 = __shfl(pm, 63), blast = __shfl(bc, 63), mm63 = fmaxf(m, pm63);
+  const float pm63 = LANE63(pm), blast = LANE63(bc), mm63 = fmaxf(m, pm63);
   L.Tw2[lane] = fast_exp(g - mm63);
   MFMA_ASM_PAD();
   float qn = 0.f, expmt = 0.f;
@@ -1394,6 +1705,26 @@
   }
   WAVE_LDS_SYNC();
 }
+#ifndef HOST_TEST
+#define ML_MERGE (USE_FAST(13) && USE_FAST(4))
+#define ML_FLAG_WORD0 4096
+#define ST_STORE(p_, v_) __hip_atomic_store((p_), (v_), __ATOMIC_RELAXED, __HIP_MEMORY_SCOPE_AGENT)
+#define ST_LOAD(p_) __hip_atomic_load((p_), __ATOMIC_RELAXED, __HIP_MEMORY_SCOPE_AGENT)
+__device__ __forceinline__ void seg_publish(unsigned* bar, const int f) {
+  asm volatile("s_waitcnt vmcnt(0)" ::: "memory");
+  if ((threadIdx.x & 63) == 0) __hip_atomic_store(&bar[ML_FLAG_WORD0 + UNIFORM(f)], 1u, __ATOMIC_RELAXED, __HIP_MEMORY_SCOPE_AGENT);
+}
+__device__ __forceinline__ void seg_acquire(unsigned* bar, const int f0, const int n) {
+  unsigned* fl = bar + ML_FLAG_WORD0 + UNIFORM(f0);
+  for (int j = 0; j < n; ++j) { int sp = 0;
+    while (UNIFORM((int)xb_ld(fl + j)) == 0) { __builtin_amdgcn_s_sleep(1); if (++sp > (1 << 20)) break; } }
+  asm volatile("s_waitcnt vmcnt(0)" ::: "memory");
+}
+#else
+#define ML_MERGE false
+#define ST_STORE(p_, v_) (*(p_) = (v_))
+#define ST_LOAD(p_) (*(p_))
+#endif
 template <int PASS> __device__ __forceinline__ void mlstm_block(const Params& p, unsigned char* lds) {
   const int tid = threadIdx.x, lane = tid & 63, wid = UNIFORM(tid >> 6), r32 = lane & 31, hi = lane >> 5, grp = wid >> 2, vs = wid & 3, gt = tid & 255;
   WaveLds& L = *reinterpret_cast<WaveLds*>(lds + (size_t)wid * sizeof(WaveLds));
@@ -1413,17 +1744,20 @@
       for (int r = 0; r < 16; ++r) C[k][r] = 0.f;
     float* stbase = p.scanst + (size_t)((((b * ML_H + h) * 2 + dir) * 4 + vs)) * (NSEG - 1) * ST_STRIDE;
     if (PASS == 2) {
+#ifndef HOST_TEST
+      if (ML_MERGE) seg_acquire(p.bar, (((b * ML_H + h) * 2 + dir) * 4 + vs) * NSEG, seg);
+#endif
 #pragma unroll 1
       for (int j = 0; j < seg; ++j) {
         const float* st = stbase + (size_t)j * ST_STRIDE;
-        const float m2 = st[4096 + 128], B2 = st[4096 + 129];
+        const float m2 = ST_LOAD(st + 4096 + 128), B2 = ST_LOAD(st + 4096 + 129);
         const float mn = fmaxf(B2 + m, m2), fa = fast_exp(B2 + m - mn), fb = fast_exp(m2 - mn);
         const float* sp = st;
 #pragma unroll
         for (int k = 0; k < 4; ++k) {
 #pragma unroll
-          for (int r = 0; r < 16; ++r) { C[k][r] = fa * C[k][r] + fb * sp[lane]; sp += 64; }
-          nk[k] = fa * nk[k] + fb * st[4096 + k * 32 + r32]; }
+          for (int r = 0; r < 16; ++r) { C[k][r] = fa * C[k][r] + fb * ST_LOAD(sp + lane); sp += 64; }
+          nk[k] = fa * nk[k] + fb * ST_LOAD(st + 4096 + k * 32 + r32); }
         m = mn;
       }
       if (hi == 0) {
@@ -1448,9 +1782,12 @@
 #pragma unroll
       for (int k = 0; k < 4; ++k) {
 #pragma unroll
-        for (int r = 0; r < 16; ++r) { sp[lane] = C[k][r]; sp += 64; }
-        if (hi == 0) st[4096 + k * 32 + r32] = nk[k]; }
-      if (lane == 0) { st[4096 + 128] = m; st[4096 + 129] = bsum; }
+        for (int r = 0; r < 16; ++r) { ST_STORE(sp + lane, C[k][r]); sp += 64; }
+        if (hi == 0) ST_STORE(st + 4096 + k * 32 + r32, nk[k]); }
+      if (lane == 0) { ST_STORE(st + 4096 + 128, m); ST_STORE(st + 4096 + 129, bsum); }
+#ifndef HOST_TEST
+      if (ML_MERGE) seg_publish(p.bar, (((b * ML_H + h) * 2 + dir) * 4 + vs) * NSEG + seg);
+#endif
     }
   }
 }
@@ -1473,13 +1810,17 @@
     const int h = item % GLA_H, pc = (item / GLA_H) % NCH, dir = (item / (GLA_H * NCH)) % 2, b = item / (GLA_H * NCH * 2);
     const size_t m = (size_t)b * TB + seq_token(pc * 64 + lane, dir);
     const bf16_t* prow = p.Pb + m * LDP;
+    const int tsub = lane >> 3, tch = (lane & 7) * 8;
     { bf16x8_t qv[8], kv[8];
 #pragma unroll
-      for (int c = 0; c < 8; ++c) { qv[c] = ld_nat(prow + P1_GQ + h * GLA_DK + c * 8); kv[c] = ld_nat(prow + P1_GK + h * GLA_DK + c * 8); }
-      const bf16x8_t g0 = ld_nat(prow + P1_GA + dir * GRANK), g1 = ld_nat(prow + P1_GA + dir * GRANK + 8);
-#pragma unroll
-      for (int c = 0; c < 8; ++c) { *reinterpret_cast<bf16x8_t*>(qt + lane * 64 + c * 8) = qv[c]; *reinterpret_cast<bf16x8_t*>(kt + lane * 64 + c * 8) = kv[c]; }
-      *reinterpret_cast<bf16x8_t*>(gat + lane * GRANK) = g0; *reinterpret_cast<bf16x8_t*>(gat + lane * GRANK + 8) = g1; }
+      for (int j = 0; j < 8; ++j) { const bf16_t* pr = p.Pb + ((size_t)b * TB + seq_token(pc * 64 + j * 8 + tsub, dir)) * LDP;
+        qv[j] = ld_nat(pr + P1_GQ + h * GLA_DK + tch); kv[j] = ld_nat(pr + P1_GK + h * GLA_DK + tch); }
+      const int gsub = lane >> 1, gh = (lane & 1) * 8;
+      const bf16x8_t g0 = ld_nat(p.Pb + ((size_t)b * TB + seq_token(pc * 64 + gsub, dir)) * LDP + P1_GA + dir * GRANK + gh),
+                     g1 = ld_nat(p.Pb + ((size_t)b * TB + seq_token(pc * 64 + 32 + gsub, dir)) * LDP + P1_GA + dir * GRANK + gh);
+#pragma unroll
+      for (int j = 0; j < 8; ++j) { *reinterpret_cast<bf16x8_t*>(qt + (j * 8 + tsub) * 64 + tch) = qv[j]; *reinterpret_cast<bf16x8_t*>(kt + (j * 8 + tsub) * 64 + tch) = kv[j]; }
+      *reinterpret_cast<bf16x8_t*>(gat + gsub * GRANK + gh) = g0; *reinterpret_cast<bf16x8_t*>(gat + (32 + gsub) * GRANK + gh) = g1; }
     float wg[GRANK];
 #pragma unroll
     for (int r = 0; r < GRANK; ++r) wg[r] = p.w_gate[((size_t)dir * GRANK + r) * GK + h * GLA_DK + lane];
@@ -1498,10 +1839,10 @@
     }
     gla_ebl(p)[(((size_t)dir * NB + b) * NCH + pc) * GK + h * GLA_DK + lane] = fast_exp(bc);
     WAVE_LDS_SYNC();
-    bf16_t* Qo = gla_qp(p, dir) + m * GK + h * GLA_DK; bf16_t* Ko = gla_kp(p, dir) + m * GK + h * GLA_DK;
-#pragma unroll
-    for (int c = 0; c < 8; ++c) { *reinterpret_cast<bf16x8_t*>(Qo + c * 8) = *reinterpret_cast<const bf16x8_t*>(qt + lane * 64 + c * 8);
-      *reinterpret_cast<bf16x8_t*>(Ko + c * 8) = *reinterpret_cast<const bf16x8_t*>(kt + lane * 64 + c * 8); }
+#pragma unroll
+    for (int j = 0; j < 8; ++j) { const size_t mj = (size_t)b * TB + seq_token(pc * 64 + j * 8 + tsub, dir);
+      *reinterpret_cast<bf16x8_t*>(gla_qp(p, dir) + mj * GK + h * GLA_DK + tch) = *reinterpret_cast<const bf16x8_t*>(qt + (j * 8 + tsub) * 64 + tch);
+      *reinterpret_cast<bf16x8_t*>(gla_kp(p, dir) + mj * GK + h * GLA_DK + tch) = *reinterpret_cast<const bf16x8_t*>(kt + (j * 8 + tsub) * 64 + tch); }
     WAVE_LDS_SYNC();
   }
 }
@@ -1722,12 +2063,15 @@
       for (int r = 0; r < 16; ++r) S[k][r] = 0.f;
     float* stbase = p.scanst + (size_t)((((b * GLA_H + h) * 2 + dir) * 4 + vs)) * (NSEG - 1) * GST_STRIDE;
     if (PASS == 2) {
+#ifndef HOST_TEST
+      if (ML_MERGE) seg_acquire(p.bar + 2048, (((b * GLA_H + h) * 2 + dir) * 4 + vs) * NSEG, seg);
+#endif
 #pragma unroll 1
       for (int j = 0; j < seg; ++j) { const float* st = stbase + (size_t)j * GST_STRIDE; const float* sp = st;
 #pragma unroll
         for (int k = 0; k < 2; ++k)
 #pragma unroll
-          for (int r = 0; r < 16; ++r) { S[k][r] = st[2048 + 32 * k + crow(r, hi)] * S[k][r] + sp[lane]; sp += 64; } }
+          for (int r = 0; r < 16; ++r) { S[k][r] = ST_LOAD(st + 2048 + 32 * k + crow(r, hi)) * S[k][r] + ST_LOAD(sp + lane); sp += 64; } }
     }
     GPre R;
     if (nc > 0) { gla_prefetch(p, R, b, h, dir, c0, gt); gla_tiles_to_lds(R, Qt, Kt, gt); }
@@ -1744,8 +2088,12 @@
 #pragma unroll
       for (int k = 0; k < 2; ++k) {
 #pragma unroll
-        for (int r = 0; r < 16; ++r) { sp[lane] = S[k][r]; sp += 64; }
-        if (hi == 0) st[2048 + 32 * k + r32] = dprod[k]; } }
+        for (int r = 0; r < 16; ++r) { ST_STORE(sp + lane, S[k][r]); sp += 64; }
+        if (hi == 0) ST_STORE(st + 2048 + 32 * k + r32, dprod[k]); }
+#ifndef HOST_TEST
+      if (ML_MERGE) seg_publish(p.bar + 2048, (((b * GLA_H + h) * 2 + dir) * 4 + vs) * NSEG + seg);
+#endif
+    }
   }
 }
 }
@@ -1928,27 +2276,20 @@
   static_assert(CTX % 128 == 0, "context keys are staged 128 at a time");
   float* rpl = reinterpret_cast<float*>(lds + OFF_RPB);
   static_assert(NRPB <= NTHREADS, "bias table staging");
-#pragma unroll 1
-  for (int u = (int)blockIdx.x; u < NU; u += (int)gridDim.x) {
-    const int rp = u % (GROWS / 2), h = (u / (GROWS / 2)) % NA_H, b = u / ((GROWS / 2) * NA_H);
-    const int r = 2 * rp + (wid >> 2), cg = wid & 3, qc = cg * 16 + qi;
-    int rs = r - NA_KH / 2; rs = rs < 0 ? 0 : (rs > GROWS - NA_KH ? GROWS - NA_KH : rs);
-    int rlo = 2 * rp - NA_KH / 2; rlo = rlo < 0 ? 0 : (rlo > GROWS - NA_KH ? GROWS - NA_KH : rlo);
-    int rhi = 2 * rp + 1 - NA_KH / 2; rhi = (rhi < 0 ? 0 : (rhi > GROWS - NA_KH ? GROWS - NA_KH : rhi)) + NA_KH - 1;
-    const int nloc = (rhi - rlo + 2) / 2, nsteps = nloc + NCS;
-    int cb = cg * 16 - 8; cb = cb < 0 ? 0 : (cb > GW - 32 ? GW - 32 : cb);
-    int cs = qc - NA_KW / 2; cs = cs < 0 ? 0 : (cs > GW - NA_KW ? GW - NA_KW : cs);
-    const bf16_t* Pbb = p.Pb + (size_t)b * TB * LDP;
-    const size_t tq = (size_t)CTX + r * GW + qc;
-    bf16x8_t qf[2];
-    qf[0] = *reinterpret_cast<const bf16x8_t*>(Pbb + tq * LDP + P1_NQ + h * NA_D + 8 * g);
-    qf[1] = *reinterpret_cast<const bf16x8_t*>(Pbb + tq * LDP + P1_NQ + h * NA_D + 32 + 8 * g);
-    f32x4_t O[4];
-#pragma unroll
-    for (int dt = 0; dt < 4; ++dt) O[dt] = (f32x4_t){0.f, 0.f, 0.f, 0.f};
-    float mrun = -1e30f, lrun = 0.f;
-    static_assert(CTX / 128 + (NA_KH + 2) / 2 <= 7, "NA step unroll");
-    u32x4_t ka0, va0, kb0, vb0_, ka1, va1, kb1, vb1_, ka2, va2, kb2, vb2_, ka3, va3, kb3, vb3_;
+  int h, b, r, rs, rlo, rhi, nloc, nsteps, cb, cs; const bf16_t* Pbb; size_t tq;
+  const int cg = wid & 3, qc = cg * 16 + qi;
+#define NA_UNIT(u_) do { const int rp_ = (u_) % (GROWS / 2); h = ((u_) / (GROWS / 2)) % NA_H; b = (u_) / ((GROWS / 2) * NA_H); r = 2 * rp_ + (wid >> 2); \
+    rs = r - NA_KH / 2; rs = rs < 0 ? 0 : (rs > GROWS - NA_KH ? GROWS - NA_KH : rs); \
+    rlo = 2 * rp_ - NA_KH / 2; rlo = rlo < 0 ? 0 : (rlo > GROWS - NA_KH ? GROWS - NA_KH : rlo); \
+    rhi = 2 * rp_ + 1 - NA_KH / 2; rhi = (rhi < 0 ? 0 : (rhi > GROWS - NA_KH ? GROWS - NA_KH : rhi)) + NA_KH - 1; \
+    nloc = (rhi - rlo + 2) / 2; nsteps = nloc + NCS; \
+    cb = cg * 16 - 8; cb = cb < 0 ? 0 : (cb > GW - 32 ? GW - 32 : cb); \
+    cs = qc - NA_KW / 2; cs = cs < 0 ? 0 : (cs > GW - NA_KW ? GW - NA_KW : cs); \
+    Pbb = p.Pb + (size_t)b * TB * LDP; tq = (size_t)CTX + r * GW + qc; } while (0)
+  static_assert(CTX / 128 + (NA_KH + 2) / 2 <= 7, "NA step unroll");
+  u32x4_t ka0, va0, kb0, vb0_, ka1, va1, kb1, vb1_, ka2, va2, kb2, vb2_, ka3, va3, kb3, vb3_;
+  bf16x8_t qf[2];
+#define NA_LOADQ() do { qf[0] = *reinterpret_cast<const bf16x8_t*>(Pbb + tq * LDP + P1_NQ + h * NA_D + 8 * g); qf[1] = *reinterpret_cast<const bf16x8_t*>(Pbb + tq * LDP + P1_NQ + h * NA_D + 32 + 8 * g); } while (0)
 #define NA_LOAD(R_, s_) do { const int sl_ = (s_) < nsteps ? (s_) : nsteps - 1; \
     const int rowA_ = rlo + 2 * sl_, rowB_ = rowA_ + 1 > rhi ? rhi : rowA_ + 1; \
     const int tokA_ = sl_ < nloc ? CTX + rowA_ * GW : 128 * (sl_ - nloc), tokB_ = sl_ < nloc ? CTX + rowB_ * GW : 128 * (sl_ - nloc) + 64; \
@@ -1962,7 +2303,14 @@
       if (a0_ || a1_) na_step<2>(rpl, Kst, Vst, true, cb, r, kr0_, a0_, a1_, cs, qc, qf, O, mrun, lrun, lane); } \
     else if ((s_) < nsteps) na_step<4>(rpl, Kst, Vst, false, 0, r, 0, true, true, cs, qc, qf, O, mrun, lrun, lane); } while (0)
 #define NA_STEP(s_, cur_, nxt_, buf_, nbuf_) do { NA_LOAD(cur_, (s_) + 4); NA_COMPUTE(s_, buf_); NA_STORE(nxt_, nbuf_); __syncthreads(); } while (0)
-    NA_LOAD(0, 0); NA_LOAD(1, 1); NA_LOAD(2, 2); NA_LOAD(3, 3);
+  int u = (int)blockIdx.x;
+  if (u < NU) { NA_UNIT(u); NA_LOADQ(); NA_LOAD(0, 0); NA_LOAD(1, 1); NA_LOAD(2, 2); NA_LOAD(3, 3); }
+#pragma unroll 1
+  while (u < NU) {
+    f32x4_t O[4];
+#pragma unroll
+    for (int dt = 0; dt < 4; ++dt) O[dt] = (f32x4_t){0.f, 0.f, 0.f, 0.f};
+    float mrun = -1e30f, lrun = 0.f;
     if (tid < NRPB) rpl[tid] = p.rpb[(size_t)h * NRPB + tid];
     NA_STORE(0, 0);
     __syncthreads();
@@ -1973,44 +2321,70 @@
     NA_STEP(4, 0, 1, 0, 1);
     NA_STEP(5, 1, 2, 1, 0);
     NA_STEP(6, 2, 3, 0, 1);
+    const size_t tl0 = (size_t)r * GW + cg * 16 + 4 * g, ml0 = (size_t)b * SEQ + tl0;
+    const bf16_t* zr0 = Pbb + ((size_t)CTX + tl0) * LDP + P1_Z + BRC + h * NA_D + qi;
+    bf16_t* orow0 = p.A0 + ml0 * LDA + BRC + h * NA_D + qi;
+    bf16_t zv[4][4];
+#pragma unroll
+    for (int e = 0; e < 4; ++e)
+#pragma unroll
+      for (int dt = 0; dt < 4; ++dt) zv[e][dt] = zr0[(size_t)e * LDP + dt * 16];
+    u += (int)gridDim.x;
+    if (u < NU) { NA_UNIT(u); NA_LOADQ(); NA_LOAD(0, 0); NA_LOAD(1, 1); NA_LOAD(2, 2); NA_LOAD(3, 3); }
+    lrun += __shfl_xor(lrun, 16); lrun += __shfl_xor(lrun, 32);
+    const float invl = 1.f / lrun;
+#pragma unroll
+    for (int e = 0; e < 4; ++e) {
+      const float f = __shfl(invl, 4 * g + e);
+#pragma unroll
+      for (int dt = 0; dt < 4; ++dt) orow0[(size_t)e * LDA + dt * 16] = f2bf(O[dt][e] * f * silu_f(bf2f(zv[e][dt])));
+    }
+  }
 #undef NA_STEP
 #undef NA_COMPUTE
 #undef NA_LOAD
 #undef NA_STORE
-    lrun += __shfl_xor(lrun, 16); lrun += __shfl_xor(lrun, 32);
-    const float invl = 1.f / lrun;
-#pragma unroll
-    for (int e = 0; e < 4; ++e) {
-      const float f = __shfl(invl, 4 * g + e);
-      const size_t tl = (size_t)r * GW + cg * 16 + 4 * g + e, ml = (size_t)b * SEQ + tl;
-      const bf16_t* zr = Pbb + ((size_t)CTX + tl) * LDP + P1_Z + BRC + h * NA_D + qi;
-      bf16_t* orow = p.A0 + ml * LDA + BRC + h * NA_D + qi;
-#pragma unroll
-      for (int dt = 0; dt < 4; ++dt) orow[dt * 16] = f2bf(O[dt][e] * f * silu_f(bf2f(zr[dt * 16])));
-    }
-  }
+#undef NA_LOADQ
+#undef NA_UNIT
 }
 }
 
 __device__ __forceinline__ void fp_conv(const Params& p) {
-  constexpr int CH8 = 2 * BRB / 8;
-  for (long idx = gtid(); idx < (long)M * CH8; idx += gsize()) {
-    const int c8 = (int)(idx % CH8), m = (int)(idx / CH8), t = m % TB, j0 = c8 * 8;
-    const int lo = t < CTX ? 0 : CTX, hi = t < CTX ? CTX : TB;
-    float y[8];
-#pragma unroll
-    for (int e = 0; e < 8; ++e) y[e] = p.conv_b[j0 + e];
-#pragma unroll
-    for (int tap = 0; tap < 3; ++tap) { const int tt = t + tap - 1;
-      if (tt >= lo && tt < hi) { const bf16x8_t v = *reinterpret_cast<const bf16x8_t*>(p.Pb + (size_t)(m + tap - 1) * LDP + P0_MQ + j0);
-#pragma unroll
-        for (int e = 0; e < 8; ++e) y[e] += bf2f((bf16_t)v[e]) * p.conv_w[tap * 2 * BRB + j0 + e]; } }
-    const float sc = j0 < BRB ? 0.08838834764831845f : 1.f;
-#pragma unroll
-    for (int e = 0; e < 8; ++e) y[e] = silu_f(y[e]) * sc;
-    u32x4_t o; o.x = pk2bf(y[0], y[1]); o.y = pk2bf(y[2], y[3]); o.z = pk2bf(y[4], y[5]); o.w = pk2bf(y[6], y[7]);
-    bf16_t* dst = j0 < BRB ? p.mqc + (size_t)m * BRB + j0 : p.mkc + (size_t)m * BRB + (j0 - BRB);
-    *reinterpret_cast<u32x4_t*>(dst) = o;
+  constexpr int CH8 = 2 * BRB / 8, NB8 = 8;
+  const long g = gtid(); const int c8 = (int)(g % CH8), run = (int)(g / CH8), nrun = (int)(gsize() / CH8), j0 = c8 * 8;
+  if (nrun == 0) { if (g == 0) {   } return; }
+  const int R = (M + nrun - 1) / nrun;
+  float w[3][8], bb[8];
+#pragma unroll
+  for (int e = 0; e < 8; ++e) { bb[e] = p.conv_b[j0 + e]; w[0][e] = p.conv_w[0 * 2 * BRB + j0 + e]; w[1][e] = p.conv_w[1 * 2 * BRB + j0 + e]; w[2][e] = p.conv_w[2 * 2 * BRB + j0 + e]; }
+  const float sc = j0 < BRB ? 0.08838834764831845f : 1.f;
+  const bf16_t* src = p.Pb + P0_MQ + j0;
+  bf16_t* dst = j0 < BRB ? p.mqc + j0 : p.mkc + (j0 - BRB);
+  int r = run * R; const int rend = (r + R < M) ? r + R : M;
+  if (r >= rend) return;
+  bf16x8_t X[NB8 + 2];
+  X[0] = *reinterpret_cast<const bf16x8_t*>(src + (size_t)(r > 0 ? r - 1 : 0) * LDP);
+  X[1] = *reinterpret_cast<const bf16x8_t*>(src + (size_t)r * LDP);
+  for (; r < rend; r += NB8) {
+#pragma unroll
+    for (int i = 0; i < NB8; ++i) { const int row = r + 1 + i; X[2 + i] = *reinterpret_cast<const bf16x8_t*>(src + (size_t)(row < M ? row : M - 1) * LDP); }
+#pragma unroll
+    for (int i = 0; i < NB8; ++i) {
+      const int m = r + i;
+      if (m < rend) {
+        const int t = m % TB; const bool hasl = (t != 0) && (t != CTX), hasr = (t != CTX - 1) && (t != TB - 1);
+        float y[8];
+#pragma unroll
+        for (int e = 0; e < 8; ++e) { y[e] = bb[e] + bf2f((bf16_t)X[i + 1][e]) * w[1][e];
+          if (hasl) y[e] += bf2f((bf16_t)X[i][e]) * w[0][e];
+          if (hasr) y[e] += bf2f((bf16_t)X[i + 2][e]) * w[2][e]; }
+#pragma unroll
+        for (int e = 0; e < 8; ++e) y[e] = silu_f(y[e]) * sc;
+        u32x4_t o; o.x = pk2bf(y[0], y[1]); o.y = pk2bf(y[2], y[3]); o.z = pk2bf(y[4], y[5]); o.w = pk2bf(y[6], y[7]);
+        *reinterpret_cast<u32x4_t*>(dst + (size_t)m * BRB) = o;
+      }
+    }
+    X[0] = X[NB8]; X[1] = X[NB8 + 1];
   }
 }
 template <int LAYER> __device__ __forceinline__ void fp_comb(const Params& p) {
@@ -2046,19 +2420,45 @@
 #endif
 constexpr int NPHASE = 15;
 constexpr int DMP = (DM + 255) / 256 * 256, QWP = (QW + 255) / 256 * 256, KVWP = (KVW + 255) / 256 * 256;
+#ifdef HOST_TEST
+#define FUSE_FINAL false
+#else
+#define FUSE_FINAL (FUSE_FINAL_STATIC && (int)gridDim.x == 256)
+#endif
 constexpr bool FAST_OK = (TB % 256 == 0) && (CTX == 256) && (DM % 128 == 0) && (DM >= 256) && (QR % 128 == 0) && (KVR % 128 == 0) && (CW0 % 128 == 0) && (CW1 % 128 == 0);
+#ifndef HOST_TEST
+#define MOD_MERGE (FAST_OK && WT_OK && GV_OK && USE_FAST(0) && USE_FAST(1) && 2 * (3 * DM / 32) <= NTHREADS)
+#endif
+#ifndef HOST_TEST
+constexpr bool FUSE_FINAL_STATIC = USE_FAST(10) && USE_FAST(11) && FAST_OK && (((DM + 255) / 256 * 256) / 256 == 4) && (((MLAT / 256) * 4) % 256 == 0);
+#endif
 template <int ph> __device__ __forceinline__ void run_phase_t(const Params& p, unsigned char* lds) {
   switch (ph) {
     case 0:
       if (FAST_OK) {
-        fp_wt<0>(p.l0_w_in, nullptr, p.Wt0, DM, N0, LDP); fp_wt<1>(p.l1_w_in, nullptr, p.Wt1, DM, N1, LDP);
-        fp_wt<2>(p.l0_w_out, nullptr, p.Wo0, CW0, DM, DMP); fp_wt<2>(p.l1_w_out, nullptr, p.Wo1, CW1, DM, DMP);
-        fp_wt<2>(p.w_uq, p.q_norm, p.Wq, QR, QW, QWP); fp_wt<2>(p.w_ukv, p.kv_norm, p.Wkv, KVR, KVW, KVWP);
+        if (WT_OK) {
+          constexpr int NMOD = 2 * (3 * DM / 32); const bool modfast = USE_FAST(0) && GV_OK && (int)gridDim.x >= NMOD;
+          if (USE_FAST(0) && GV_OK) { fp_mod2(p, (float*)lds); __syncthreads(); }
+          fp_wt_tiles<0>(p, lds, (int)blockIdx.x, (int)gridDim.x, modfast ? NMOD : 0, (modfast && (int)gridDim.x == 256 && NMOD == 192 && WT_N0 >= 640) ? 3 : 0);
+          if (!(USE_FAST(6) && WT_CAN_DEFER)) fp_wt_tiles<1>(p, lds, (int)blockIdx.x, (int)gridDim.x, 0, 0);
+        }
+        else {
+          fp_wt_pair<true>(p.l0_w_in, p.l1_w_in, p.Wt0, p.Wt1, DM, N0, N1, LDP);
+          if (CW0 == CW1) fp_wt_pair<false>(p.l0_w_out, p.l1_w_out, p.Wo0, p.Wo1, CW0, DM, DM, DMP);
+          else { fp_wt<2>(p.l0_w_out, nullptr, p.Wo0, CW0, DM, DMP); fp_wt<2>(p.l1_w_out, nullptr, p.Wo1, CW1, DM, DMP); }
+          fp_wt_rev(p.w_uq, p.q_norm, p.Wq, QR, QW, QWP); fp_wt_rev(p.w_ukv, p.kv_norm, p.Wkv, KVR, KVW, KVWP);
+        }
       }
-      if (USE_FAST(0)) { fp_mod(p, (float*)lds); fp_zero(p); } else nv_mod(p);
+      if (USE_FAST(0)) { if (!(FAST_OK && WT_OK && GV_OK)) { if (GV_OK) fp_mod2(p, (float*)lds); else fp_mod(p, (float*)lds); } fp_zero(p); } else nv_mod(p);
       break;
     case 1:
-      if (USE_FAST(1)) { fp_sw(p, (float*)lds); fp_prep0(p); } else { nv_prep0(p); nv_sw(p); }
+#ifndef HOST_TEST
+      if (MOD_MERGE) {
+        if ((int)threadIdx.x < 2 * (3 * DM / 32)) { int sp = 0; while (__hip_atomic_load(&p.bar[MOD_FLAG0 + threadIdx.x], __ATOMIC_RELAXED, __HIP_MEMORY_SCOPE_AGENT) == 0u) { __builtin_amdgcn_s_sleep(1); if (++sp > (1 << 20)) break; } }
+        __syncthreads();
+      }
+#endif
+      if (USE_FAST(1)) { if (GV_OK) fp_sw2(p, (float*)lds); else fp_sw(p, (float*)lds); __syncthreads(); fp_prep0(p, (float*)lds); } else { nv_prep0(p); nv_sw(p); }
       fp_gm1(p);
       break;
     case 2:
@@ -2067,7 +2467,7 @@
       break;
     case 3:
       if (USE_FAST(3)) { run_gemm(lds, p.Pb + P0_CQ, LDP, p.Wq, QR, M, QWP, QR, EpiQ{p.qb, p.ssq_q, p.ropet});
-                         run_gemm(lds, p.Pb + P0_CKV, LDP, p.Wkv, KVR, M, KVWP, KVR, EpiKV{p.kn, p.vb, p.ssq_kv}); }
+                         run_gemm(lds, p.Pb + P0_CKV, LDP, p.Wkv, KVR, M, KVWP, KVR, EpiKV{p.kn, p.vb, p.ssq_kv}, ((M / 256) * (QWP / 256)) % (int)gridDim.x); }
       else { nv_uq(p); nv_ukv(p); }
       if (USE_FAST(12)) fp_conv(p); else nv_conv(p);
       break;
@@ -2078,7 +2478,14 @@
     case 5: if (USE_FAST(13)) scan::mlstm_block<2>(p, lds); break;
     case 6: if (USE_FAST(5)) fp_comb<0>(p); else nv_comb0(p); break;
     case 7:
-      if (USE_FAST(6)) run_gemm(lds, p.A0, LDA, p.Wo0, CW0, M, DMP, CW0, EpiOut0{p.x, p.ctx, p.modv, p.gm1, p.out, p.A1, p.ssq1});
+      if (USE_FAST(6)) {
+        run_gemm(lds, p.A0, LDA, p.Wo0, CW0, M, DMP, CW0, EpiOut0{p.x, p.ctx, p.modv, p.gm1, p.out, p.A1, p.ssq1});
+        if (FAST_OK && WT_OK && WT_CAN_DEFER) {
+          const int nwg = (M / 256) * (DMP / 256), G = (int)gridDim.x, nheavy = nwg % G, b = (int)blockIdx.x;
+          __syncthreads();
+          if (nheavy == 0) fp_wt_tiles<1>(p, lds, b, G, 0, 0); else if (b >= nheavy) fp_wt_tiles<1>(p, lds, b - nheavy, G - nheavy, 0, 0);
+        }
+      }
       else nv_out0(p);
       break;
     case 8:
@@ -2096,10 +2503,13 @@
     case 11: if (USE_FAST(8)) scan::gla_block<2>(p, lds); break;
     case 12: if (USE_FAST(9)) fp_comb<1>(p); else nv_comb1(p); break;
     case 13:
+#ifndef HOST_TEST
+      if (FUSE_FINAL) { run_gemm(lds, p.A0, LDA, p.Wo1, CW1, MLAT, DMP, CW1, EpiOut1F{p.modv, p.out, p.ssq2, p.final_norm, p.bar}); break; }
+#endif
       if (USE_FAST(10)) run_gemm(lds, p.A0, LDA, p.Wo1, CW1, MLAT, DMP, CW1, EpiOut1{p.modv, p.out, p.ssq2});
       else nv_out1(p);
       break;
-    case 14: if (USE_FAST(11)) fp_final(p); else nv_final(p); break;
+    case 14: if (FUSE_FINAL) break; if (USE_FAST(11)) fp_final(p); else nv_final(p); break;
     default: break;
   }
 }
@@ -2137,12 +2547,13 @@
 constexpr size_t WS_END0 = WS_SCAN + al256((size_t)NB * ML_H * 2 * 4 * 7 * (4096 + 128 + 8) * 4);
 constexpr bool QKV_IN_OUT = (size_t)M * (QW + 2 * BRA) * 2 <= (size_t)MLAT * DM * 4;
 constexpr size_t WS_BAR = WS_END0;
-constexpr size_t WS_BAR_BYTES = 16384;
+constexpr size_t WS_BAR_BYTES = 32768;
 constexpr size_t WS_QKV = WS_BAR + WS_BAR_BYTES;
 constexpr size_t WS_END = WS_QKV + (QKV_IN_OUT ? 0 : al256((size_t)M * (QW + 2 * BRA) * 2));
 
 __host__ __device__ inline void carve(Params& p, unsigned char* ws, float* out) {
   p.out = out;
+  p.bar = (unsigned*)(ws + WS_BAR);
   p.Pb = (bf16_t*)(ws + WS_PB); p.A0 = (bf16_t*)(ws + WS_A0); p.A1 = (bf16_t*)(ws + WS_A1);
   p.mqc = p.A1; p.mkc = p.A1 + (size_t)M * BRB;
   p.Hf = (bf16_t*)(ws + WS_H); p.Hb = p.Hf + (size_t)M * BRB;
@@ -2163,22 +2574,6 @@
 
 
 #ifndef HOST_TEST
-#define LAS __attribute__((address_space(3)))
-#define XB_TMO      128
-#define XB_XCNT(j)  (256  + 64 * (j))
-#define XB_XSUB(j)  (1280 + 64 * (j))
-#define XB_XGEN(j)  (2304 + 64 * (j))
-#define XB_TOP      3328
-#define XB_TOPGEN   3392
-#define XCD_BAR_WORDS 3456
-#define XB_SPIN_CAP (1u << 18)
-
-__device__ __forceinline__ unsigned xb_ld(unsigned* p)              { return __hip_atomic_load(p, __ATOMIC_RELAXED, __HIP_MEMORY_SCOPE_AGENT); }
-__device__ __forceinline__ unsigned xb_add(unsigned* p, unsigned v) { return __hip_atomic_fetch_add(p, v, __ATOMIC_RELAXED, __HIP_MEMORY_SCOPE_AGENT); }
-__device__ __forceinline__ unsigned xb_xcc_id() { return (unsigned)__builtin_amdgcn_s_getreg((3 << 11) | 20) & 0xFu; }
-#define XB_SPIN(cond, bar) do { unsigned _sp = 0; while (cond) { __builtin_amdgcn_s_sleep(1); \
-    if ((++_sp & 255u) == 0u) { if (xb_ld(&(bar)[XB_TMO])) break; if (_sp > XB_SPIN_CAP) { atomicAdd(&(bar)[XB_TMO], 1u); break; } } } } while (0)
-
 struct XcdBarrier {
     unsigned* bar; unsigned x;
     volatile LAS unsigned* st;
@@ -2249,15 +2644,17 @@
 constexpr int LDS_BYTES = 151552;
 __global__ void __launch_bounds__(NTHREADS, 2) mega(KArgs a) {
   extern __shared__ __attribute__((aligned(16))) unsigned char lds[];
-  cg::grid_group grid = cg::this_grid();
   volatile LAS unsigned* bst = (volatile LAS unsigned*)((LAS unsigned char*)lds + (LDS_BYTES - 64));
   if (threadIdx.x < 2) bst[threadIdx.x] = 0u;
-  __syncthreads();
+  if (blockIdx.x == 0) { unsigned* bw = (unsigned*)(a.ws + WS_BAR); for (int i = threadIdx.x; i < (int)(WS_BAR_BYTES / 4); i += NTHREADS) bw[i] = 0u; }
+  asm volatile("s_waitcnt vmcnt(0) lgkmcnt(0)" ::: "memory");
+  cg::this_grid().sync();
   const XcdBarrier bar = xcd_barrier_post((unsigned*)(a.ws + WS_BAR), bst);
 #ifndef DUPMASK
 #define DUPMASK 0
 #endif
-#define PHASE(k) if (a.ph_lo <= (k) && (k) < a.ph_hi) { if ((DUPMASK >> (k)) & 1) { phase_scoped<k>(a, lds); xcd_barrier(bar); } phase_scoped<k>(a, lds); if ((k) + 1 < a.ph_hi) { if ((k) == 0) { asm volatile("s_waitcnt vmcnt(0) lgkmcnt(0)" ::: "memory"); grid.sync(); } else xcd_barrier(bar); } }
+#define PH_NOSEAM ((MOD_MERGE ? 1u : 0u) | (ML_MERGE ? (1u << 4) : 0u) | ((ML_MERGE && USE_FAST(8)) ? (1u << 10) : 0u))
+#define PHASE(k) if (a.ph_lo <= (k) && (k) < a.ph_hi) { if ((DUPMASK >> (k)) & 1) { phase_scoped<k>(a, lds); xcd_barrier(bar); } phase_scoped<k>(a, lds); if ((k) + 1 < a.ph_hi) { if ((PH_NOSEAM >> (k)) & 1u) __syncthreads(); else xcd_barrier(bar); } }
   PHASE(0) PHASE(1) PHASE(2) PHASE(3) PHASE(4) PHASE(5) PHASE(6) PHASE(7) PHASE(8) PHASE(9) PHASE(10) PHASE(11) PHASE(12) PHASE(13) PHASE(14)
 #undef PHASE
 }
@@ -2275,10 +2672,9 @@
     if (n_in != 28 || ws_size < WS_END || out_size != MLAT * DM || per_cu < 1) { fprintf(stderr, "kernel_launch: unexpected shapes / workspace; nothing launched\n"); grid = -1; }
   }
   if (grid < 0) return;
-  if (hipMemsetAsync((unsigned char*)d_ws + WS_BAR, 0, WS_BAR_BYTES, stream) != hipSuccess) { fprintf(stderr, "kernel_launch: memset of the barrier words failed\n"); return; }
   KArgs a{};
   for (int i = 0; i < 28; ++i) a.in[i] = (const float*)d_in[i];
-  a.out = (float*)d_out; a.ws = (unsigned char*)d_ws; a.ph_lo = 0; a.ph_hi = NPHASE;
+  a.out = (float*)d_out; a.ws = (unsigned char*)d_ws; a.ph_lo = 0; a.ph_hi = (FUSE_FINAL_STATIC && grid == 256) ? NPHASE - 1 : NPHASE;
   void* args[] = {&a};
   hipError_t e = hipLaunchCooperativeKernel((const void*)mega, dim3(grid), dim3(NTHREADS), args, LDS_BYTES, stream);
   if (e != hipSuccess) fprintf(stderr, "cooperative launch failed: %s (grid %d)\n", hipGetErrorString(e), grid);
```

New measurement: 2.051 ms. 8.9% less time.
